# Kernel optimization log

Hardware: AMD Instinct MI355X
Metric: run time of the kernel (lower is better)

## Reference

```python
"""Hybrid decoder trunk: DEPTH pre-RMSNorm residual layers, each with
  (1) a parallel token-mixing block: one combined input projection feeds
      a differential-attention branch (T5 relative bias) and a forgetting-attention
      branch (FoX cumulative log-forget bias). Each branch is projected to D_MODEL,
      the two are merged by per-channel sigmoid gates computed from the same
      normalised input, then one output projection.
  (2) a PEER product-key expert-retrieval channel mixer (16384 single-neuron experts).
A final RMSNorm is applied at the end.
Input x: (BATCH, SEQ, D_MODEL) float32. Output: (BATCH, SEQ, D_MODEL).
"""
import math
import jax, jax.numpy as jnp
from jax import lax
import numpy as np

D_MODEL = 1024
BATCH = 8
SEQ = 2048
DEPTH = 2

HEAD_DIM = 64
N_DIFF_HEADS = 4
DIFF_V_DIM = 2 * HEAD_DIM
DIFF_QK = N_DIFF_HEADS * 2 * HEAD_DIM
DIFF_WIDTH = N_DIFF_HEADS * DIFF_V_DIM
N_FOX_HEADS = 8
FOX_WIDTH = N_FOX_HEADS * HEAD_DIM
N_BUCKETS = 32
MAX_DISTANCE = 128
Q_BLOCK = 128
N_KEYS = 128
N_EXPERTS = N_KEYS * N_KEYS
PEER_HEADS = 8
PEER_TOPK = 16
PEER_QDIM = 256
PEER_HALF = PEER_QDIM // 2
TOKEN_BLOCK = 128
EPS = 1e-6
IN_SIZES = (DIFF_QK, DIFF_QK, DIFF_WIDTH, FOX_WIDTH, FOX_WIDTH, FOX_WIDTH, N_FOX_HEADS, D_MODEL, D_MODEL)
IN_WIDTH = sum(IN_SIZES)


def rms_norm(x, g):
    xf = x.astype(jnp.float32)
    y = xf * lax.rsqrt(jnp.mean(xf * xf, axis=-1, keepdims=True) + EPS)
    return (y * g.astype(jnp.float32)).astype(x.dtype)


def t5_bucket(dist):
    n = jnp.maximum(dist, 0)
    max_exact = N_BUCKETS // 2
    nf = jnp.maximum(n, 1).astype(jnp.float32)
    large = max_exact + (jnp.log(nf / max_exact) / math.log(MAX_DISTANCE / max_exact)
                         * (N_BUCKETS - max_exact)).astype(jnp.int32)
    large = jnp.minimum(large, N_BUCKETS - 1)
    return jnp.where(n < max_exact, n, large)


def diff_attention(q, k, v, rel_bias, lam, lam_init, subln_g):
    B, S = q.shape[0], q.shape[1]
    scale = HEAD_DIM ** -0.5
    lf = lam.astype(jnp.float32)
    lam_full = jnp.exp(jnp.sum(lf[0] * lf[1])) - jnp.exp(jnp.sum(lf[2] * lf[3])) + lam_init
    outs = []
    for blk in range(S // Q_BLOCK):
        q0 = blk * Q_BLOCK
        end = q0 + Q_BLOCK
        logits = jnp.einsum('bqhmd,bkhmd->bhmqk', q[:, q0:end], k[:, :end]).astype(jnp.float32) * scale
        dist = (q0 + jnp.arange(Q_BLOCK))[:, None] - jnp.arange(end)[None, :]
        bias = jnp.transpose(rel_bias[t5_bucket(dist)], (2, 0, 1))[:, None]
        logits = jnp.where(dist >= 0, logits + bias.astype(jnp.float32), -jnp.inf)
        probs = jax.nn.softmax(logits, axis=-1)
        weights = probs[:, :, 0] - lam_full * probs[:, :, 1]
        outs.append(jnp.einsum('bhqk,bkhd->bqhd', weights.astype(v.dtype), v[:, :end]))
    o = jnp.concatenate(outs, axis=1)
    o = rms_norm(o, subln_g) * (1.0 - lam_init)
    return o.reshape(B, S, DIFF_WIDTH)


def forgetting_attention(q, k, v, f_logit):
    B, S = q.shape[0], q.shape[1]
    scale = HEAD_DIM ** -0.5
    c = jnp.swapaxes(jnp.cumsum(jax.nn.log_sigmoid(f_logit.astype(jnp.float32)), axis=1), 1, 2)
    outs = []
    for blk in range(S // Q_BLOCK):
        q0 = blk * Q_BLOCK
        end = q0 + Q_BLOCK
        logits = jnp.einsum('bqhd,bkhd->bhqk', q[:, q0:end], k[:, :end]).astype(jnp.float32) * scale
        decay = c[:, :, q0:end, None] - c[:, :, None, :end]
        dist = (q0 + jnp.arange(Q_BLOCK))[:, None] - jnp.arange(end)[None, :]
        logits = jnp.where(dist >= 0, logits + decay, -jnp.inf)
        probs = jax.nn.softmax(logits, axis=-1)
        outs.append(jnp.einsum('bhqk,bkhd->bqhd', probs.astype(v.dtype), v[:, :end]))
    return jnp.concatenate(outs, axis=1).reshape(B, S, FOX_WIDTH)


def peer_ffn(h, w_query, sub_keys, expert_u, expert_v):
    B, S, D = h.shape
    T = B * S
    t = h.reshape(T, D)
    q = (t @ w_query).reshape(T, PEER_HEADS, 2, PEER_HALF)
    s = jnp.einsum('thpd,pnd->thpn', q, sub_keys).astype(jnp.float32)
    top_s, top_i = lax.top_k(s, PEER_TOPK)
    cand_s = (top_s[:, :, 0, :, None] + top_s[:, :, 1, None, :]).reshape(T, PEER_HEADS, PEER_TOPK * PEER_TOPK)
    cand_i = (top_i[:, :, 0, :, None] * N_KEYS + top_i[:, :, 1, None, :]).reshape(T, PEER_HEADS, PEER_TOPK * PEER_TOPK)
    best_s, best_pos = lax.top_k(cand_s, PEER_TOPK)
    experts = jnp.take_along_axis(cand_i, best_pos, axis=-1).reshape(T, PEER_HEADS * PEER_TOPK)
    gates = jax.nn.softmax(best_s, axis=-1).reshape(T, PEER_HEADS * PEER_TOPK)
    nblk = T // TOKEN_BLOCK

    def expert_block(args):
        tb, eb, gb = args
        act = jax.nn.gelu(jnp.einsum('td,ted->te', tb, expert_u[eb]).astype(jnp.float32), approximate=False)
        return jnp.einsum('te,ted->td', (gb * act).astype(tb.dtype), expert_v[eb])

    out = lax.map(expert_block, (t.reshape(nblk, TOKEN_BLOCK, D),
                                 experts.reshape(nblk, TOKEN_BLOCK, -1),
                                 gates.reshape(nblk, TOKEN_BLOCK, -1)))
    return out.reshape(B, S, D)


def setup_inputs(seed: int = 0) -> dict:
    key = jax.random.key(seed)
    ks = jax.random.split(key, 17)
    nrm = lambda k, shape, scale: jax.random.normal(k, shape, jnp.float32) * scale
    return {
        "x": nrm(ks[0], (BATCH, SEQ, D_MODEL), 1.0),
        "norm1_g": 1.0 + nrm(ks[1], (DEPTH, D_MODEL), 0.02),
        "w_in": nrm(ks[2], (DEPTH, D_MODEL, IN_WIDTH), D_MODEL ** -0.5),
        "b_forget": 2.0 + nrm(ks[3], (DEPTH, N_FOX_HEADS), 0.1),
        "diff_lambda": nrm(ks[4], (DEPTH, 4, HEAD_DIM), 0.1),
        "diff_subln_g": 1.0 + nrm(ks[5], (DEPTH, DIFF_V_DIM), 0.02),
        "w_diff_o": nrm(ks[6], (DEPTH, DIFF_WIDTH, D_MODEL), DIFF_WIDTH ** -0.5),
        "w_fox_o": nrm(ks[7], (DEPTH, FOX_WIDTH, D_MODEL), FOX_WIDTH ** -0.5),
        "w_out": nrm(ks[8], (DEPTH, D_MODEL, D_MODEL), D_MODEL ** -0.5),
        "norm2_g": 1.0 + nrm(ks[9], (DEPTH, D_MODEL), 0.02),
        "w_query": nrm(ks[10], (DEPTH, D_MODEL, PEER_HEADS * PEER_QDIM), D_MODEL ** -0.5),
        "sub_keys": nrm(ks[11], (DEPTH, 2, N_KEYS, PEER_HALF), PEER_HALF ** -0.5),
        "expert_u": nrm(ks[12], (DEPTH, N_EXPERTS, D_MODEL), D_MODEL ** -0.5),
        "expert_v": nrm(ks[13], (DEPTH, N_EXPERTS, D_MODEL), (PEER_HEADS * PEER_TOPK) ** -0.5),
        "rel_bias": nrm(ks[14], (N_BUCKETS, N_DIFF_HEADS), 0.5),
        "final_norm_g": 1.0 + nrm(ks[15], (D_MODEL,), 0.02),
    }


def reference(x, norm1_g, w_in, b_forget, diff_lambda, diff_subln_g, w_diff_o, w_fox_o, w_out,
              norm2_g, w_query, sub_keys, expert_u, expert_v, rel_bias, final_norm_g):
    B, S, D = x.shape
    split_points = np.cumsum(IN_SIZES)[:-1].tolist()
    for layer in range(DEPTH):
        lam_init = 0.8 - 0.6 * math.exp(-0.3 * layer)
        h = rms_norm(x, norm1_g[layer])
        proj = h @ w_in[layer]
        dq, dk, dv, fq, fk, fv, ff, ga, gb = jnp.split(proj, split_points, axis=-1)
        y_diff = diff_attention(dq.reshape(B, S, N_DIFF_HEADS, 2, HEAD_DIM),
                                dk.reshape(B, S, N_DIFF_HEADS, 2, HEAD_DIM),
                                dv.reshape(B, S, N_DIFF_HEADS, DIFF_V_DIM),
                                rel_bias, diff_lambda[layer], lam_init, diff_subln_g[layer])
        y_fox = forgetting_attention(fq.reshape(B, S, N_FOX_HEADS, HEAD_DIM),
                                     fk.reshape(B, S, N_FOX_HEADS, HEAD_DIM),
                                     fv.reshape(B, S, N_FOX_HEADS, HEAD_DIM),
                                     ff + b_forget[layer])
        merged = jax.nn.sigmoid(ga) * (y_diff @ w_diff_o[layer]) + jax.nn.sigmoid(gb) * (y_fox @ w_fox_o[layer])
        x = x + merged @ w_out[layer]
        x = x + peer_ffn(rms_norm(x, norm2_g[layer]), w_query[layer], sub_keys[layer],
                         expert_u[layer], expert_v[layer])
    return rms_norm(x, final_norm_g)
```

## Files before the change

kernel.hip:

```cpp
#include <hip/hip_runtime.h>
#include <hip/hip_cooperative_groups.h>
#include <cstdio>
#include <cstdint>
#include <math.h>
namespace cg = cooperative_groups;
namespace pg8 {
#define PG8_LAS __attribute__((address_space(3)))
typedef unsigned short bf16_t;
typedef short bf16x8 __attribute__((ext_vector_type(8)));
typedef float f32x4 __attribute__((ext_vector_type(4)));
typedef unsigned u32x4 __attribute__((ext_vector_type(4)));
constexpr int BM = 256, BK = 64, HALF = 128, HTB = HALF * BK * 2  , STAGE_BYTES = 8 * HTB, NXCD = 8, WGM = 8;

__host__ __device__ __forceinline__ int lds_byte(int r, int c) { const int st = (r >> 4) * 2 + (c >> 5), rr = r & 15, cc = c & 31, ob = rr * 64 + cc * 2; return st * 1024 + (ob ^ (((ob >> 9) & 1) << 5)); }
__host__ __device__ __forceinline__ void stage_rc(int b, int& R, int& C) { const int st = b / 1024, sb = b % 1024, swz = sb ^ (((sb >> 9) & 1) << 5); R = (st >> 1) * 16 + swz / 64; C = (st & 1) * 32 + (swz % 64) / 2; }
__host__ __device__ __forceinline__ int perm32(int rho) { const int n = rho >> 4, i = rho & 15; return 8 * (i >> 2) + 4 * n + (i & 3); }

struct Unit { int pm, pn; };
struct Gemm { const bf16_t* A; const bf16_t* Bt; int M, N, K; };

struct StaticOrder {
    int nM, nN, nwg, G, c;
    __host__ __device__ void init(int M, int N, int G_, int c_) { nM = M / BM; nN = N / BM; nwg = nM * nN; G = G_; c = c_; }
    __host__ __device__ bool next(int i, Unit& u) const {
        const long L = (long)i * G + c; if (L >= nwg) return false;
        int wgid = (int)L; { const int q = nwg / NXCD, r = nwg % NXCD, xcd = wgid % NXCD, off = wgid / NXCD; wgid = (xcd < r ? xcd * (q + 1) : r * (q + 1) + (xcd - r) * q) + off; }
        const int nig = WGM * nN, gid = wgid / nig, fm = gid * WGM, gsz = (nM - fm) < WGM ? (nM - fm) : WGM;
        u.pm = fm + ((wgid % nig) % gsz); u.pn = (wgid % nig) / gsz; return true;
    }
    __device__ __forceinline__ void a_ready(const Unit&) const {}
    __device__ __forceinline__ void done(const Unit&) const {}
};

__device__ __forceinline__ unsigned cvt_pk_bf16(float lo, float hi) { unsigned r; asm volatile("v_cvt_pk_bf16_f32 %0, %1, %2" : "=v"(r) : "v"(lo), "v"(hi)); return r; }
typedef float f32x2 __attribute__((ext_vector_type(2)));
__device__ __forceinline__ f32x2 gelu_pk(f32x2 v) {
    const f32x2 av = __builtin_elementwise_abs(v), d = av * 0.2316418882f + 1.0f;
    f32x2 t; t.x = __builtin_amdgcn_rcpf(d.x); t.y = __builtin_amdgcn_rcpf(d.y);
    f32x2 q = t * 0.5307027145f + (-0.7265760135f); q = q * t + 0.7107068705f; q = q * t + (-0.142248368f); q = q * t + 0.127414796f; q = q * t;
    const f32x2 s = (v * v) * (-0.72134752044f);
    f32x2 e; e.x = __builtin_amdgcn_exp2f(s.x); e.y = __builtin_amdgcn_exp2f(s.y);
    const f32x2 m = v * (q * e), r = v - m;
    f32x2 o; o.x = v.x < 0.f ? m.x : r.x; o.y = v.y < 0.f ? m.y : r.y; return o;
}

template <int ACT  > struct EpiBf16 {
    static constexpr bool PERM = true, AFTER_DRAIN = false; static_assert(ACT == 0 || ACT == 1, "EpiBf16: ACT is 0 (none) or 1 (gelu_pk)");
    bf16_t* O; int ldc; const float* bias; int split_cols; size_t split_stride; float scale0;
    __device__ __forceinline__ void operator()(const f32x4 (&acc)[2][2][4][2], const Unit& u, int wr, int wc, int fr, int fq) const {
        const int row0 = u.pm * BM + wr * 64 + fr; int colt = u.pn * BM; bf16_t* base = O;
        float sc = 1.f; if (split_cols) { const int t = colt / split_cols; base += (size_t)t * split_stride; colt -= t * split_cols; if (t == 0) sc = scale0; }
        const int col0 = colt + wc * 32 + 8 * fq, bcol0 = u.pn * BM + wc * 32 + 8 * fq;
        f32x4 bv[2][2];
#pragma unroll
        for (int bj = 0; bj < 2; ++bj)
#pragma unroll
            for (int n = 0; n < 2; ++n) bv[bj][n] = bias ? *(const f32x4*)(bias + bcol0 + bj * HALF + 4 * n) : (f32x4){0.f, 0.f, 0.f, 0.f};
#pragma unroll
        for (int ai = 0; ai < 2; ++ai)
#pragma unroll
            for (int m = 0; m < 4; ++m) { bf16_t* rowp = base + (size_t)(row0 + ai * HALF + m * 16) * ldc + col0;
#pragma unroll
                for (int bj = 0; bj < 2; ++bj) { f32x4 v0 = acc[ai][bj][m][0] + bv[bj][0], v1 = acc[ai][bj][m][1] + bv[bj][1];
                    if (ACT == 1) { f32x2 a = gelu_pk((f32x2){v0[0], v0[1]}), b = gelu_pk((f32x2){v0[2], v0[3]}), c = gelu_pk((f32x2){v1[0], v1[1]}), d = gelu_pk((f32x2){v1[2], v1[3]});
                        v0 = (f32x4){a.x, a.y, b.x, b.y}; v1 = (f32x4){c.x, c.y, d.x, d.y}; }
                    v0 = v0 * sc; v1 = v1 * sc; u32x4 w; w.x = cvt_pk_bf16(v0[0], v0[1]); w.y = cvt_pk_bf16(v0[2], v0[3]); w.z = cvt_pk_bf16(v1[0], v1[1]); w.w = cvt_pk_bf16(v1[2], v1[3]);
                    *(u32x4*)(rowp + bj * HALF) = w; } }
    }
};
template <class Epi, class Sched, bool ALIGN_EPI = false, bool SP2 = false>
__device__ __forceinline__ void gemm_phase(PG8_LAS unsigned char* lds, const Gemm g, const Sched& S, const Epi& E, const int tid_in) {
    int tid_ = tid_in; asm volatile("" : "+v"(tid_));
    const int tid = tid_, wid = __builtin_amdgcn_readfirstlane(tid >> 6), lane = tid & 63, wr = wid >> 2, wc = wid & 3, fr = lane & 15, fq = lane >> 4;
    const int K = g.K, nt = K / BK;
    unsigned voffA[2], voffB[2];
#pragma unroll
    for (int i = 0; i < 2; ++i) { int R, C; stage_rc(tid * 16 + i * 8192, R, C); const int Rb = Epi::PERM ? ((R & ~31) + perm32(R & 31)) : R;
        voffA[i] = (unsigned)(R * K + C) * 2u; voffB[i] = (unsigned)(Rb * K + C) * 2u; }
    const size_t kstep = (size_t)(BK * 2);
    const size_t hstep = (size_t)HALF * K * 2;
    const size_t tstep = 2 * hstep;
    const unsigned ldsw = (unsigned)wid * 1024u;
    const int aoff = lds_byte(wr * 64 + fr, fq * 8), boff = lds_byte(wc * 32 + fr, fq * 8);
#define PG8_SA(b, h) (((b) * 2 + (h)) * HTB)
#define PG8_SB(b, h) ((4 + (b) * 2 + (h)) * HTB)
#define PG8_STAGE(bufoff, gbase, voff) do { _Pragma("unroll") for (int _i = 0; _i < 2; ++_i) \
        __builtin_amdgcn_global_load_lds((const unsigned*)((const char*)(gbase) + (voff)[_i]), (PG8_LAS unsigned*)(lds + (bufoff) + ldsw + _i * 8192), 16, 0, 0); } while (0)
#define PG8_LDA(dst, b, h) do { _Pragma("unroll") for (int m = 0; m < 4; ++m) _Pragma("unroll") for (int k = 0; k < 2; ++k) dst[m][k] = *(const PG8_LAS bf16x8*)(lds + PG8_SA(b, h) + aoff + m * 2048 + k * 1024); } while (0)
#define PG8_LDB(dst, b, h) do { _Pragma("unroll") for (int n = 0; n < 2; ++n) _Pragma("unroll") for (int k = 0; k < 2; ++k) dst[n][k] = *(const PG8_LAS bf16x8*)(lds + PG8_SB(b, h) + boff + n * 2048 + k * 1024); } while (0)
#define PG8_MMA(ai, bj, At, Bt) do { __builtin_amdgcn_s_setprio(1); _Pragma("unroll") for (int m = 0; m < 4; ++m) _Pragma("unroll") for (int n = 0; n < 2; ++n) _Pragma("unroll") for (int k = 0; k < 2; ++k) \
        acc[ai][bj][m][n] = __builtin_amdgcn_mfma_f32_16x16x32_bf16(Bt[n][k], At[m][k], acc[ai][bj][m][n], 0, 0, 0); __builtin_amdgcn_s_setprio(0); } while (0)
#define PG8_WAIT_V(n) asm volatile("s_waitcnt vmcnt(" #n ")" ::: "memory")
#define PG8_WAIT_L(n) asm volatile("s_waitcnt lgkmcnt(" #n ")" ::: "memory")
#define PG8_BAR __builtin_amdgcn_s_barrier()
#define PG8_SCHED __builtin_amdgcn_sched_barrier(0)
    Unit cur, nxt; int ui = 0;
    if (!S.next(0, cur)) return;
    f32x4 acc[2][2][4][2];
#pragma unroll
    for (int a = 0; a < 2; ++a)
#pragma unroll
        for (int b = 0; b < 2; ++b)
#pragma unroll
            for (int m = 0; m < 4; ++m)
#pragma unroll
                for (int n = 0; n < 2; ++n) acc[a][b][m][n] = (f32x4){0.f, 0.f, 0.f, 0.f};
    bf16x8 At[4][2], B0[2][2], B1[2][2];
    const char* cA = (const char*)g.A + (size_t)cur.pm * tstep; const char* cB = (const char*)g.Bt + (size_t)cur.pn * tstep;
    S.a_ready(cur);
    if constexpr (SP2) {
        PG8_STAGE(PG8_SB(0, 0), cB, voffB); PG8_STAGE(PG8_SB(0, 1), cB + hstep, voffB); PG8_STAGE(PG8_SA(0, 0), cA, voffA); PG8_STAGE(PG8_SA(0, 1), cA + hstep, voffA);
        if (wr == 1) PG8_BAR;
        PG8_WAIT_V(2); PG8_BAR;
        PG8_STAGE(PG8_SB(1, 0), cB + kstep, voffB); PG8_STAGE(PG8_SA(1, 0), cA + kstep, voffA); PG8_STAGE(PG8_SB(1, 1), cB + hstep + kstep, voffB);
        PG8_WAIT_V(6); PG8_BAR;
    } else {
        PG8_STAGE(PG8_SB(0, 0), cB, voffB); PG8_STAGE(PG8_SA(0, 0), cA, voffA); PG8_STAGE(PG8_SB(0, 1), cB + hstep, voffB); PG8_STAGE(PG8_SA(0, 1), cA + hstep, voffA);
        if (wr == 1) PG8_BAR;
        PG8_WAIT_V(4); PG8_BAR;
        PG8_STAGE(PG8_SB(1, 0), cB + kstep, voffB); PG8_STAGE(PG8_SA(1, 0), cA + kstep, voffA); PG8_STAGE(PG8_SB(1, 1), cB + hstep + kstep, voffB);
        PG8_WAIT_V(6); PG8_BAR;
    }
    for (;;) {
        const bool has_next = S.next(ui + 1, nxt);
        const char* nA = has_next ? (const char*)g.A + (size_t)nxt.pm * tstep : cA; const char* nB = has_next ? (const char*)g.Bt + (size_t)nxt.pn * tstep : cB;
        for (int t = 0; t < nt; t += 2) {
            const bool last = (t == nt - 2);
            const char* a1 = cA + (size_t)(t + 1) * kstep;
            const char* a2 = last ? nA : cA + (size_t)(t + 2) * kstep; const char* b2 = last ? nB : cB + (size_t)(t + 2) * kstep;
            const char* a3 = a2 + kstep; const char* b3 = b2 + kstep;
            if (last && has_next) S.a_ready(nxt);
            if constexpr (SP2) {
            PG8_LDB(B0, 0, 0); PG8_LDB(B1, 0, 1); PG8_SCHED; PG8_LDA(At, 0, 0); PG8_STAGE(PG8_SA(1, 1), a1 + hstep, voffA);
            PG8_WAIT_V(8); PG8_WAIT_L(0); PG8_BAR; PG8_MMA(0, 0, At, B0); PG8_MMA(0, 1, At, B1); PG8_BAR; PG8_SCHED;
            PG8_LDA(At, 0, 1); PG8_STAGE(PG8_SB(0, 0), b2, voffB); PG8_STAGE(PG8_SB(0, 1), b2 + hstep, voffB); PG8_STAGE(PG8_SA(0, 0), a2, voffA);
            PG8_WAIT_V(8); PG8_WAIT_L(0); PG8_BAR; PG8_MMA(1, 0, At, B0); PG8_MMA(1, 1, At, B1); PG8_BAR; PG8_SCHED;
            PG8_LDB(B0, 1, 0); PG8_LDB(B1, 1, 1); PG8_SCHED; PG8_LDA(At, 1, 0); PG8_STAGE(PG8_SA(0, 1), a2 + hstep, voffA);
            PG8_WAIT_V(8); PG8_WAIT_L(0); PG8_BAR; PG8_MMA(0, 0, At, B0); PG8_MMA(0, 1, At, B1); PG8_BAR; PG8_SCHED;
            PG8_LDA(At, 1, 1); PG8_STAGE(PG8_SB(1, 0), b3, voffB); PG8_STAGE(PG8_SB(1, 1), b3 + hstep, voffB); PG8_STAGE(PG8_SA(1, 0), a3, voffA);
            PG8_WAIT_V(8); PG8_WAIT_L(0); PG8_BAR; PG8_MMA(1, 0, At, B0); PG8_MMA(1, 1, At, B1); PG8_BAR; PG8_SCHED;
            } else {
            PG8_LDB(B0, 0, 0); PG8_SCHED; PG8_LDA(At, 0, 0); PG8_STAGE(PG8_SA(1, 1), a1 + hstep, voffA);
            PG8_WAIT_L(8); PG8_BAR; PG8_WAIT_L(0); PG8_MMA(0, 0, At, B0); PG8_BAR; PG8_SCHED;
            PG8_LDB(B1, 0, 1); PG8_STAGE(PG8_SB(0, 0), b2, voffB);
            PG8_BAR; PG8_WAIT_L(0); PG8_MMA(0, 1, At, B1); PG8_BAR;
            PG8_LDA(At, 0, 1); PG8_STAGE(PG8_SA(0, 0), a2, voffA);
            PG8_BAR; PG8_WAIT_L(0); PG8_MMA(1, 0, At, B0); PG8_BAR; PG8_SCHED;
            PG8_STAGE(PG8_SB(0, 1), b2 + hstep, voffB);
            PG8_WAIT_V(6); PG8_BAR; PG8_MMA(1, 1, At, B1); PG8_BAR;
            PG8_LDB(B0, 1, 0); PG8_SCHED; PG8_LDA(At, 1, 0); PG8_STAGE(PG8_SA(0, 1), a2 + hstep, voffA);
            PG8_WAIT_L(8); PG8_BAR; PG8_WAIT_L(0); PG8_MMA(0, 0, At, B0); PG8_BAR; PG8_SCHED;
            PG8_LDB(B1, 1, 1); PG8_STAGE(PG8_SB(1, 0), b3, voffB);
            PG8_BAR; PG8_WAIT_L(0); PG8_MMA(0, 1, At, B1); PG8_BAR;
            PG8_LDA(At, 1, 1); PG8_STAGE(PG8_SA(1, 0), a3, voffA);
            PG8_BAR; PG8_WAIT_L(0); PG8_MMA(1, 0, At, B0); PG8_BAR; PG8_SCHED;
            PG8_STAGE(PG8_SB(1, 1), b3 + hstep, voffB);
            PG8_WAIT_V(6); PG8_BAR; PG8_MMA(1, 1, At, B1); PG8_BAR;
            }
        }
        if constexpr (ALIGN_EPI) { if (wr == 0) PG8_BAR; }
        if constexpr (!Epi::AFTER_DRAIN) { E(acc, cur, wr, wc, fr, fq); S.done(cur); }
        if (!has_next) break;
#pragma unroll
        for (int a = 0; a < 2; ++a)
#pragma unroll
            for (int b = 0; b < 2; ++b)
#pragma unroll
                for (int m = 0; m < 4; ++m)
#pragma unroll
                    for (int n = 0; n < 2; ++n) acc[a][b][m][n] = (f32x4){0.f, 0.f, 0.f, 0.f};
        cur = nxt; cA = nA; cB = nB; ++ui;
        if constexpr (ALIGN_EPI) { if (wr == 1) PG8_BAR; }
    }
    PG8_WAIT_V(0);
    if constexpr (!ALIGN_EPI) { if (wr == 0) PG8_BAR; }
    PG8_BAR;
    if constexpr (Epi::AFTER_DRAIN) { E.fused(acc, cur, wr, wc, fr, fq, lds, wid, lane); S.done(cur); }
#undef PG8_SA
#undef PG8_SB
#undef PG8_STAGE
#undef PG8_LDA
#undef PG8_LDB
#undef PG8_MMA
#undef PG8_WAIT_V
#undef PG8_WAIT_L
#undef PG8_BAR
#undef PG8_SCHED
}
}
#define GAS __attribute__((address_space(1)))
#define LAS __attribute__((address_space(3)))
typedef unsigned short bf16_t;
typedef unsigned v4u __attribute__((ext_vector_type(4)));
typedef float f32x4 __attribute__((ext_vector_type(4)));
typedef short bf16x8 __attribute__((ext_vector_type(8)));
#define LDS_WAIT() asm volatile("s_waitcnt lgkmcnt(0)" ::: "memory")
#define VM_WAIT() asm volatile("s_waitcnt vmcnt(0)" ::: "memory")
__device__ __forceinline__ float bf2f(bf16_t v) { return __uint_as_float((uint32_t)v << 16); }
__device__ __forceinline__ unsigned f2bf(float f) { unsigned u = __builtin_bit_cast(unsigned, f); return (u + 0x7fffu + ((u >> 16) & 1u)) >> 16; }
__device__ __forceinline__ unsigned pk2(float lo, float hi) { return f2bf(lo) | (f2bf(hi) << 16); }
#define DPP_F(s, ctrl) __builtin_bit_cast(float, __builtin_amdgcn_update_dpp(0, __builtin_bit_cast(int, s), ctrl, 0xF, 0xF, false))
__device__ __forceinline__ float sum32(float v) {
    v += DPP_F(v, 0xB1); v += DPP_F(v, 0x4E); v += DPP_F(v, 0x141); v += DPP_F(v, 0x140);
    v += __builtin_bit_cast(float, __builtin_amdgcn_ds_swizzle(__builtin_bit_cast(int, v), 0x401F));
    return v;
}
__device__ __forceinline__ float max32(float v) {
    v = fmaxf(v, DPP_F(v, 0xB1)); v = fmaxf(v, DPP_F(v, 0x4E)); v = fmaxf(v, DPP_F(v, 0x141)); v = fmaxf(v, DPP_F(v, 0x140));
    v = fmaxf(v, __builtin_bit_cast(float, __builtin_amdgcn_ds_swizzle(__builtin_bit_cast(int, v), 0x401F)));
    return v;
}
__device__ __forceinline__ float wave_sum(float v) {
    v = sum32(v);
    return __builtin_bit_cast(float, __builtin_amdgcn_readlane(__builtin_bit_cast(int, v), 0)) + __builtin_bit_cast(float, __builtin_amdgcn_readlane(__builtin_bit_cast(int, v), 32));
}
__device__ __forceinline__ float wave_max(float v) {
    v = max32(v);
    return fmaxf(__builtin_bit_cast(float, __builtin_amdgcn_readlane(__builtin_bit_cast(int, v), 0)), __builtin_bit_cast(float, __builtin_amdgcn_readlane(__builtin_bit_cast(int, v), 32)));
}
__device__ __forceinline__ float bperm_f(int srclane, float v) { return __builtin_bit_cast(float, __builtin_amdgcn_ds_bpermute(srclane << 2, __builtin_bit_cast(int, v))); }
__device__ __forceinline__ int bperm_i(int srclane, int v) { return __builtin_amdgcn_ds_bpermute(srclane << 2, v); }
#define XB_TMO      128
#define XB_XCNT(j)  (256  + 64 * (j))
#define XB_XSUB(j)  (1280 + 64 * (j))
#define XB_XGEN(j)  (2304 + 64 * (j))
#define XB_TOP      3328
#define XB_TOPGEN   3392
#define XCD_BAR_WORDS 3456
#define XB_SPIN_CAP (1u << 24)

__device__ __forceinline__ unsigned xb_ld(unsigned* p)              { return __hip_atomic_load(p, __ATOMIC_RELAXED, __HIP_MEMORY_SCOPE_AGENT); }
__device__ __forceinline__ unsigned xb_add(unsigned* p, unsigned v) { return __hip_atomic_fetch_add(p, v, __ATOMIC_RELAXED, __HIP_MEMORY_SCOPE_AGENT); }
__device__ __forceinline__ unsigned xb_xcc_id() { return (unsigned)__builtin_amdgcn_s_getreg((3 << 11) | 20) & 0xFu; }
#define XB_SPIN(cond, bar) do { unsigned _sp = 0; while (cond) { __builtin_amdgcn_s_sleep(1); \
    if ((++_sp & 255u) == 0u) { if (xb_ld(&(bar)[XB_TMO])) break; if (_sp > XB_SPIN_CAP) { atomicAdd(&(bar)[XB_TMO], 1u); break; } } } } while (0)

struct XcdBarrier {
    unsigned* bar; unsigned x;
    volatile LAS unsigned* st;
};

__device__ __forceinline__ XcdBarrier xcd_barrier_post(unsigned* bar, volatile LAS unsigned* st, const int tid) {
    XcdBarrier b; b.bar = bar; b.x = xb_xcc_id(); b.st = st;
    if (tid == 0) (void)xb_add(&bar[XB_XCNT(b.x)], 1u);
    return b;
}
__device__ __forceinline__ void xcd_barrier_complete(unsigned* bar, unsigned x, unsigned& nloc, unsigned& nx) {
    const unsigned G = gridDim.x * gridDim.y * gridDim.z;
    unsigned sum, cnt, mine, sp = 0u;
    for (;;) {
        sum = 0u; cnt = 0u; mine = 0u;
#pragma unroll
        for (unsigned j = 0; j < 16; ++j) { const unsigned c = xb_ld(&bar[XB_XCNT(j)]); sum += c; cnt += (c > 0u) ? 1u : 0u; mine = (j == x) ? c : mine; }
        if (sum == G) break;
        __builtin_amdgcn_s_sleep(1);
        if ((++sp & 255u) == 0u) { if (xb_ld(&bar[XB_TMO])) break; if (sp > XB_SPIN_CAP) { atomicAdd(&bar[XB_TMO], 1u); break; } }
    }
    nloc = mine > 0u ? mine : 1u; nx = cnt > 0u ? cnt : 1u;
}

__device__ __forceinline__ void xcd_barrier(const XcdBarrier& b, const int tid) {
    asm volatile("s_waitcnt vmcnt(0)" ::: "memory");
    __syncthreads();
    if (tid == 0) {
        unsigned* bar = b.bar;
        __builtin_amdgcn_s_waitcnt(0);
        unsigned nloc = b.st[0], nx = b.st[1];
        if (nloc == 0u) { xcd_barrier_complete(bar, b.x, nloc, nx); b.st[0] = nloc; b.st[1] = nx; }
        const unsigned old = xb_add(&bar[XB_XSUB(b.x)], 1u);
        const unsigned gen = old / nloc;
        if (old + 1u == (gen + 1u) * nloc) {
            __builtin_amdgcn_fence(__ATOMIC_RELEASE, "agent");
            asm volatile("s_waitcnt vmcnt(0)" ::: "memory");
            const unsigned og = xb_add(&bar[XB_TOP], 1u);
            const unsigned tg = og / nx;
            if (og + 1u == (tg + 1u) * nx) xb_add(&bar[XB_TOPGEN], 1u);
            else XB_SPIN(xb_ld(&bar[XB_TOPGEN]) == tg, bar);
            __builtin_amdgcn_fence(__ATOMIC_ACQUIRE, "agent");
            xb_add(&bar[XB_XGEN(b.x)], 1u);
            asm volatile("s_waitcnt vmcnt(0)" ::: "memory");
        } else {
            XB_SPIN(xb_ld(&bar[XB_XGEN(b.x)]) == gen, bar);
            __builtin_amdgcn_fence(__ATOMIC_ACQUIRE, "agent");
            asm volatile("s_waitcnt vmcnt(0)" ::: "memory");
        }
    }
    __syncthreads();
}
constexpr int D = 1024, NB = 8, S = 2048, T = NB * S, DEPTH = 2, INW = 5128, NEXP = 16384;
constexpr int NPROJ = 5120;
constexpr float EPS = 1e-6f;
constexpr float LOG2E = 1.4426950408889634f;
constexpr float C2 = 0.125f * LOG2E;
constexpr int NWAVES = 8, NTHREADS = 512;
constexpr int LDS_BYTES = 147456;

constexpr size_t MiB = 1u << 20;
constexpr size_t WS_CTL = 0, CTL_ZERO_BYTES = 32 * 1024;
constexpr size_t WS_WIN = 1 * MiB;
constexpr size_t WS_WDO = 21 * MiB;
constexpr size_t WS_WFO = 23 * MiB;
constexpr size_t WS_WOUT = 25 * MiB;
constexpr size_t WS_WQ = 29 * MiB;
constexpr size_t WS_BT = 38 * MiB;
constexpr size_t WS_LOGF = 39 * MiB;
constexpr size_t WS_CUM = 39 * MiB + 512 * 1024;
constexpr size_t WS_EXP = 41 * MiB;
constexpr size_t WS_HN = 169 * MiB;
constexpr size_t WS_A = 201 * MiB;
constexpr size_t WS_MGT = WS_A, WS_MG = WS_A + 64 * MiB, WS_QP = WS_A;
constexpr size_t WS_SG = 297 * MiB;
constexpr size_t WS_SSP = 106 * MiB;
constexpr size_t WS_YD = 361 * MiB, WS_YF = 377 * MiB;
constexpr size_t WS_XR = 393 * MiB;
constexpr size_t WS_EXPI = 457 * MiB, WS_GATE = 465 * MiB;
constexpr size_t WS_END = 473 * MiB;
constexpr int CW_BAR = 4096;

struct Args {
    const float* in[16]; float* out; unsigned char* ws; int ph_lo, ph_hi;
};
struct Frame {
    LAS unsigned char* lds;
    int tid, lane, wave, gw, ngw, G, bid;
};
typedef __attribute__((address_space(4))) const unsigned char* kargp_t;
__device__ __forceinline__ kargp_t kargp() { kargp_t p = (kargp_t)__builtin_amdgcn_kernarg_segment_ptr(); asm volatile("" : "+s"(p)); return p; }
#define ARG_IN(i) (*(const float* const __attribute__((address_space(4)))*)(kargp() + 8 * (i)))
#define ARG_OUT   (*(float* const __attribute__((address_space(4)))*)(kargp() + 128))
#define ARG_WS    (*(unsigned char* const __attribute__((address_space(4)))*)(kargp() + 136))
#define ARG_PHLO  (*(const int __attribute__((address_space(4)))*)(kargp() + 144))
#define ARG_PHHI  (*(const int __attribute__((address_space(4)))*)(kargp() + 148))
static_assert(sizeof(Args) == 152, "kernarg layout: in[16] | out | ws | ph_lo | ph_hi");
template <class P> __device__ __forceinline__ P* opq(P* p) { asm volatile("" : "+s"(p)); return p; }

namespace pg8 {
struct EpiProj {
    static constexpr bool PERM = true, AFTER_DRAIN = false;
    bf16_t* qkv; bf16_t* sg;
    __device__ __forceinline__ void operator()(const f32x4 (&acc)[2][2][4][2], const Unit& u, int wr, int wc, int fr, int fq) const {
        const int row0 = u.pm * BM + wr * 64 + fr; const int ct = u.pn * BM;
        bf16_t* base; int ld, colt; bool sig; float sc = 1.f;
        if (ct < 3072) { const int t = ct >> 9; base = qkv + (size_t)t * T * 512; ld = 512; colt = ct & 511; sig = false; if (t == 0 || t == 3) sc = C2; }
        else { const int c2 = ct - 3072, t = c2 >> 10; base = sg + (size_t)t * T * 1024; ld = 1024; colt = c2 & 1023; sig = true; }
        const int col0 = colt + wc * 32 + 8 * fq;
#pragma unroll
        for (int ai = 0; ai < 2; ++ai)
#pragma unroll
            for (int m = 0; m < 4; ++m) { bf16_t* rowp = base + (size_t)(row0 + ai * HALF + m * 16) * ld + col0;
#pragma unroll
                for (int bj = 0; bj < 2; ++bj) { f32x4 v0 = acc[ai][bj][m][0], v1 = acc[ai][bj][m][1];
                    if (sig) {
#pragma unroll
                        for (int e = 0; e < 4; ++e) { v0[e] = __builtin_amdgcn_rcpf(1.0f + __builtin_amdgcn_exp2f(-LOG2E * v0[e])); v1[e] = __builtin_amdgcn_rcpf(1.0f + __builtin_amdgcn_exp2f(-LOG2E * v1[e])); }
                    } else { v0 = v0 * sc; v1 = v1 * sc; }
                    u32x4 w; w.x = cvt_pk_bf16(v0[0], v0[1]); w.y = cvt_pk_bf16(v0[2], v0[3]); w.z = cvt_pk_bf16(v1[0], v1[1]); w.w = cvt_pk_bf16(v1[2], v1[3]);
                    *(GAS u32x4*)(rowp + bj * HALF) = w; } }
    }
};
__device__ __forceinline__ void unpack8(const u32x4 w, float (&f)[8]) {
    f[0] = __uint_as_float(w.x << 16); f[1] = __uint_as_float(w.x & 0xffff0000u); f[2] = __uint_as_float(w.y << 16); f[3] = __uint_as_float(w.y & 0xffff0000u);
    f[4] = __uint_as_float(w.z << 16); f[5] = __uint_as_float(w.z & 0xffff0000u); f[6] = __uint_as_float(w.w << 16); f[7] = __uint_as_float(w.w & 0xffff0000u);
}
struct EpiMerge1 {
    static constexpr bool PERM = true, AFTER_DRAIN = false;
    const bf16_t* sga; bf16_t* tmp;
    __device__ __forceinline__ void operator()(const f32x4 (&acc)[2][2][4][2], const Unit& u, int wr, int wc, int fr, int fq) const {
        const int row0 = u.pm * BM + wr * 64 + fr, col0 = u.pn * BM + wc * 32 + 8 * fq;
#pragma unroll
        for (int ai = 0; ai < 2; ++ai)
#pragma unroll
            for (int m = 0; m < 4; ++m) { const size_t off = (size_t)(row0 + ai * HALF + m * 16) * 1024 + col0;
#pragma unroll
                for (int bj = 0; bj < 2; ++bj) { float g[8]; unpack8(*(const GAS u32x4*)(sga + off + bj * HALF), g);
                    const f32x4 v0 = acc[ai][bj][m][0], v1 = acc[ai][bj][m][1];
                    u32x4 w; w.x = cvt_pk_bf16(v0[0] * g[0], v0[1] * g[1]); w.y = cvt_pk_bf16(v0[2] * g[2], v0[3] * g[3]); w.z = cvt_pk_bf16(v1[0] * g[4], v1[1] * g[5]); w.w = cvt_pk_bf16(v1[2] * g[6], v1[3] * g[7]);
                    *(GAS u32x4*)(tmp + off + bj * HALF) = w; } }
    }
};
struct EpiMerge2 {
    static constexpr bool PERM = true, AFTER_DRAIN = false;
    const bf16_t* sgb; const bf16_t* tmp; bf16_t* mg;
    __device__ __forceinline__ void operator()(const f32x4 (&acc)[2][2][4][2], const Unit& u, int wr, int wc, int fr, int fq) const {
        const int row0 = u.pm * BM + wr * 64 + fr, col0 = u.pn * BM + wc * 32 + 8 * fq;
#pragma unroll
        for (int ai = 0; ai < 2; ++ai)
#pragma unroll
            for (int m = 0; m < 4; ++m) { const size_t off = (size_t)(row0 + ai * HALF + m * 16) * 1024 + col0;
#pragma unroll
                for (int bj = 0; bj < 2; ++bj) { float g[8], t[8]; unpack8(*(const GAS u32x4*)(sgb + off + bj * HALF), g); unpack8(*(const GAS u32x4*)(tmp + off + bj * HALF), t);
                    const f32x4 a0 = acc[ai][bj][m][0], a1 = acc[ai][bj][m][1];
                    u32x4 w; w.x = cvt_pk_bf16(t[0] + g[0] * a0[0], t[1] + g[1] * a0[1]); w.y = cvt_pk_bf16(t[2] + g[2] * a0[2], t[3] + g[3] * a0[3]);
                    w.z = cvt_pk_bf16(t[4] + g[4] * a1[0], t[5] + g[5] * a1[1]); w.w = cvt_pk_bf16(t[6] + g[6] * a1[2], t[7] + g[7] * a1[3]);
                    *(GAS u32x4*)(mg + off + bj * HALF) = w; } }
    }
};
struct EpiResidSS {
    static constexpr bool PERM = true, AFTER_DRAIN = false;
    const float* xin; float* xout; bf16_t* xb; float* ssp;
    __device__ __forceinline__ void operator()(const f32x4 (&acc)[2][2][4][2], const Unit& u, int wr, int wc, int fr, int fq) const {
        const int row0 = u.pm * BM + wr * 64 + fr, col0 = u.pn * BM + wc * 32 + 8 * fq;
#pragma unroll
        for (int ai = 0; ai < 2; ++ai)
#pragma unroll
            for (int m = 0; m < 4; ++m) { const int row = row0 + ai * HALF + m * 16; const size_t off = (size_t)row * 1024 + col0; float s = 0.f;
#pragma unroll
                for (int bj = 0; bj < 2; ++bj) {
                    const f32x4 v0 = *(const GAS f32x4*)(xin + off + bj * HALF) + acc[ai][bj][m][0], v1 = *(const GAS f32x4*)(xin + off + bj * HALF + 4) + acc[ai][bj][m][1];
                    *(GAS f32x4*)(xout + off + bj * HALF) = v0; *(GAS f32x4*)(xout + off + bj * HALF + 4) = v1;
                    u32x4 w; w.x = cvt_pk_bf16(v0[0], v0[1]); w.y = cvt_pk_bf16(v0[2], v0[3]); w.z = cvt_pk_bf16(v1[0], v1[1]); w.w = cvt_pk_bf16(v1[2], v1[3]);
                    *(GAS u32x4*)(xb + off + bj * HALF) = w;
                    s += ((v0[0] * v0[0] + v0[1] * v0[1]) + (v0[2] * v0[2] + v0[3] * v0[3])) + ((v1[0] * v1[0] + v1[1] * v1[1]) + (v1[2] * v1[2] + v1[3] * v1[3])); }
                s += __builtin_bit_cast(float, __builtin_amdgcn_ds_swizzle(__builtin_bit_cast(int, s), 0x401F));
                { auto rr = __builtin_amdgcn_permlane32_swap(__builtin_bit_cast(unsigned, s), __builtin_bit_cast(unsigned, s), false, false); s = __builtin_bit_cast(float, rr[0]) + __builtin_bit_cast(float, rr[1]); }
                if (fq == 0) ((GAS float*)ssp)[(size_t)row * 16 + u.pn * 4 + wc] = s; }
    }
};
struct EpiQP {
    static constexpr bool PERM = true, AFTER_DRAIN = false;
    bf16_t* qp; const PG8_LAS float* rsl; int pm0;
    __device__ __forceinline__ void operator()(const f32x4 (&acc)[2][2][4][2], const Unit& u, int wr, int wc, int fr, int fq) const {
        const int rl0 = wr * 64 + fr, col0 = u.pn * BM + wc * 32 + 8 * fq;
        const PG8_LAS float* rs_ = rsl + (u.pm == pm0 ? 0 : 256);
#pragma unroll
        for (int ai = 0; ai < 2; ++ai)
#pragma unroll
            for (int m = 0; m < 4; ++m) { const int rl = rl0 + ai * HALF + m * 16;
                const float rs = rs_[rl];
                bf16_t* rowp = qp + (size_t)(u.pm * BM + rl) * 2048 + col0;
#pragma unroll
                for (int bj = 0; bj < 2; ++bj) { const f32x4 v0 = acc[ai][bj][m][0] * rs, v1 = acc[ai][bj][m][1] * rs;
                    u32x4 w; w.x = cvt_pk_bf16(v0[0], v0[1]); w.y = cvt_pk_bf16(v0[2], v0[3]); w.z = cvt_pk_bf16(v1[0], v1[1]); w.w = cvt_pk_bf16(v1[2], v1[3]);
                    *(GAS u32x4*)(rowp + bj * HALF) = w; } }
    }
};
}

__device__ __forceinline__ void p0_transpose_item(const float* W, int ldw, int K, int Nd, int skip_from, int skip, bf16_t* WT, LAS float* scr, int item, int lane, const float* kscale = nullptr) {
    const int nblk = Nd / 32, kb = item / nblk, nb = item % nblk, k0 = 64 * kb, n0 = 32 * nb;
    const int s0 = n0 + (n0 >= skip_from ? skip : 0);
    float wv_[32];
    const GAS float* Wg = (const GAS float*)W + (size_t)(k0 + (lane >> 5)) * ldw + s0 + (lane & 31);
#pragma unroll
    for (int i = 0; i < 32; ++i) wv_[i] = Wg[(size_t)(2 * i) * ldw];
    if (kscale) {
        const GAS float* ks = (const GAS float*)kscale + k0 + (lane >> 5);
#pragma unroll
        for (int i = 0; i < 32; ++i) wv_[i] *= ks[2 * i];
    }
#pragma unroll
    for (int i = 0; i < 32; ++i) scr[(2 * i + (lane >> 5)) * 33 + (lane & 31)] = wv_[i];
    LDS_WAIT(); asm volatile("" ::: "memory");
    const int c = lane & 7;
#pragma unroll
    for (int j = 0; j < 4; ++j) { const int n = (lane >> 3) + 8 * j; const LAS float* s = scr + (8 * c) * 33 + n;
        v4u o; o.x = pk2(s[0 * 33], s[1 * 33]); o.y = pk2(s[2 * 33], s[3 * 33]); o.z = pk2(s[4 * 33], s[5 * 33]); o.w = pk2(s[6 * 33], s[7 * 33]);
        *(GAS v4u*)(WT + (size_t)(n0 + n) * K + k0 + 8 * c) = o; }
    LDS_WAIT(); asm volatile("" ::: "memory");
}
__device__ __forceinline__ void ph_prologue(Frame& F) {
    unsigned char* ws = ARG_WS;
    LAS float* scr = (LAS float*)(F.lds + F.wave * 16384);
    constexpr int I_IN = (D / 64) * (NPROJ / 32), I_DO = (512 / 64) * (D / 32), I_OUT = (D / 64) * (D / 32), I_Q = (D / 64) * (2048 / 32);
    constexpr int PER_L = I_IN + 2 * I_DO + I_OUT + I_Q;
    for (int it = F.gw; it < DEPTH * PER_L; it += F.ngw) {
        const int l = it / PER_L; int r = it % PER_L;
        if (r < I_IN) { p0_transpose_item(ARG_IN(2) + (size_t)l * D * INW, INW, D, NPROJ, 3072, 8, (bf16_t*)(ws + WS_WIN + (size_t)l * 10 * MiB), scr, r, F.lane); continue; } r -= I_IN;
        if (r < I_DO) { p0_transpose_item(ARG_IN(6) + (size_t)l * 512 * D, D, 512, D, 1 << 30, 0, (bf16_t*)(ws + WS_WDO + (size_t)l * MiB), scr, r, F.lane); continue; } r -= I_DO;
        if (r < I_DO) { p0_transpose_item(ARG_IN(7) + (size_t)l * 512 * D, D, 512, D, 1 << 30, 0, (bf16_t*)(ws + WS_WFO + (size_t)l * MiB), scr, r, F.lane); continue; } r -= I_DO;
        if (r < I_OUT) { p0_transpose_item(ARG_IN(8) + (size_t)l * D * D, D, D, D, 1 << 30, 0, (bf16_t*)(ws + WS_WOUT + (size_t)l * 2 * MiB), scr, r, F.lane); continue; } r -= I_OUT;
        p0_transpose_item(ARG_IN(10) + (size_t)l * D * 2048, 2048, D, 2048, 1 << 30, 0, (bf16_t*)(ws + WS_WQ + (size_t)l * 4 * MiB), scr, r, F.lane, ARG_IN(9) + l * D);
    }
    if (F.bid == 0) {
        float* tab = (float*)(ws + WS_BT); const float* rel_bias = ARG_IN(14);
        for (int i = F.tid; i < 4 * 129; i += NTHREADS) {
            const int h = i / 129, d = i % 129; int bucket;
            if (d < 16) bucket = d;
            else { const int large = 16 + (int)(logf((float)d / 16.0f) / 2.0794415416798357f * 16.0f); bucket = large < 31 ? large : 31; }
            tab[i] = rel_bias[bucket * 4 + h] * LOG2E;
        }
    }
}

__device__ __forceinline__ void ph_rmsnorm(Frame& F, const float* xp_, const float* gp_, bf16_t* outp_, const float* wffp_, const float* bfgp_, float* logfp_) {
    const int lane = F.lane;
    const GAS float* x = (const GAS float*)xp_; const GAS f32x4* gr = (const GAS f32x4*)gp_; GAS bf16_t* out = (GAS bf16_t*)outp_;
    const GAS float* wff = (const GAS float*)wffp_; const GAS float* bfg = (const GAS float*)bfgp_; GAS float* logf = (GAS float*)logfp_;
    LAS float* wl = (LAS float*)F.lds;
    for (int k = F.tid; k < D; k += NTHREADS) {
        const f32x4 w0 = *(const GAS f32x4*)(wff + (size_t)k * INW + 3072), w1 = *(const GAS f32x4*)(wff + (size_t)k * INW + 3076);
        wl[0 * D + k] = w0[0]; wl[1 * D + k] = w0[1]; wl[2 * D + k] = w0[2]; wl[3 * D + k] = w0[3]; wl[4 * D + k] = w1[0]; wl[5 * D + k] = w1[1]; wl[6 * D + k] = w1[2]; wl[7 * D + k] = w1[3];
    }
    __syncthreads();
    f32x4 nx[4];
    if (F.gw < T) {
#pragma unroll
        for (int j = 0; j < 4; ++j) nx[j] = ((const GAS f32x4*)(x + (size_t)F.gw * D))[j * 64 + lane];
    }
    for (int row = F.gw; row < T; row += F.ngw) {
        f32x4 v[4]; float ss = 0.f;
#pragma unroll
        for (int j = 0; j < 4; ++j) { v[j] = nx[j]; ss += (v[j][0] * v[j][0] + v[j][1] * v[j][1]) + (v[j][2] * v[j][2] + v[j][3] * v[j][3]); }
        if (row + F.ngw < T) {
#pragma unroll
            for (int j = 0; j < 4; ++j) nx[j] = ((const GAS f32x4*)(x + (size_t)(row + F.ngw) * D))[j * 64 + lane];
        }
        ss = wave_sum(ss);
        const float rs = rsqrtf(ss * (1.0f / D) + EPS);
#pragma unroll
        for (int j = 0; j < 4; ++j) v[j] = v[j] * gr[j * 64 + lane] * rs;
#pragma unroll
        for (int j = 0; j < 4; ++j) { typedef unsigned u32x2_ __attribute__((ext_vector_type(2))); u32x2_ o; o[0] = pk2(v[j][0], v[j][1]); o[1] = pk2(v[j][2], v[j][3]); *(GAS u32x2_*)(out + (size_t)row * D + (j * 64 + lane) * 4) = o; }
        float a[8];
#pragma unroll
        for (int hh = 0; hh < 8; ++hh) { float s = 0.f;
#pragma unroll
            for (int j = 0; j < 4; ++j) { const f32x4 w = *(const LAS f32x4*)(wl + hh * D + (j * 64 + lane) * 4); s += (v[j][0] * w[0] + v[j][1] * w[1]) + (v[j][2] * w[2] + v[j][3] * w[3]); }
            a[hh] = wave_sum(s); }
        if (lane < 8) {
            float f = lane == 0 ? a[0] : lane == 1 ? a[1] : lane == 2 ? a[2] : lane == 3 ? a[3] : lane == 4 ? a[4] : lane == 5 ? a[5] : lane == 6 ? a[6] : a[7];
            f += bfg[lane];
            logf[(size_t)row * 8 + lane] = fminf(f, 0.f) - log1pf(expf(-fabsf(f)));
        }
    }
    __syncthreads();
}
__device__ __forceinline__ void ph_cumsum(Frame& F, const float* logfp_, float* cump_) {
    const int lane = F.lane;
    const GAS float* logf = (const GAS float*)logfp_; GAS float* cum = (GAS float*)cump_;
    for (int task = F.gw; task < 64; task += F.ngw) {
        const int b = task >> 3, hh = task & 7;
        float v[32];
#pragma unroll
        for (int i = 0; i < 32; ++i) v[i] = logf[((size_t)(b * S + lane * 32 + i)) * 8 + hh];
#pragma unroll
        for (int i = 1; i < 32; ++i) v[i] += v[i - 1];
        float tot = v[31];
#pragma unroll
        for (int o = 1; o < 64; o <<= 1) { const float n = bperm_f(lane - o, tot); if (lane >= o) tot += n; }
        const float base = tot - v[31];
        GAS float* cp = cum + (size_t)task * S + lane * 32;
#pragma unroll
        for (int i = 0; i < 32; i += 4) { f32x4 o4 = {(v[i] + base) * LOG2E, (v[i + 1] + base) * LOG2E, (v[i + 2] + base) * LOG2E, (v[i + 3] + base) * LOG2E}; *(GAS f32x4*)(cp + i) = o4; }
    }
}
namespace att {
typedef float f32x16 __attribute__((ext_vector_type(16)));
typedef short s16x4 __attribute__((ext_vector_type(4)));
typedef short v4i16_t __attribute__((ext_vector_type(4)));
typedef unsigned u32x4 __attribute__((ext_vector_type(4)));
typedef float f32x2_t __attribute__((ext_vector_type(2))); typedef __bf16 bf16x2_t __attribute__((ext_vector_type(2)));
__device__ __forceinline__ int crow(int r, int hi) { return (r & 3) + 8 * (r >> 2) + 4 * hi; }
__device__ __forceinline__ unsigned cvtpk(float lo, float hi) { f32x2_t v = {lo, hi}; bf16x2_t b = __builtin_convertvector(v, bf16x2_t); return __builtin_bit_cast(unsigned, b); }
__device__ __forceinline__ void glds16(const void* gsrc, unsigned lds_dst) { unsigned keep;
    asm volatile("s_mov_b32 %0, m0\n\ts_mov_b32 m0, %2\n\ts_nop 0\n\tglobal_load_lds_dwordx4 %1, off\n\ts_mov_b32 m0, %0" : "=&s"(keep) : "v"(gsrc), "s"(lds_dst) : "memory"); }
__device__ __forceinline__ void glds16s(const void* gbase  , unsigned voff, unsigned lds_dst) { unsigned keep;
    asm volatile("s_mov_b32 %0, m0\n\ts_mov_b32 m0, %3\n\ts_nop 0\n\tglobal_load_lds_dwordx4 %1, %2\n\ts_mov_b32 m0, %0" : "=&s"(keep) : "v"(voff), "s"(gbase), "s"(lds_dst) : "memory"); }
#define ATT_WAIT_BAR() asm volatile("s_waitcnt vmcnt(0) lgkmcnt(0)\n\ts_barrier" ::: "memory")
#define ATT_MFMA(a, b, c) __builtin_amdgcn_mfma_f32_32x32x16_bf16(a, b, c, 0, 0, 0)
__device__ __forceinline__ s16x4 vtr(const LAS unsigned char* p) { return __builtin_bit_cast(s16x4, __builtin_amdgcn_ds_read_tr16_b64_v4i16((LAS v4i16_t*)p)); }
#define FX_SBAR() __builtin_amdgcn_sched_barrier(0)
#define FX_PIN(x) asm volatile("" : "+v"(x))
#define FX_WAIT_BAR(N) asm volatile("s_waitcnt vmcnt(" #N ") lgkmcnt(0)\n\ts_barrier" ::: "memory")
#define FX_MX3(a, b, c) __builtin_fmaxf(__builtin_fmaxf((a), (b)), (c))
__device__ __forceinline__ unsigned fx_cvtpk(float lo, float hi) { unsigned r; asm("v_cvt_pk_bf16_f32 %0, %1, %2" : "=v"(r) : "v"(lo), "v"(hi)); return r; }
__device__ __forceinline__ float fx_rowmax(const f32x16& p0, const f32x16& p1) {
    float a = FX_MX3(p0[0], p0[1], p1[0]), b = FX_MX3(p0[2], p0[3], p1[1]); a = FX_MX3(a, p1[2], p1[3]);
#pragma unroll
    for (int r = 4; r < 16; r += 4) { a = FX_MX3(a, p0[r], p0[r + 1]); b = FX_MX3(b, p0[r + 2], p0[r + 3]); a = FX_MX3(a, p1[r], p1[r + 1]); b = FX_MX3(b, p1[r + 2], p1[r + 3]); }
    float m = __builtin_fmaxf(a, b); auto rr = __builtin_amdgcn_permlane32_swap(__float_as_uint(m), __float_as_uint(m), false, false);
    return __builtin_fmaxf(__uint_as_float(rr[0]), __uint_as_float(rr[1])); }
__device__ __forceinline__ void fx_cmask(f32x16& p0, f32x16& p1, int jb, int qrel, int hi) {
    const int kb = 64 * jb + 4 * hi;
#pragma unroll
    for (int r = 0; r < 16; ++r) { const int kv = kb + (r & 3) + 8 * (r >> 2); if (kv > qrel) p0[r] = -INFINITY; if (kv + 32 > qrel) p1[r] = -INFINITY; } }

__device__ __forceinline__ void fox_unit(LAS unsigned char* lds, int tid, int b, int h, int qb, const bf16_t* Q, const bf16_t* K, const bf16_t* V, bf16_t* Y, const float* cum) {
    constexpr int QB = 256, SLOTB = 8192, LDS_K = 0, LDS_V = 3 * SLOTB, LDS_WS = 6 * SLOTB, LDS_TAB = LDS_WS + 2048, LDS_OST = LDS_TAB + 8192;
    constexpr float FTHR = 40.0f;
    int tid_ = tid; asm volatile("" : "+v"(tid_));
    const int lane = tid_ & 63, r32 = lane & 31, hi = lane >> 5, wid = __builtin_amdgcn_readfirstlane(tid_ >> 6);
    const int q0 = qb * QB, NT = (q0 + QB) / 64;
    const size_t rowbase = (size_t)b * S;
    const int hcol = h * 64;
    const bf16_t* Qw = Q + (rowbase + q0 + wid * 32) * 512 + hcol;
    const bf16_t* Kh = K + rowbase * 512 + hcol;
    const bf16_t* Vh = V + rowbase * 512 + hcol;
    const unsigned lds0 = (unsigned)(uintptr_t)lds;
    LAS float* wsf = (LAS float*)(lds + LDS_WS) + wid * 64;
    LAS float* tab = (LAS float*)(lds + LDS_TAB);
    const int qrel = wid * 32 + r32, qpos = q0 + qrel;
    const GAS float* cumg = (const GAS float*)cum;
    const bf16_t* ksrc = Kh + (size_t)(8 * wid + (lane & 7)) * 512 + (lane >> 3) * 8;
    const int vrow = lane >> 3, vslot = lane & 7;
    const int vchunk = (((vslot >> 2) ^ ((vrow >> 1) & 1)) << 2) | (vslot & 3);
    const bf16_t* vsrc = Vh + (size_t)(8 * wid + vrow) * 512 + vchunk * 8;
    const unsigned kdst = lds0 + LDS_K + wid * 1024, vdst = lds0 + LDS_V + wid * 1024;
#define FX_DMA_K(t, slot) glds16(ksrc + (size_t)(t) * 64 * 512, (unsigned)__builtin_amdgcn_readfirstlane(kdst + (slot)))
#define FX_DMA_V(t, slot) glds16(vsrc + (size_t)(t) * 64 * 512, (unsigned)__builtin_amdgcn_readfirstlane(vdst + (slot)))
    const int vq = (lane & 15) >> 2;
    const LAS unsigned char* vp0 = lds + LDS_V + ((lane >> 4) & 1) * 32 + (lane & 3) * 8 + (4 * hi + vq) * 128;
    const int vsw0 = ((vq >> 1) & 1) * 64, vsw1 = vsw0 ^ 64;
    const LAS unsigned char* kp0 = lds + LDS_K + (r32 >> 3) * 1024 + (r32 & 7) * 16 + hi * 128;
    const LAS float* cp0 = tab + 4 * hi;
    FX_DMA_K(0, 0); FX_DMA_V(0, 0); FX_DMA_K(1, SLOTB); FX_DMA_K(2, 2 * SLOTB);
    if (tid_ * 4 < q0 + QB) { const f32x4 c4 = ((const GAS f32x4*)cumg)[tid_]; ((LAS f32x4*)tab)[tid_] = (f32x4){-c4[0], -c4[1], -c4[2], -c4[3]}; }
    bf16x8 qr[4];
#pragma unroll
    for (int d0 = 0; d0 < 4; ++d0) qr[d0] = *(const GAS bf16x8*)(Qw + (size_t)r32 * 512 + d0 * 16 + hi * 8);
    float cq = cumg[qpos];
    asm volatile("" : "+v"(qr[0]), "+v"(qr[1]), "+v"(qr[2]), "+v"(qr[3]), "+v"(cq));
    float mhat = 0.f, l_reg = 0.f; f32x16 o[2]; o[0] = f32x16{}; o[1] = f32x16{};
    bool resc = false;
    f32x16 pA0, pA1, pB0, pB1; bf16x8 kf[8]; s16x4 vlo[8], vhi[8]; u32x4 pw0, pw1, pw2, pw3;
    int sl_prev = 0, sl_cur = 0, sl_next = SLOTB;
#define FX_ROT() do { sl_prev = sl_cur; sl_cur = sl_next; sl_next = (sl_next == 2 * SLOTB) ? 0 : sl_next + SLOTB; } while (0)
#define FX_EX(v) __builtin_amdgcn_exp2f((v) + nmh)
#define FX_RESC() do { if (resc) { _Pragma("unroll") for (int g_ = 0; g_ < 4; ++g_) { const f32x4 a4 = *(const LAS f32x4*)(wsf + 8 * g_ + 4 * hi); \
        _Pragma("unroll") for (int d_ = 0; d_ < 2; ++d_) { o[d_][4 * g_] *= a4[0]; o[d_][4 * g_ + 1] *= a4[1]; o[d_][4 * g_ + 2] *= a4[2]; o[d_][4 * g_ + 3] *= a4[3]; } } } } while (0)
#define FX_KLOAD2(kp, d0) do { kf[2 * (d0)] = *(const LAS bf16x8*)((kp) + (d0) * 256); kf[2 * (d0) + 1] = *(const LAS bf16x8*)((kp) + (d0) * 256 + 4096); } while (0)
#define FX_CLOAD(X0, X1, cp, g) do { const f32x4 c0_ = *(const LAS f32x4*)((cp) + 8 * (g)), c1_ = *(const LAS f32x4*)((cp) + 32 + 8 * (g)); \
        X0[4 * (g)] = c0_[0]; X0[4 * (g) + 1] = c0_[1]; X0[4 * (g) + 2] = c0_[2]; X0[4 * (g) + 3] = c0_[3]; X1[4 * (g)] = c1_[0]; X1[4 * (g) + 1] = c1_[1]; X1[4 * (g) + 2] = c1_[2]; X1[4 * (g) + 3] = c1_[3]; } while (0)
    FX_WAIT_BAR(3);
#pragma unroll
    for (int d0 = 0; d0 < 4; ++d0) FX_KLOAD2(kp0, d0);
#pragma unroll
    for (int g = 0; g < 4; ++g) FX_CLOAD(pA0, pA1, cp0, g);
    pA0 = ATT_MFMA(kf[0], qr[0], pA0); pA1 = ATT_MFMA(kf[1], qr[0], pA1); pA0 = ATT_MFMA(kf[2], qr[1], pA0); pA1 = ATT_MFMA(kf[3], qr[1], pA1);
    pA0 = ATT_MFMA(kf[4], qr[2], pA0); pA1 = ATT_MFMA(kf[5], qr[2], pA1); pA0 = ATT_MFMA(kf[6], qr[3], pA0); pA1 = ATT_MFMA(kf[7], qr[3], pA1);
    if (NT == 4) fx_cmask(pA0, pA1, 0, qrel, hi);
    { const float rm = fx_rowmax(pA0, pA1); mhat = rm + cq; const float nmh = cq - mhat;
#pragma unroll
      for (int r = 0; r < 16; ++r) { pA0[r] = FX_EX(pA0[r]); pA1[r] = FX_EX(pA1[r]); } }
    FX_WAIT_BAR(0);
    FX_DMA_K(3, 0); FX_DMA_V(1, SLOTB); FX_ROT();
#pragma unroll
    for (int d0 = 0; d0 < 4; ++d0) FX_KLOAD2(kp0 + sl_cur, d0);
#pragma unroll
    for (int g = 0; g < 4; ++g) FX_CLOAD(pB0, pB1, cp0 + 64, g);
    FX_WAIT_BAR(2);
#define FX_PKW(P, i) fx_cvtpk(P[i], P[i + 1])
#define FX_PAF(k) __builtin_bit_cast(bf16x8, pw##k)
#define FX_VFR(i) (bf16x8){vlo[i][0], vlo[i][1], vlo[i][2], vlo[i][3], vhi[i][0], vhi[i][1], vhi[i][2], vhi[i][3]}
#define FX_VRD(i) do { vlo[i] = vtr(vp_ + ((((i) >> 2) ? vsw1 : vsw0) + ((i) & 3) * 2048)); vhi[i] = vtr(vp_ + ((((i) >> 2) ? vsw1 : vsw0) + ((i) & 3) * 2048 + 1024)); } while (0)
#define FX_KRD(G, d0) do { if (G) { FX_KLOAD2(kp0 + sl_next, d0); FX_SBAR(); } } while (0)
#define FX_CRD(G, X0, X1, t, g) do { if (G) { FX_CLOAD(X0, X1, cp0 + 64 * ((t) + 1), g); FX_SBAR(); } } while (0)
#define FX_GAPA(MF, a0, a1, a2, a3, W0, W1, PW) do { MF; sacc += a0; sacc += a1; sacc += a2; sacc += a3; W0; W1; FX_PIN(PW); FX_PIN(sacc); FX_SBAR(); } while (0)
#define FX_GAPB(MF, X, i) do { MF; X[i] = FX_EX(X[i]); X[i + 1] = FX_EX(X[i + 1]); X[i + 2] = FX_EX(X[i + 2]); X[i + 3] = FX_EX(X[i + 3]); FX_PIN(X); FX_SBAR(); } while (0)
#define FX_STEP(C0, C1, P0, P1, t, MASK, GK, GV, GL) do { FX_SBAR(); \
    const LAS unsigned char* vp_ = vp0 + sl_prev; \
    FX_VRD(0); FX_SBAR(); float sacc = P0[0] + P0[1]; \
                       FX_GAPA(C0 = ATT_MFMA(kf[0], qr[0], C0), P0[2], P0[3], P0[4], P0[5],     pw0[0] = FX_PKW(P0, 0),  pw0[1] = FX_PKW(P0, 2),  pw0); \
    FX_VRD(4); FX_SBAR(); FX_GAPA(C1 = ATT_MFMA(kf[1], qr[0], C1), P0[6], P0[7], P0[8], P0[9],     pw0[2] = FX_PKW(P0, 4),  pw0[3] = FX_PKW(P0, 6),  pw0); \
    FX_VRD(1); FX_SBAR(); FX_GAPA(C0 = ATT_MFMA(kf[2], qr[1], C0),    P0[10], P0[11], P0[12], P0[13], pw1[0] = FX_PKW(P0, 8),  pw1[1] = FX_PKW(P0, 10), pw1); \
    FX_VRD(5); FX_SBAR(); FX_GAPA(C1 = ATT_MFMA(kf[3], qr[1], C1),    P0[14], P0[15], P1[0], P1[1],   pw1[2] = FX_PKW(P0, 12), pw1[3] = FX_PKW(P0, 14), pw1); \
    FX_VRD(2); FX_SBAR(); FX_GAPA(C0 = ATT_MFMA(kf[4], qr[2], C0),    P1[2], P1[3], P1[4], P1[5],     pw2[0] = FX_PKW(P1, 0),  pw2[1] = FX_PKW(P1, 2),  pw2); \
    FX_VRD(6); FX_SBAR(); FX_GAPA(C1 = ATT_MFMA(kf[5], qr[2], C1),    P1[6], P1[7], P1[8], P1[9],     pw2[2] = FX_PKW(P1, 4),  pw2[3] = FX_PKW(P1, 6),  pw2); \
    FX_VRD(3); FX_SBAR(); FX_GAPA(C0 = ATT_MFMA(kf[6], qr[3], C0),    P1[10], P1[11], P1[12], P1[13], pw3[0] = FX_PKW(P1, 8),  pw3[1] = FX_PKW(P1, 10), pw3); \
    FX_VRD(7); FX_SBAR(); FX_GAPA(C1 = ATT_MFMA(kf[7], qr[3], C1),    P1[14], P1[15], 0.f, 0.f,       pw3[2] = FX_PKW(P1, 12), pw3[3] = FX_PKW(P1, 14), pw3); \
    l_reg += sacc; \
    if (GK) FX_DMA_K((t) + 3, sl_cur); if (GV) FX_DMA_V((t) + 1, sl_next);                                \
    if (MASK) fx_cmask(C0, C1, (t) - (NT - 4), qrel, hi); \
    { const float rm = fx_rowmax(C0, C1) + (cq - mhat); resc = false;                                      \
      if (__builtin_expect(__any(rm > FTHR), 0)) { const float dl = __builtin_fmaxf(rm, 0.f); mhat += dl;     \
          const float f = __builtin_amdgcn_exp2f(-dl); l_reg *= f; if (hi == 0) wsf[r32] = f; resc = true; } } \
    const float nmh = cq - mhat; FX_SBAR(); \
    FX_CRD(GL, P0, P1, t, 0); FX_GAPB(o[0] = ATT_MFMA(FX_PAF(0), FX_VFR(0), o[0]), C0, 0);  FX_CRD(GL, P0, P1, t, 1); FX_GAPB(o[1] = ATT_MFMA(FX_PAF(0), FX_VFR(4), o[1]), C0, 4); \
    FX_KRD(GL, 0); FX_GAPB(o[0] = ATT_MFMA(FX_PAF(1), FX_VFR(1), o[0]), C0, 8);  FX_KRD(GL, 1); FX_GAPB(o[1] = ATT_MFMA(FX_PAF(1), FX_VFR(5), o[1]), C0, 12); \
    FX_KRD(GL, 2); FX_GAPB(o[0] = ATT_MFMA(FX_PAF(2), FX_VFR(2), o[0]), C1, 0);  FX_KRD(GL, 3); FX_GAPB(o[1] = ATT_MFMA(FX_PAF(2), FX_VFR(6), o[1]), C1, 4); \
    FX_CRD(GL, P0, P1, t, 2); FX_GAPB(o[0] = ATT_MFMA(FX_PAF(3), FX_VFR(3), o[0]), C1, 8);  FX_CRD(GL, P0, P1, t, 3); FX_GAPB(o[1] = ATT_MFMA(FX_PAF(3), FX_VFR(7), o[1]), C1, 12); \
    } while (0)
    int t = 1;
    for (; t + 5 < NT; t += 2) {
        FX_STEP(pB0, pB1, pA0, pA1, t, false, true, true, true);     FX_WAIT_BAR(2); FX_RESC(); FX_ROT();
        FX_STEP(pA0, pA1, pB0, pB1, t + 1, false, true, true, true); FX_WAIT_BAR(2); FX_RESC(); FX_ROT();
    }
#define FX_ENDW(tt) do { if ((tt) + 3 < NT) { FX_WAIT_BAR(2); } else if ((tt) + 2 < NT) { FX_WAIT_BAR(1); } else { FX_WAIT_BAR(0); } } while (0)
    for (; t + 1 < NT; t += 2) {
        FX_STEP(pB0, pB1, pA0, pA1, t, true, (t + 3 < NT), (t + 1 < NT), (t + 1 < NT));         FX_ENDW(t);     FX_RESC(); FX_ROT();
        FX_STEP(pA0, pA1, pB0, pB1, t + 1, true, (t + 4 < NT), (t + 2 < NT), (t + 2 < NT));     FX_ENDW(t + 1); FX_RESC(); FX_ROT();
    }
    FX_STEP(pB0, pB1, pA0, pA1, NT - 1, true, false, false, false); FX_RESC();
    { float sacc = pB0[0] + pB0[1];
#pragma unroll
      for (int r = 2; r < 16; ++r) sacc += pB0[r];
#pragma unroll
      for (int r = 0; r < 16; ++r) sacc += pB1[r];
      l_reg += sacc;
      pw0 = (u32x4){FX_PKW(pB0, 0), FX_PKW(pB0, 2), FX_PKW(pB0, 4), FX_PKW(pB0, 6)}; pw1 = (u32x4){FX_PKW(pB0, 8), FX_PKW(pB0, 10), FX_PKW(pB0, 12), FX_PKW(pB0, 14)};
      pw2 = (u32x4){FX_PKW(pB1, 0), FX_PKW(pB1, 2), FX_PKW(pB1, 4), FX_PKW(pB1, 6)}; pw3 = (u32x4){FX_PKW(pB1, 8), FX_PKW(pB1, 10), FX_PKW(pB1, 12), FX_PKW(pB1, 14)};
      const LAS unsigned char* vp_ = vp0 + sl_cur;
#pragma unroll
      for (int i = 0; i < 8; ++i) FX_VRD(i);
      o[0] = ATT_MFMA(FX_PAF(0), FX_VFR(0), o[0]); o[1] = ATT_MFMA(FX_PAF(0), FX_VFR(4), o[1]); o[0] = ATT_MFMA(FX_PAF(1), FX_VFR(1), o[0]); o[1] = ATT_MFMA(FX_PAF(1), FX_VFR(5), o[1]);
      o[0] = ATT_MFMA(FX_PAF(2), FX_VFR(2), o[0]); o[1] = ATT_MFMA(FX_PAF(2), FX_VFR(6), o[1]); o[0] = ATT_MFMA(FX_PAF(3), FX_VFR(3), o[0]); o[1] = ATT_MFMA(FX_PAF(3), FX_VFR(7), o[1]); }
    { auto rr = __builtin_amdgcn_permlane32_swap(__float_as_uint(l_reg), __float_as_uint(l_reg), false, false); l_reg = __uint_as_float(rr[0]) + __uint_as_float(rr[1]); }
    if (hi == 0) wsf[32 + r32] = 1.0f / l_reg;
    asm volatile("s_waitcnt lgkmcnt(0)" ::: "memory");
    float rli[16];
#pragma unroll
    for (int g = 0; g < 4; ++g) { const f32x4 a4 = *(const LAS f32x4*)(wsf + 32 + 8 * g + 4 * hi); rli[4 * g] = a4[0]; rli[4 * g + 1] = a4[1]; rli[4 * g + 2] = a4[2]; rli[4 * g + 3] = a4[3]; }
    LAS bf16_t* stg = (LAS bf16_t*)(lds + LDS_OST) + wid * 2048;
#pragma unroll
    for (int db = 0; db < 2; ++db)
#pragma unroll
        for (int r = 0; r < 16; ++r) stg[crow(r, hi) * 64 + db * 32 + r32] = (bf16_t)f2bf(o[db][r] * rli[r]);
    asm volatile("s_waitcnt lgkmcnt(0)" ::: "memory");
    bf16_t* Yw = Y + (rowbase + q0 + wid * 32) * 512 + hcol;
#pragma unroll
    for (int i = 0; i < 4; ++i) { const int row = i * 8 + (lane >> 3), ch = lane & 7; const u32x4 v = *(const LAS u32x4*)(stg + row * 64 + ch * 8); *(GAS u32x4*)(Yw + (size_t)row * 512 + ch * 8) = v; }
    ATT_WAIT_BAR();
#undef FX_DMA_K
#undef FX_DMA_V
#undef FX_ROT
#undef FX_EX
#undef FX_RESC
#undef FX_KLOAD2
#undef FX_CLOAD
#undef FX_PKW
#undef FX_PAF
#undef FX_VFR
#undef FX_VRD
#undef FX_KRD
#undef FX_CRD
#undef FX_ENDW
#undef FX_GAPA
#undef FX_GAPB
#undef FX_STEP
}
__device__ __forceinline__ float fx_max3(float a, float b, float c) { float r; asm("v_max3_f32 %0, %1, %2, %3" : "=v"(r) : "v"(a), "v"(b), "v"(c)); return r; }
__device__ __forceinline__ void diff_unit(LAS unsigned char* lds, int tid, int b, int h, int qb, const bf16_t* Q, const bf16_t* K, const bf16_t* V, bf16_t* Y,
                                          const float* aux  , float lam, float lnscale, const float* subg) {
    constexpr int QB = 128, SLOTB = 16384, LDS_K = 0, LDS_V = 3 * SLOTB, LDS_WS = 6 * SLOTB, LDS_TAB = LDS_WS + 2048, LDS_OST = LDS_TAB + 2048;
    constexpr float DTHR = 48.0f;
    int tid_ = tid; asm volatile("" : "+v"(tid_));
    const int lane = tid_ & 63, r32 = lane & 31, hi = lane >> 5, wid = __builtin_amdgcn_readfirstlane(tid_ >> 6);
    const int qg = wid & 3, m = wid >> 2;
    const int q0 = qb * QB, NT = (q0 + QB) / 64;
    const size_t rowbase = (size_t)b * S;
    const int hcol = h * 128;
    const bf16_t* Qw = Q + (rowbase + q0 + qg * 32) * 512 + hcol + m * 64;
    const bf16_t* Kh = K + rowbase * 512 + hcol;
    const bf16_t* Vh = V + rowbase * 512 + hcol;
    const unsigned lds0 = (unsigned)(uintptr_t)lds;
    LAS float* wsf = (LAS float*)(lds + LDS_WS) + wid * 64;
    LAS float* tab = (LAS float*)(lds + LDS_TAB);
    const int qpos = q0 + qg * 32 + r32;
    const unsigned koff = (unsigned)(((8 * wid + (lane & 7)) * 512 + (lane >> 3) * 8) * 2);
    const int vrow = lane >> 4, vslot = lane & 15;
    const int vchunk = (((vslot >> 2) ^ vrow) << 2) | (vslot & 3);
    const unsigned voff = (unsigned)(((4 * wid + vrow) * 512 + vchunk * 8) * 2);
    const unsigned kdst = lds0 + LDS_K + wid * 1024, vdst = lds0 + LDS_V + wid * 1024;
#define DF_DMA_K(t, slot) do { const bf16_t* kb_ = Kh + (size_t)(t) * 64 * 512; glds16s(kb_, koff, (unsigned)__builtin_amdgcn_readfirstlane(kdst + (slot))); glds16s(kb_ + 64, koff, (unsigned)__builtin_amdgcn_readfirstlane(kdst + (slot) + 8192u)); } while (0)
#define DF_DMA_V(t, slot) do { const bf16_t* vb_ = Vh + (size_t)(t) * 64 * 512; glds16s(vb_, voff, (unsigned)__builtin_amdgcn_readfirstlane(vdst + (slot))); glds16s(vb_ + 32 * 512, voff, (unsigned)__builtin_amdgcn_readfirstlane(vdst + (slot) + 8192u)); } while (0)
    const int vq = (lane & 15) >> 2;
    const LAS unsigned char* vp0 = lds + LDS_V + ((lane >> 4) & 1) * 32 + (lane & 3) * 8 + hi * 1024 + vq * 256;
    const LAS unsigned char* kp0 = lds + LDS_K + m * 8192 + (r32 >> 3) * 1024 + (r32 & 7) * 16 + hi * 128;
    DF_DMA_K(0, 0); DF_DMA_V(0, 0); DF_DMA_K(1, SLOTB); DF_DMA_K(2, 2 * SLOTB);
    {
        const GAS float* auxg = (const GAS float*)aux; const int i_ = tid_ - 128;
        tab[tid_] = i_ < 0 ? -INFINITY : (i_ < 128 ? auxg[i_] - auxg[128] : 0.f);
    }
    bf16x8 qr[4];
#pragma unroll
    for (int d0 = 0; d0 < 4; ++d0) qr[d0] = *(const GAS bf16x8*)(Qw + (size_t)r32 * 512 + d0 * 16 + hi * 8);
    asm volatile("" : "+v"(qr[0]), "+v"(qr[1]), "+v"(qr[2]), "+v"(qr[3]));
    float mhat = 0.f, l_reg = 0.f, fP = 1.f; f32x16 o[4];
#pragma unroll
    for (int db = 0; db < 4; ++db) o[db] = f32x16{};
    bool rescP = false, rescN = false;
    f32x16 pA0, pA1, pB0, pB1; bf16x8 kf[8]; s16x4 vlo[2][4], vhi[2][4]; u32x4 pw0, pw1, pw2, pw3;
    int sl_prev = 0, sl_cur = 0, sl_next = SLOTB;
#define DF_ROT() do { sl_prev = sl_cur; sl_cur = sl_next; sl_next = (sl_next == 2 * SLOTB) ? 0 : sl_next + SLOTB; } while (0)
#define DF_EX(v) __builtin_amdgcn_exp2f(v)
#define DF_RESC(par) do { if (rescP) { _Pragma("unroll") for (int g_ = 0; g_ < 4; ++g_) { const f32x4 a4 = *(const LAS f32x4*)(wsf + 32 * (par) + 8 * g_ + 4 * hi); \
        _Pragma("unroll") for (int d_ = 0; d_ < 4; ++d_) { o[d_][4 * g_] *= a4[0]; o[d_][4 * g_ + 1] *= a4[1]; o[d_][4 * g_ + 2] *= a4[2]; o[d_][4 * g_ + 3] *= a4[3]; } } } rescP = rescN; } while (0)
#define DF_KLOAD2(kp, d0) do { kf[2 * (d0)] = *(const LAS bf16x8*)((kp) + (d0) * 256); kf[2 * (d0) + 1] = *(const LAS bf16x8*)((kp) + (d0) * 256 + 4096); } while (0)
#define DF_CINIT(C0, C1, t) do { const LAS float* tp_ = tab + (qpos - ((t) * 64 + 4 * hi) + 128 - 59); \
        _Pragma("unroll") for (int r = 0; r < 16; ++r) { C0[r] = tp_[59 - ((r & 3) + 8 * (r >> 2))]; C1[r] = tp_[59 - 32 - ((r & 3) + 8 * (r >> 2))]; } } while (0)
#define DF_DECIDE(C0, C1, par) do { const float rm_ = fx_rowmax(C0, C1); rescN = false; float fN_ = 1.f; \
        if (__builtin_expect(__any(rm_ > DTHR), 0)) { const float dl_ = __builtin_fmaxf(rm_, 0.f); mhat += dl_; fN_ = __builtin_amdgcn_exp2f(-dl_); if (hi == 0) wsf[32 * (par) + r32] = fN_; rescN = true; } \
        fNext = fN_; } while (0)
#define DF_DECIDE2(par) do { float rm_ = mx; { auto rr_ = __builtin_amdgcn_permlane32_swap(__float_as_uint(rm_), __float_as_uint(rm_), false, false); rm_ = __builtin_fmaxf(__uint_as_float(rr_[0]), __uint_as_float(rr_[1])); } \
        rescN = false; float fN_ = 1.f; \
        if (__builtin_expect(__any(rm_ > DTHR), 0)) { const float dl_ = __builtin_fmaxf(rm_, 0.f); mhat += dl_; fN_ = __builtin_amdgcn_exp2f(-dl_); if (hi == 0) wsf[32 * (par) + r32] = fN_; rescN = true; } \
        fNext = fN_; } while (0)
    float fNext = 1.f;
    asm volatile("s_waitcnt vmcnt(6) lgkmcnt(0)\n\ts_barrier" ::: "memory");
#pragma unroll
    for (int d0 = 0; d0 < 4; ++d0) DF_KLOAD2(kp0, d0);
    if (NT <= 4) { DF_CINIT(pA0, pA1, 0); pA0 = ATT_MFMA(kf[0], qr[0], pA0); pA1 = ATT_MFMA(kf[1], qr[0], pA1); }
    else { pA0 = ATT_MFMA(kf[0], qr[0], f32x16{}); pA1 = ATT_MFMA(kf[1], qr[0], f32x16{}); }
    pA0 = ATT_MFMA(kf[2], qr[1], pA0); pA1 = ATT_MFMA(kf[3], qr[1], pA1);
    pA0 = ATT_MFMA(kf[4], qr[2], pA0); pA1 = ATT_MFMA(kf[5], qr[2], pA1); pA0 = ATT_MFMA(kf[6], qr[3], pA0); pA1 = ATT_MFMA(kf[7], qr[3], pA1);
    DF_DECIDE(pA0, pA1, 0);
#pragma unroll
    for (int r = 0; r < 16; ++r) { pA0[r] = DF_EX(pA0[r]); pA1[r] = DF_EX(pA1[r]); }
    rescP = rescN; fP = fNext;
    asm volatile("s_waitcnt vmcnt(0) lgkmcnt(0)\n\ts_barrier" ::: "memory");
    DF_DMA_K(3, 0); DF_DMA_V(1, SLOTB); DF_ROT();
#pragma unroll
    for (int d0 = 0; d0 < 4; ++d0) DF_KLOAD2(kp0 + sl_cur, d0);
    asm volatile("s_waitcnt vmcnt(4) lgkmcnt(0)\n\ts_barrier" ::: "memory");
#define DF_PKW(P, i) fx_cvtpk(P[i], P[i + 1])
#define DF_PAF(k) __builtin_bit_cast(bf16x8, pw##k)
#define DF_VFR(bf, db) (bf16x8){vlo[bf][db][0], vlo[bf][db][1], vlo[bf][db][2], vlo[bf][db][3], vhi[bf][db][0], vhi[bf][db][1], vhi[bf][db][2], vhi[bf][db][3]}
#define DF_VRD(bf, ks, i) do { if (((i) & 1) == 0) vlo[bf][(i) >> 1] = vtr(vp_ + ((((i) >> 1) ^ vq) * 64 + (ks) * 4096)); else vhi[bf][(i) >> 1] = vtr(vp_ + ((((i) >> 1) ^ vq) * 64 + (ks) * 4096 + 2048)); } while (0)
#define DF_VRD2(bf, ks, i) do { DF_VRD(bf, ks, i); DF_VRD(bf, ks, (i) + 1); FX_SBAR(); } while (0)
#define DF_KRD(G, d0) do { if (G) { DF_KLOAD2(kp0 + sl_next, d0); FX_SBAR(); } } while (0)
#define DF_GAPA(MF, a0, a1, a2, a3, W0, W1, PW) do { MF; sacc += a0; sacc += a1; sacc += a2; sacc += a3; W0; W1; FX_PIN(PW); FX_PIN(sacc); FX_SBAR(); } while (0)
#define DF_GAPB(MF, X, i) do { MF; mx = fx_max3(mx, X[i], X[i + 1]); X[i] = DF_EX(X[i]); X[i + 1] = DF_EX(X[i + 1]); FX_PIN(X); FX_PIN(mx); FX_SBAR(); } while (0)
#define DF_STEP(C0, C1, P0, P1, t, par, MASK, GK, GV, GL) do { FX_SBAR(); \
    const LAS unsigned char* vp_ = vp0 + sl_prev; \
    if (MASK) { DF_CINIT(C0, C1, t); FX_SBAR(); } \
    DF_VRD(0, 0, 0); FX_SBAR(); float sacc = P0[0] + P0[1]; float mx = -INFINITY; \
                              DF_GAPA(C0 = ATT_MFMA(kf[0], qr[0], (MASK) ? C0 : f32x16{}), P0[2], P0[3], P0[4], P0[5],     pw0[0] = DF_PKW(P0, 0),  pw0[1] = DF_PKW(P0, 2),  pw0); \
    DF_VRD(0, 0, 1); FX_SBAR(); DF_GAPA(C1 = ATT_MFMA(kf[1], qr[0], (MASK) ? C1 : f32x16{}), P0[6], P0[7], P0[8], P0[9],     pw0[2] = DF_PKW(P0, 4),  pw0[3] = DF_PKW(P0, 6),  pw0); \
    if (GK) { DF_DMA_K((t) + 3, sl_cur); FX_SBAR(); }                                                                  \
    DF_VRD(0, 0, 2); FX_SBAR(); DF_GAPA(C0 = ATT_MFMA(kf[2], qr[1], C0),    P0[10], P0[11], P0[12], P0[13], pw1[0] = DF_PKW(P0, 8),  pw1[1] = DF_PKW(P0, 10), pw1); \
    DF_VRD(0, 0, 3); FX_SBAR(); DF_GAPA(C1 = ATT_MFMA(kf[3], qr[1], C1),    P0[14], P0[15], P1[0], P1[1],   pw1[2] = DF_PKW(P0, 12), pw1[3] = DF_PKW(P0, 14), pw1); \
    if (GV) { DF_DMA_V((t) + 1, sl_next); FX_SBAR(); } \
    DF_VRD(0, 0, 4); FX_SBAR(); DF_GAPA(C0 = ATT_MFMA(kf[4], qr[2], C0),    P1[2], P1[3], P1[4], P1[5],     pw2[0] = DF_PKW(P1, 0),  pw2[1] = DF_PKW(P1, 2),  pw2); \
    DF_VRD(0, 0, 5); FX_SBAR(); DF_GAPA(C1 = ATT_MFMA(kf[5], qr[2], C1),    P1[6], P1[7], P1[8], P1[9],     pw2[2] = DF_PKW(P1, 4),  pw2[3] = DF_PKW(P1, 6),  pw2); \
    DF_VRD(0, 0, 6); FX_SBAR(); DF_GAPA(C0 = ATT_MFMA(kf[6], qr[3], C0),    P1[10], P1[11], P1[12], P1[13], pw3[0] = DF_PKW(P1, 8),  pw3[1] = DF_PKW(P1, 10), pw3); \
    DF_VRD(0, 0, 7); FX_SBAR(); DF_GAPA(C1 = ATT_MFMA(kf[7], qr[3], C1),    P1[14], P1[15], 0.f, 0.f,       pw3[2] = DF_PKW(P1, 12), pw3[3] = DF_PKW(P1, 14), pw3); \
    l_reg = (l_reg + sacc) * fP;                                                                           \
    if (__builtin_expect(!__all(mhat == 0.f), 0)) { _Pragma("unroll") for (int r = 0; r < 16; ++r) { C0[r] -= mhat; C1[r] -= mhat; } }       \
    FX_SBAR(); \
    DF_VRD2(1, 1, 0); DF_GAPB(o[0] = ATT_MFMA(DF_PAF(0), DF_VFR(0, 0), o[0]), C0, 0);   DF_VRD2(1, 1, 2); DF_GAPB(o[1] = ATT_MFMA(DF_PAF(0), DF_VFR(0, 1), o[1]), C0, 2); \
    DF_VRD2(1, 1, 4); DF_GAPB(o[2] = ATT_MFMA(DF_PAF(0), DF_VFR(0, 2), o[2]), C0, 4);   DF_VRD2(1, 1, 6); DF_GAPB(o[3] = ATT_MFMA(DF_PAF(0), DF_VFR(0, 3), o[3]), C0, 6); \
    DF_VRD2(0, 2, 0); DF_GAPB(o[0] = ATT_MFMA(DF_PAF(1), DF_VFR(1, 0), o[0]), C0, 8);   DF_VRD2(0, 2, 2); DF_GAPB(o[1] = ATT_MFMA(DF_PAF(1), DF_VFR(1, 1), o[1]), C0, 10); \
    DF_VRD2(0, 2, 4); DF_GAPB(o[2] = ATT_MFMA(DF_PAF(1), DF_VFR(1, 2), o[2]), C0, 12);  DF_VRD2(0, 2, 6); DF_GAPB(o[3] = ATT_MFMA(DF_PAF(1), DF_VFR(1, 3), o[3]), C0, 14); \
    DF_VRD2(1, 3, 0); DF_GAPB(o[0] = ATT_MFMA(DF_PAF(2), DF_VFR(0, 0), o[0]), C1, 0);   DF_VRD2(1, 3, 2); DF_GAPB(o[1] = ATT_MFMA(DF_PAF(2), DF_VFR(0, 1), o[1]), C1, 2); \
    DF_VRD2(1, 3, 4); DF_GAPB(o[2] = ATT_MFMA(DF_PAF(2), DF_VFR(0, 2), o[2]), C1, 4);   DF_VRD2(1, 3, 6); DF_GAPB(o[3] = ATT_MFMA(DF_PAF(2), DF_VFR(0, 3), o[3]), C1, 6); \
    DF_KRD(GL, 0); DF_GAPB(o[0] = ATT_MFMA(DF_PAF(3), DF_VFR(1, 0), o[0]), C1, 8);      DF_KRD(GL, 1); DF_GAPB(o[1] = ATT_MFMA(DF_PAF(3), DF_VFR(1, 1), o[1]), C1, 10); \
    DF_KRD(GL, 2); DF_GAPB(o[2] = ATT_MFMA(DF_PAF(3), DF_VFR(1, 2), o[2]), C1, 12);     DF_KRD(GL, 3); DF_GAPB(o[3] = ATT_MFMA(DF_PAF(3), DF_VFR(1, 3), o[3]), C1, 14); \
    DF_DECIDE2(par); \
    } while (0)
#define DF_WAIT_BAR(N) asm volatile("s_waitcnt vmcnt(" #N ") lgkmcnt(0)\n\ts_barrier" ::: "memory")
#define DF_AFTER(par_prev) do { DF_RESC(par_prev); fP = fNext; } while (0)
    int t = 1;
    for (; t + 5 < NT; t += 2) {
        DF_STEP(pB0, pB1, pA0, pA1, t, 1, false, true, true, true);     DF_WAIT_BAR(4); DF_AFTER(0); DF_ROT();
        DF_STEP(pA0, pA1, pB0, pB1, t + 1, 0, false, true, true, true); DF_WAIT_BAR(4); DF_AFTER(1); DF_ROT();
    }
#define DF_ENDW(tt) do { if ((tt) + 3 < NT) { DF_WAIT_BAR(4); } else if ((tt) + 2 < NT) { DF_WAIT_BAR(2); } else { DF_WAIT_BAR(0); } } while (0)
    for (; t + 1 < NT; t += 2) {
        DF_STEP(pB0, pB1, pA0, pA1, t, 1, true, (t + 3 < NT), (t + 1 < NT), (t + 1 < NT));         DF_ENDW(t);     DF_AFTER(0); DF_ROT();
        DF_STEP(pA0, pA1, pB0, pB1, t + 1, 0, true, (t + 4 < NT), (t + 2 < NT), (t + 2 < NT));     DF_ENDW(t + 1); DF_AFTER(1); DF_ROT();
    }
    if (NT == 2) DF_WAIT_BAR(0);
    DF_STEP(pB0, pB1, pA0, pA1, NT - 1, 1, true, false, false, false); DF_AFTER(0);
    { float sacc = pB0[0] + pB0[1];
#pragma unroll
      for (int r = 2; r < 16; ++r) sacc += pB0[r];
#pragma unroll
      for (int r = 0; r < 16; ++r) sacc += pB1[r];
      l_reg += sacc;
      pw0 = (u32x4){DF_PKW(pB0, 0), DF_PKW(pB0, 2), DF_PKW(pB0, 4), DF_PKW(pB0, 6)}; pw1 = (u32x4){DF_PKW(pB0, 8), DF_PKW(pB0, 10), DF_PKW(pB0, 12), DF_PKW(pB0, 14)};
      pw2 = (u32x4){DF_PKW(pB1, 0), DF_PKW(pB1, 2), DF_PKW(pB1, 4), DF_PKW(pB1, 6)}; pw3 = (u32x4){DF_PKW(pB1, 8), DF_PKW(pB1, 10), DF_PKW(pB1, 12), DF_PKW(pB1, 14)};
      const LAS unsigned char* vp_ = vp0 + sl_cur;
#pragma unroll
      for (int i = 0; i < 8; ++i) { DF_VRD(0, 0, i); DF_VRD(1, 1, i); }
      o[0] = ATT_MFMA(DF_PAF(0), DF_VFR(0, 0), o[0]); o[1] = ATT_MFMA(DF_PAF(0), DF_VFR(0, 1), o[1]); o[2] = ATT_MFMA(DF_PAF(0), DF_VFR(0, 2), o[2]); o[3] = ATT_MFMA(DF_PAF(0), DF_VFR(0, 3), o[3]);
      o[0] = ATT_MFMA(DF_PAF(1), DF_VFR(1, 0), o[0]); o[1] = ATT_MFMA(DF_PAF(1), DF_VFR(1, 1), o[1]); o[2] = ATT_MFMA(DF_PAF(1), DF_VFR(1, 2), o[2]); o[3] = ATT_MFMA(DF_PAF(1), DF_VFR(1, 3), o[3]);
      FX_SBAR();
#pragma unroll
      for (int i = 0; i < 8; ++i) { DF_VRD(0, 2, i); DF_VRD(1, 3, i); }
      o[0] = ATT_MFMA(DF_PAF(2), DF_VFR(0, 0), o[0]); o[1] = ATT_MFMA(DF_PAF(2), DF_VFR(0, 1), o[1]); o[2] = ATT_MFMA(DF_PAF(2), DF_VFR(0, 2), o[2]); o[3] = ATT_MFMA(DF_PAF(2), DF_VFR(0, 3), o[3]);
      o[0] = ATT_MFMA(DF_PAF(3), DF_VFR(1, 0), o[0]); o[1] = ATT_MFMA(DF_PAF(3), DF_VFR(1, 1), o[1]); o[2] = ATT_MFMA(DF_PAF(3), DF_VFR(1, 2), o[2]); o[3] = ATT_MFMA(DF_PAF(3), DF_VFR(1, 3), o[3]); }
    { auto rr = __builtin_amdgcn_permlane32_swap(__float_as_uint(l_reg), __float_as_uint(l_reg), false, false); l_reg = __uint_as_float(rr[0]) + __uint_as_float(rr[1]); }
    if (hi == 0) wsf[32 + r32] = (m == 1) ? lam / l_reg : 1.0f / l_reg;
    asm volatile("s_waitcnt lgkmcnt(0)" ::: "memory");
    float rli[16];
#pragma unroll
    for (int g = 0; g < 4; ++g) { const f32x4 a4 = *(const LAS f32x4*)(wsf + 32 + 8 * g + 4 * hi); rli[4 * g] = a4[0]; rli[4 * g + 1] = a4[1]; rli[4 * g + 2] = a4[2]; rli[4 * g + 3] = a4[3]; }
    ATT_WAIT_BAR();
    {
        LAS float* xch = (LAS float*)lds + qg * 4096;
        if (m == 1) {
#pragma unroll
            for (int db = 0; db < 4; ++db)
#pragma unroll
                for (int r = 0; r < 16; ++r) xch[(db * 16 + r) * 64 + lane] = o[db][r] * rli[r];
        }
        ATT_WAIT_BAR();
        if (m == 0) {
            float ss[16];
#pragma unroll
            for (int r = 0; r < 16; ++r) ss[r] = 0.f;
#pragma unroll
            for (int db = 0; db < 4; ++db)
#pragma unroll
                for (int r = 0; r < 16; ++r) { const float v = o[db][r] * rli[r] - xch[(db * 16 + r) * 64 + lane]; o[db][r] = v; ss[r] += v * v; }
#pragma unroll
            for (int r = 0; r < 16; ++r) {
                float v = ss[r];
                v = sum32(v);
                ss[r] = rsqrtf(v * (1.0f / 128.0f) + EPS) * lnscale;
            }
            LAS bf16_t* stg = (LAS bf16_t*)(lds + LDS_OST) + qg * 4096;
#pragma unroll
            for (int db = 0; db < 4; ++db) { const float gd = ((const GAS float*)subg)[db * 32 + r32];
#pragma unroll
                for (int r = 0; r < 16; ++r) stg[crow(r, hi) * 128 + db * 32 + r32] = (bf16_t)f2bf(o[db][r] * ss[r] * gd); }
            asm volatile("s_waitcnt lgkmcnt(0)" ::: "memory");
            bf16_t* Yw = Y + (rowbase + q0 + qg * 32) * 512 + hcol;
#pragma unroll
            for (int i = 0; i < 8; ++i) { const int row = i * 4 + (lane >> 4), ch = lane & 15; const u32x4 v = *(const LAS u32x4*)(stg + row * 128 + ch * 8); *(GAS u32x4*)(Yw + (size_t)row * 512 + ch * 8) = v; }
        }
    }
    ATT_WAIT_BAR();
#undef DF_DMA_K
#undef DF_DMA_V
#undef DF_ROT
#undef DF_EX
#undef DF_RESC
#undef DF_KLOAD2
#undef DF_CINIT
#undef DF_DECIDE
#undef DF_DECIDE2
#undef DF_PKW
#undef DF_PAF
#undef DF_VFR
#undef DF_VRD
#undef DF_VRD2
#undef DF_KRD
#undef DF_GAPA
#undef DF_GAPB
#undef DF_STEP
#undef DF_WAIT_BAR
#undef DF_AFTER
#undef DF_ENDW
}
}

__device__ __forceinline__ void ph_attention(Frame& F, const bf16_t* QKV, const float* BT, const float* CUM, const float* lamv, const float* subg, float lam_init, bf16_t* YD, bf16_t* YF) {
    const int vcu = (F.G % 8 == 0) ? (F.bid % 8) * (F.G / 8) + F.bid / 8 : F.bid;
    const float l01 = wave_sum(lamv[F.lane] * lamv[64 + F.lane]), l23 = wave_sum(lamv[128 + F.lane] * lamv[192 + F.lane]);
    const float lam = expf(l01) - expf(l23) + lam_init;
    for (int pi = vcu; pi < 256; pi += F.G) {
        const int bh = pi >> 3, s = pi & 7, b = bh >> 2, h = bh & 3;
        for (int k = 0; k < 2; ++k) {
            att::diff_unit(F.lds, F.tid, b, h, k == 0 ? 15 - s : s, QKV, QKV + (size_t)T * 512, QKV + (size_t)2 * T * 512, YD, BT + h * 129, lam, 1.0f - lam_init, subg);
        }
    }
    for (int pi = vcu; pi < 256; pi += F.G) {
        const int bh = pi >> 2, s = pi & 3, b = bh >> 3, h = bh & 7;
        for (int k = 0; k < 2; ++k) {
            att::fox_unit(F.lds, F.tid, b, h, k == 0 ? 7 - s : s, QKV + (size_t)3 * T * 512, QKV + (size_t)4 * T * 512, QKV + (size_t)5 * T * 512, YF, CUM + (size_t)bh * S);
        }
    }
}
namespace peer {
typedef float f32x2 __attribute__((ext_vector_type(2)));
typedef unsigned v6u __attribute__((ext_vector_type(6)));
typedef unsigned u32x2 __attribute__((ext_vector_type(2)));
typedef float v32f __attribute__((ext_vector_type(32)));
typedef float v16f __attribute__((ext_vector_type(16)));
constexpr float USCALE = 64.f, VSCALE = 23.f;
constexpr int ROWB = 768;
constexpr size_t TBL_BYTES = (size_t)NEXP * ROWB;

__device__ __forceinline__ unsigned e2m3_code(float x) {
    const float a = fminf(fabsf(x), 7.5f);
    float c = a < 2.f ? __builtin_rintf(a * 8.f) : (a < 4.f ? 16.f + __builtin_rintf((a - 2.f) * 4.f) : 24.f + __builtin_rintf((a - 4.f) * 2.f));
    return (unsigned)c | (x < 0.f ? 32u : 0u);
}
__device__ __forceinline__ void convert_chunk(const float* eu, const float* ev, unsigned char* dst, LAS unsigned char* stg, int lane, int which, size_t ch) {
    const size_t per_l = (size_t)NEXP * D / 32;
    const GAS f32x4* src = (const GAS f32x4*)(which == 0 ? eu : ev);
    const float sc = which == 0 ? USCALE : VSCALE;
    f32x4 in_[8];
#pragma unroll
    for (int k = 0; k < 8; ++k) in_[k] = src[ch * 512 + k * 64 + lane];
#pragma unroll
    for (int k = 0; k < 8; ++k) { const int pidx = k * 64 + lane; *(LAS f32x4*)(stg + pidx * 16 + (pidx >> 3) * 16) = in_[k]; }
    asm volatile("s_waitcnt lgkmcnt(0)" ::: "memory");
    const size_t i = ch * 64 + lane;
    const size_t l = i / per_l, r = i % per_l;
    v6u o;
    {
        v16f ev_, od_;
#pragma unroll
        for (int k = 0; k < 8; ++k) {
            const f32x4 v = *(const LAS f32x4*)(stg + lane * 144 + k * 16) * sc;
            ev_[2 * k] = v[0]; od_[2 * k] = v[1]; ev_[2 * k + 1] = v[2]; od_[2 * k + 1] = v[3];
        }
        o = __builtin_amdgcn_cvt_scalef32_2xpk16_fp6_f32(ev_, od_, 1.0f);
    }
    asm volatile("s_waitcnt lgkmcnt(0)" ::: "memory");
    GAS u32x2* d2 = (GAS u32x2*)(dst + (l * 2 + which) * TBL_BYTES + r * 24);
    d2[0] = (u32x2){o[0], o[1]}; d2[1] = (u32x2){o[2], o[3]}; d2[2] = (u32x2){o[4], o[5]};
}
__device__ __forceinline__ void convert_tables(Frame& F, const float* eu, const float* ev, unsigned char* dst) {
    const size_t nch = (size_t)NEXP * D / 2048;
    const size_t per_l = (size_t)NEXP * D / 32;
    const int lane = F.lane;
    LAS unsigned char* stg = F.lds + F.wave * 9216;
    for (int which = 0; which < 2; ++which) {
        const GAS f32x4* src = (const GAS f32x4*)(which == 0 ? eu : ev);
        const float sc = which == 0 ? USCALE : VSCALE;
        f32x4 in_[8], nx_[8];
        size_t ch = (size_t)F.gw;
        if (ch < nch) {
#pragma unroll
            for (int k = 0; k < 8; ++k) in_[k] = src[ch * 512 + k * 64 + lane];
        }
        for (; ch < nch; ch += (size_t)F.ngw) {
            const size_t chn = ch + (size_t)F.ngw;
            if (chn < nch) {
#pragma unroll
                for (int k = 0; k < 8; ++k) nx_[k] = src[chn * 512 + k * 64 + lane];
            }
#pragma unroll
            for (int k = 0; k < 8; ++k) { const int pidx = k * 64 + lane; *(LAS f32x4*)(stg + pidx * 16 + (pidx >> 3) * 16) = in_[k]; }
            asm volatile("s_waitcnt lgkmcnt(0)" ::: "memory");
            const size_t i = ch * 64 + lane;
            const size_t l = i / per_l, r = i % per_l;
            v6u o;
            {   v16f ev_, od_;
#pragma unroll
                for (int k = 0; k < 8; ++k) {
                    const f32x4 v = *(const LAS f32x4*)(stg + lane * 144 + k * 16) * sc;
                    ev_[2 * k] = v[0]; od_[2 * k] = v[1]; ev_[2 * k + 1] = v[2]; od_[2 * k + 1] = v[3];
                }
                o = __builtin_amdgcn_cvt_scalef32_2xpk16_fp6_f32(ev_, od_, 1.0f);
            }
            asm volatile("s_waitcnt lgkmcnt(0)" ::: "memory");
            GAS u32x2* d2 = (GAS u32x2*)(dst + (l * 2 + which) * TBL_BYTES + r * 24);
            d2[0] = (u32x2){o[0], o[1]}; d2[1] = (u32x2){o[2], o[3]}; d2[2] = (u32x2){o[4], o[5]};
#pragma unroll
            for (int k = 0; k < 8; ++k) in_[k] = nx_[k];
        }
    }
}

__device__ __forceinline__ float allreduce16(float s) {
    s += __builtin_bit_cast(float, __builtin_amdgcn_update_dpp(0, __builtin_bit_cast(int, s), 0xB1, 0xF, 0xF, false));
    s += __builtin_bit_cast(float, __builtin_amdgcn_update_dpp(0, __builtin_bit_cast(int, s), 0x4E, 0xF, 0xF, false));
    s += __builtin_bit_cast(float, __builtin_amdgcn_update_dpp(0, __builtin_bit_cast(int, s), 0x141, 0xF, 0xF, false));
    s += __builtin_bit_cast(float, __builtin_amdgcn_update_dpp(0, __builtin_bit_cast(int, s), 0x140, 0xF, 0xF, false));
    return s;
}
__device__ __forceinline__ v32f dec32(unsigned a, unsigned b, unsigned c, unsigned d, unsigned e, unsigned f) { return __builtin_amdgcn_cvt_scalef32_pk32_f32_fp6((v6u){a, b, c, d, e, f}, 1.0f); }

template <int MODE>
__device__ __forceinline__ void ph_peer_gather(Frame& F, const bf16_t* HNp, const float* g2pp, const float* SSPp, const int* EXPIp, const float* GATEp, const unsigned char* EU6p, const unsigned char* EV6p, float* XRp,
                                               const float* gnp, bf16_t* HNoutp, const float* wffp, const float* bfgp, float* logfp, float* outp) {
    const int lane0 = F.lane;
    LAS float* wl = (LAS float*)F.lds;
    if (MODE == 1) {
        const GAS float* wff = (const GAS float*)wffp;
        for (int k = F.tid; k < D; k += NTHREADS) {
            const f32x4 w0 = *(const GAS f32x4*)(wff + (size_t)k * INW + 3072), w1 = *(const GAS f32x4*)(wff + (size_t)k * INW + 3076);
            const int ln = ((k >> 5) & 31) + 32 * ((k >> 4) & 1), slot = (((k >> 2) & 3) * 64 + ln) * 4 + (k & 3);
            wl[0 * D + slot] = w0[0]; wl[1 * D + slot] = w0[1]; wl[2 * D + slot] = w0[2]; wl[3 * D + slot] = w0[3]; wl[4 * D + slot] = w1[0]; wl[5 * D + slot] = w1[1]; wl[6 * D + slot] = w1[2]; wl[7 * D + slot] = w1[3];
        }
        __syncthreads();
    }
    const unsigned char* wsb0 = (const unsigned char*)HNp - WS_HN;
    const GAS unsigned char* EU6 = (const GAS unsigned char*)EU6p; const GAS unsigned char* EV6 = (const GAS unsigned char*)EV6p;
    const GAS float* g2p = (const GAS float*)g2pp;
    int pi0 = 0, pi1 = 0; float pg0 = 0.f, pg1 = 0.f, pss = 0.f;
#define PEER_PREF(tt, ln, wb) do { const GAS int* ei_ = (const GAS int*)((wb) + WS_EXPI) + (size_t)(tt) * 128 + (ln); const GAS float* ga_ = (const GAS float*)((wb) + WS_GATE) + (size_t)(tt) * 128 + (ln); \
        pi0 = ei_[0]; pi1 = ei_[64]; pg0 = ga_[0]; pg1 = ga_[64]; pss = ((ln) < 16) ? ((const GAS float*)((wb) + WS_SSP))[(size_t)(tt) * 16 + (ln)] : 0.f; } while (0)
    if (F.gw < T) PEER_PREF(F.gw, lane0, wsb0);
    size_t cvc = (size_t)F.gw;
    for (int t = F.gw; t < T; t += F.ngw) {
        int lane = lane0; asm volatile("" : "+v"(lane));
        const unsigned char* wsb = opq(wsb0);
        const GAS bf16_t* HN = (const GAS bf16_t*)(wsb + WS_HN); GAS float* XR = (GAS float*)(wsb + WS_XR);
        const int r32 = lane & 31, hi = lane >> 5;
        int idx0 = pi0, idx1 = pi1; float gate0 = pg0, gate1 = pg1; const float ssv0 = pss;
        if (t + F.ngw < T) PEER_PREF(t + F.ngw, lane, wsb);
        {
            unsigned k0 = ((unsigned)idx0 << 7) | (unsigned)lane, k1 = ((unsigned)idx1 << 7) | (unsigned)(64 + lane);
#pragma unroll
            for (int kk = 2; kk <= 128; kk <<= 1) {
#pragma unroll
                for (int j = kk >> 1; j > 0; j >>= 1) {
                    if (j == 64) { const unsigned lo = k0 < k1 ? k0 : k1, hi2 = k0 < k1 ? k1 : k0; k0 = lo; k1 = hi2; }
                    else {
                        const unsigned p0 = (unsigned)bperm_i(lane ^ j, (int)k0), p1 = (unsigned)bperm_i(lane ^ j, (int)k1);
                        const bool lower = (lane & j) == 0;
                        const bool up0 = (lane & kk) == 0 || kk == 128, up1 = ((64 + lane) & kk) == 0 || kk == 128;
                        const bool kmin0 = (lower == up0), kmin1 = (lower == up1);
                        k0 = kmin0 ? (k0 < p0 ? k0 : p0) : (k0 > p0 ? k0 : p0);
                        k1 = kmin1 ? (k1 < p1 ? k1 : p1) : (k1 > p1 ? k1 : p1);
                    }
                }
            }
            const int s0 = (int)(k0 & 127u), s1 = (int)(k1 & 127u);
            const float ga0 = bperm_f(s0 & 63, gate0), gb0 = bperm_f(s0 & 63, gate1), ga1 = bperm_f(s1 & 63, gate0), gb1 = bperm_f(s1 & 63, gate1);
            gate0 = s0 < 64 ? ga0 : gb0; gate1 = s1 < 64 ? ga1 : gb1;
            idx0 = (int)(k0 >> 7); idx1 = (int)(k1 >> 7);
        }
        float cv0 = 0.f, cv1 = 0.f;
        {
            f32x2 tu[16];
            u32x2 ub[4][3];
#define PEER_ULOAD(s, slot) do { const int ix_ = bperm_i((lane & 32) + ((s) & 31), ((s) >> 5) ? idx1 : idx0); \
            const GAS u32x2* p_ = (const GAS u32x2*)(EU6 + (size_t)ix_ * ROWB + r32 * 24); ub[slot][0] = p_[0]; ub[slot][1] = p_[1]; ub[slot][2] = p_[2]; } while (0)
#define PEER_UCOMP(s, slot) do { f32x2 a0_ = {0.f, 0.f}, a1_ = {0.f, 0.f}; \
            { const v32f g_ = dec32(ub[slot][0][0], ub[slot][0][1], ub[slot][1][0], ub[slot][1][1], ub[slot][2][0], ub[slot][2][1]); \
              _Pragma("unroll") for (int j = 0; j < 16; j += 2) { a0_ = (f32x2){g_[2 * j], g_[2 * j + 1]} * tu[j] + a0_; a1_ = (f32x2){g_[2 * j + 2], g_[2 * j + 3]} * tu[j + 1] + a1_; } } \
            const float tot_ = sum32((a0_[0] + a0_[1]) + (a1_[0] + a1_[1])); \
            if (((s) >> 5) == 0) { if (r32 == ((s) & 31)) cv0 = tot_; } else { if (r32 == ((s) & 31)) cv1 = tot_; } } while (0)
            asm volatile("" ::: "memory");
            v4u trow[4];
#pragma unroll
            for (int q = 0; q < 4; ++q) trow[q] = ((const GAS v4u*)(HN + (size_t)t * D + r32 * 32))[q];
            PEER_ULOAD(0, 0); PEER_ULOAD(1, 1); PEER_ULOAD(2, 2);
            {
              const float ssv = sum32(ssv0);
              const float rsn = rsqrtf(__builtin_bit_cast(float, __builtin_amdgcn_readlane(__builtin_bit_cast(int, ssv), 0)) * (1.0f / D) + EPS);
              const GAS f32x4* gq = (const GAS f32x4*)(g2p + r32 * 32);
#pragma unroll
              for (int q = 0; q < 4; ++q) { const v4u a = trow[q]; const f32x4 ga = gq[2 * q] * rsn, gb = gq[2 * q + 1] * rsn;
                  tu[q * 4 + 0] = (f32x2){__uint_as_float(a[0] << 16) * ga[0], __uint_as_float(a[0] & 0xffff0000u) * ga[1]};
                  tu[q * 4 + 1] = (f32x2){__uint_as_float(a[1] << 16) * ga[2], __uint_as_float(a[1] & 0xffff0000u) * ga[3]};
                  tu[q * 4 + 2] = (f32x2){__uint_as_float(a[2] << 16) * gb[0], __uint_as_float(a[2] & 0xffff0000u) * gb[1]};
                  tu[q * 4 + 3] = (f32x2){__uint_as_float(a[3] << 16) * gb[2], __uint_as_float(a[3] & 0xffff0000u) * gb[3]}; } }
            for (int s0 = 0; s0 < 60; s0 += 4) {
                PEER_ULOAD(s0 + 3, 3); PEER_UCOMP(s0, 0);
                PEER_ULOAD(s0 + 4, 0); PEER_UCOMP(s0 + 1, 1);
                PEER_ULOAD(s0 + 5, 1); PEER_UCOMP(s0 + 2, 2);
                PEER_ULOAD(s0 + 6, 2); PEER_UCOMP(s0 + 3, 3);
            }
            PEER_ULOAD(63, 3); PEER_UCOMP(60, 0); PEER_UCOMP(61, 1); PEER_UCOMP(62, 2); PEER_UCOMP(63, 3);
#undef PEER_ULOAD
#undef PEER_UCOMP
        }
        float c0, c1;
        { const float x0 = cv0 * (1.0f / USCALE), x1 = cv1 * (1.0f / USCALE);
          c0 = gate0 * (0.5f * x0 * (1.0f + erff(x0 * 0.70710678118654752f))) * (1.0f / VSCALE);
          c1 = gate1 * (0.5f * x1 * (1.0f + erff(x1 * 0.70710678118654752f))) * (1.0f / VSCALE); }
        f32x2 acc[16];
#pragma unroll
        for (int k = 0; k < 16; ++k) acc[k] = (f32x2){0.f, 0.f};
        u32x2 vb[6][3];
#define PEER_VLOAD(s, slot) do { const int sl_ = (lane & 32) + ((s) & 31); const int ix_ = bperm_i(sl_, ((s) >> 5) ? idx1 : idx0); \
            const GAS u32x2* p_ = (const GAS u32x2*)(EV6 + (size_t)ix_ * ROWB + r32 * 24); vb[slot][0] = p_[0]; vb[slot][1] = p_[1]; vb[slot][2] = p_[2]; } while (0)
#define PEER_VCOMP(s, slot) do { const int sl_ = (lane & 32) + ((s) & 31); const float c_ = bperm_f(sl_, ((s) >> 5) ? c1 : c0); const f32x2 cc_ = {c_, c_}; \
            const v32f g_ = dec32(vb[slot][0][0], vb[slot][0][1], vb[slot][1][0], vb[slot][1][1], vb[slot][2][0], vb[slot][2][1]); \
            _Pragma("unroll") for (int j = 0; j < 16; ++j) acc[j] = (f32x2){g_[2 * j], g_[2 * j + 1]} * cc_ + acc[j]; } while (0)
#pragma unroll
        for (int k = 0; k < 5; ++k) PEER_VLOAD(k, k);
        for (int s0 = 0; s0 < 54; s0 += 6) {
#pragma unroll
            for (int k = 0; k < 6; ++k) { PEER_VLOAD(s0 + k + 5, (k + 5) % 6); PEER_VCOMP(s0 + k, k); }
        }
#pragma unroll
        for (int k = 0; k < 5; ++k) { PEER_VLOAD(59 + k, (k + 5) % 6); PEER_VCOMP(54 + k, k); }
#pragma unroll
        for (int k = 0; k < 5; ++k) PEER_VCOMP(59 + k, (k + 5) % 6);
#undef PEER_VLOAD
#undef PEER_VCOMP
        float pv[16];
#pragma unroll
        for (int j = 0; j < 8; ++j) {
            const float mx = hi ? acc[8 + j][0] : acc[j][0], my = hi ? acc[8 + j][1] : acc[j][1];
            const float ox = hi ? acc[j][0] : acc[8 + j][0], oy = hi ? acc[j][1] : acc[8 + j][1];
            pv[2 * j] = mx + bperm_f(lane ^ 32, ox); pv[2 * j + 1] = my + bperm_f(lane ^ 32, oy);
        }
        int e0 = r32 * 32 + hi * 16; asm volatile("" : "+v"(e0));
        GAS f32x4* xp = (GAS f32x4*)(XR + (size_t)t * D + e0);
        f32x4 xv[4];
#pragma unroll
        for (int j = 0; j < 4; ++j) xv[j] = xp[j];
        float ss = 0.f;
#pragma unroll
        for (int j = 0; j < 4; ++j) { xv[j][0] += pv[4 * j]; xv[j][1] += pv[4 * j + 1]; xv[j][2] += pv[4 * j + 2]; xv[j][3] += pv[4 * j + 3];
            ss += xv[j][0] * xv[j][0] + xv[j][1] * xv[j][1] + xv[j][2] * xv[j][2] + xv[j][3] * xv[j][3]; }
        if (MODE != 2) {
#pragma unroll
            for (int j = 0; j < 4; ++j) xp[j] = xv[j];
        }
        ss = wave_sum(ss);
        const float rs = rsqrtf(ss * (1.0f / D) + EPS);
        const GAS f32x4* gp = (const GAS f32x4*)(gnp + e0);
#pragma unroll
        for (int j = 0; j < 4; ++j) { const f32x4 gg = gp[j]; xv[j] = xv[j] * gg * rs; }
        if (MODE == 2) {
            GAS f32x4* op = (GAS f32x4*)(outp + (size_t)t * D + e0);
#pragma unroll
            for (int j = 0; j < 4; ++j) op[j] = xv[j];
        } else {
            v4u h0, h1;
            h0[0] = pk2(xv[0][0], xv[0][1]); h0[1] = pk2(xv[0][2], xv[0][3]); h0[2] = pk2(xv[1][0], xv[1][1]); h0[3] = pk2(xv[1][2], xv[1][3]);
            h1[0] = pk2(xv[2][0], xv[2][1]); h1[1] = pk2(xv[2][2], xv[2][3]); h1[2] = pk2(xv[3][0], xv[3][1]); h1[3] = pk2(xv[3][2], xv[3][3]);
            GAS v4u* hp = (GAS v4u*)((GAS bf16_t*)(wsb + WS_HN) + (size_t)t * D + e0); hp[0] = h0; hp[1] = h1;
            float a[8];
#pragma unroll
            for (int q = 0; q < 8; ++q) { float s = 0.f;
#pragma unroll
                for (int j = 0; j < 4; ++j) { const f32x4 w = *(const LAS f32x4*)(wl + q * D + (j * 64 + lane) * 4); s += (xv[j][0] * w[0] + xv[j][1] * w[1]) + (xv[j][2] * w[2] + xv[j][3] * w[3]); }
                a[q] = wave_sum(s); }
            if (lane < 8) {
                float f = lane == 0 ? a[0] : lane == 1 ? a[1] : lane == 2 ? a[2] : lane == 3 ? a[3] : lane == 4 ? a[4] : lane == 5 ? a[5] : lane == 6 ? a[6] : a[7];
                f += bfgp[lane];
                ((GAS float*)(wsb + WS_LOGF))[(size_t)t * 8 + lane] = fminf(f, 0.f) - log1pf(expf(-fabsf(f)));
            }
        }
        if (MODE == 1) {
            constexpr size_t NCHL = (size_t)NEXP * D / 2048;
            if (cvc < 2 * NCHL) { int lc_ = lane; asm volatile("" : "+v"(lc_));
                peer::convert_chunk(ARG_IN(12), ARG_IN(13), (unsigned char*)(opq(wsb0) + WS_EXP), F.lds + 32768 + F.wave * 9216, lc_, (int)(cvc / NCHL), NCHL + cvc % NCHL); cvc += (size_t)F.ngw; }
        }
    }
    if (MODE == 1) {
        constexpr size_t NCHL = (size_t)NEXP * D / 2048;
        for (; cvc < 2 * NCHL; cvc += (size_t)F.ngw) { int lc_ = lane0; asm volatile("" : "+v"(lc_)); peer::convert_chunk(ARG_IN(12), ARG_IN(13), (unsigned char*)(opq(wsb0) + WS_EXP), F.lds + 32768 + F.wave * 9216, lc_, (int)(cvc / NCHL), NCHL + cvc % NCHL); }
    }
}
}
namespace route {
typedef float f32x16 __attribute__((ext_vector_type(16)));
typedef unsigned u32x2 __attribute__((ext_vector_type(2)));
constexpr int KROW = 272;
constexpr int KIMG = 128 * KROW;
constexpr int OFF_SLOT = 2 * KIMG;

#define RT_CE(a, b) do { const float hi_ = fmaxf(a, b), lo_ = fminf(a, b); a = hi_; b = lo_; } while (0)
template <int BASE> __device__ __forceinline__ void sort16(float (&v)[64]) {
    constexpr int NET[60][2] = {{0, 13}, {1, 12}, {2, 15}, {3, 14}, {4, 8}, {5, 6}, {7, 11}, {9, 10},   {0, 5}, {1, 7}, {2, 9}, {3, 4}, {6, 13}, {8, 14}, {10, 15}, {11, 12},
                                {0, 1}, {2, 3}, {4, 5}, {6, 8}, {7, 9}, {10, 11}, {12, 13}, {14, 15},   {0, 2}, {1, 3}, {4, 10}, {5, 11}, {6, 7}, {8, 9}, {12, 14}, {13, 15},
                                {1, 2}, {3, 12}, {4, 6}, {5, 7}, {8, 10}, {9, 11}, {13, 14},   {1, 4}, {2, 6}, {5, 8}, {7, 10}, {9, 13}, {11, 14},   {2, 4}, {3, 6}, {9, 12}, {11, 13},
                                {3, 5}, {6, 8}, {7, 9}, {10, 12},   {3, 4}, {5, 6}, {7, 8}, {9, 10}, {11, 12},   {6, 7}, {8, 9}};
#pragma unroll
    for (int c = 0; c < 60; ++c) RT_CE(v[BASE + NET[c][0]], v[BASE + NET[c][1]]);
}
template <int A, int B> __device__ __forceinline__ void merge16(float (&v)[64]) {
#pragma unroll
    for (int i = 0; i < 16; ++i) v[A + i] = fmaxf(v[A + i], v[B + 15 - i]);
#pragma unroll
    for (int j = 8; j > 0; j >>= 1)
#pragma unroll
        for (int i = 0; i < 16; ++i) { const int l = i ^ j; if (l > i) RT_CE(v[A + i], v[A + l]); }
}
__device__ __forceinline__ void top16_of_64(float (&v)[64]) { sort16<0>(v); sort16<16>(v); sort16<32>(v); sort16<48>(v); merge16<0, 16>(v); merge16<32, 48>(v); merge16<0, 32>(v); }

__device__ __forceinline__ void ph_route(Frame& F, const pg8::StaticOrder& So, const bf16_t* QPp, const float* SKp, int* EXPIp, float* GATEp) {
    const int lane = F.lane, r32 = lane & 31, hi = lane >> 5;
    const GAS bf16_t* QP = (const GAS bf16_t*)QPp; const GAS float* SK = (const GAS float*)SKp;
    {
        f32x4 k4[16];
#pragma unroll
        for (int q = 0; q < 16; ++q) k4[q] = *(const GAS f32x4*)(SK + (size_t)(F.tid + q * NTHREADS) * 4);
#pragma unroll
        for (int q = 0; q < 16; ++q) {
            const int e = (F.tid + q * NTHREADS) * 4, p = e >> 14, n = (e >> 7) & 127, d = e & 127;
            u32x2 o; o[0] = pk2(k4[q][0], k4[q][1]); o[1] = pk2(k4[q][2], k4[q][3]);
            *(LAS u32x2*)(F.lds + p * KIMG + n * KROW + d * 2) = o;
        }
    }
    __syncthreads();
    LAS unsigned* slot = (LAS unsigned*)(F.lds + OFF_SLOT + F.wave * 8192) + lane;
    pg8::Unit u_;
    for (int ui = 0; So.next(ui, u_); ++ui) {
        const int tile = u_.pm * 8 + F.wave, h = u_.pn;
        const int tok = tile * 32 + r32;
        float s01[2][16];
#pragma unroll
        for (int p = 0; p < 2; ++p) {
            bf16x8 qf[8];
#pragma unroll
            for (int ks = 0; ks < 8; ++ks) qf[ks] = *(const GAS bf16x8*)(QP + (size_t)tok * 2048 + h * 256 + p * 128 + ks * 16 + hi * 8);
            f32x16 acc[4];
#pragma unroll
            for (int kb = 0; kb < 4; ++kb) acc[kb] = f32x16{};
            const LAS unsigned char* kbase = F.lds + p * KIMG + r32 * KROW + hi * 16;
#pragma unroll
            for (int ks = 0; ks < 8; ++ks)
#pragma unroll
                for (int kb = 0; kb < 4; ++kb) {
                    const bf16x8 a = *(const LAS bf16x8*)(kbase + kb * 32 * KROW + ks * 32);
                    acc[kb] = __builtin_amdgcn_mfma_f32_32x32x16_bf16(a, qf[ks], acc[kb], 0, 0, 0);
                }
            float v[64];
#pragma unroll
            for (int kb = 0; kb < 4; ++kb)
#pragma unroll
                for (int r = 0; r < 16; ++r) {
                    const unsigned n = (unsigned)(32 * kb + (r & 3) + 8 * (r >> 2)) + 4u * (unsigned)hi;
                    v[kb * 16 + r] = __uint_as_float((__float_as_uint(acc[kb][r]) & 0xFFFFFF80u) | n);
                }
            top16_of_64(v);
            float w[16];
#pragma unroll
            for (int i = 0; i < 16; ++i) w[i] = bperm_f(lane ^ 32, v[15 - i]);
#pragma unroll
            for (int i = 0; i < 16; ++i) v[i] = fmaxf(v[i], w[i]);
#pragma unroll
            for (int j = 8; j > 0; j >>= 1)
#pragma unroll
                for (int i = 0; i < 16; ++i) { const int l = i ^ j; if (l > i) RT_CE(v[i], v[l]); }
#pragma unroll
            for (int i = 0; i < 16; ++i) s01[p][i] = v[i];
        }
#pragma unroll
        for (int i = 0; i < 16; ++i) { slot[i * 64] = __float_as_uint(s01[0][i]) & 127u; slot[(16 + i) * 64] = __float_as_uint(s01[1][i]) & 127u; }
        float c[64];
        {
            constexpr int CNT[16] = {16, 8, 5, 4, 3, 2, 2, 2, 1, 1, 1, 1, 1, 1, 1, 1}, OFS[16] = {0, 16, 24, 29, 33, 36, 38, 40, 42, 43, 44, 45, 46, 47, 48, 49};
#pragma unroll
            for (int a = 0; a < 16; ++a)
#pragma unroll
                for (int b = 0; b < 16; ++b)
                    if (b < CNT[a]) c[OFS[a] + b] = __uint_as_float((__float_as_uint(s01[0][a] + s01[1][b]) & 0xFFFFFF00u) | (unsigned)(a * 16 + b));
#pragma unroll
            for (int i = 50; i < 64; ++i) c[i] = -INFINITY;
        }
        sort16<16>(c); sort16<32>(c); RT_CE(c[48], c[49]); merge16<0, 16>(c); merge16<32, 48>(c); merge16<0, 32>(c);
        float g[16]; int ex[16];
        asm volatile("s_waitcnt lgkmcnt(0)" ::: "memory");
        const float mx = __uint_as_float(__float_as_uint(c[0]) & 0xFFFFFF00u);
        float sum = 0.f;
#pragma unroll
        for (int i = 0; i < 16; ++i) {
            const unsigned bits = __float_as_uint(c[i]);
            const unsigned a = (bits >> 4) & 15u, b = bits & 15u;
            g[i] = __expf(__uint_as_float(bits & 0xFFFFFF00u) - mx); sum += g[i];
            ex[i] = (int)(slot[a * 64] * 128u + slot[(16 + b) * 64]);
        }
        const float inv = 1.0f / sum;
        GAS int* eo = (GAS int*)EXPIp + ((size_t)tok * 8 + h) * 16 + hi * 8;
        GAS float* go = (GAS float*)GATEp + ((size_t)tok * 8 + h) * 16 + hi * 8;
        if (hi == 0) {
            *(GAS v4u*)eo = (v4u){(unsigned)ex[0], (unsigned)ex[1], (unsigned)ex[2], (unsigned)ex[3]}; *(GAS v4u*)(eo + 4) = (v4u){(unsigned)ex[4], (unsigned)ex[5], (unsigned)ex[6], (unsigned)ex[7]};
            *(GAS f32x4*)go = (f32x4){g[0] * inv, g[1] * inv, g[2] * inv, g[3] * inv}; *(GAS f32x4*)(go + 4) = (f32x4){g[4] * inv, g[5] * inv, g[6] * inv, g[7] * inv};
        } else {
            *(GAS v4u*)eo = (v4u){(unsigned)ex[8], (unsigned)ex[9], (unsigned)ex[10], (unsigned)ex[11]}; *(GAS v4u*)(eo + 4) = (v4u){(unsigned)ex[12], (unsigned)ex[13], (unsigned)ex[14], (unsigned)ex[15]};
            *(GAS f32x4*)go = (f32x4){g[8] * inv, g[9] * inv, g[10] * inv, g[11] * inv}; *(GAS f32x4*)(go + 4) = (f32x4){g[12] * inv, g[13] * inv, g[14] * inv, g[15] * inv};
        }
        asm volatile("s_waitcnt lgkmcnt(0)" ::: "memory");
    }
}
#undef RT_CE
}
constexpr int NPL = 6;
constexpr int N_PHASES = 1 + DEPTH * NPL;
__global__ void __launch_bounds__(NTHREADS, 2) mega_fwd(Args  ) {
    extern __shared__ __attribute__((aligned(16))) unsigned char lds[];
    cg::grid_group grid = cg::this_grid();
    Frame F;
    F.lds = (LAS unsigned char*)lds;
    F.G = gridDim.x; F.ngw = F.G * NWAVES;
    volatile LAS unsigned* bst = (volatile LAS unsigned*)(F.lds + LDS_BYTES - 64);
    const int wave0 = __builtin_amdgcn_readfirstlane((int)threadIdx.x >> 6);
    if (threadIdx.x == 0) { bst[0] = 0u; bst[1] = 0u; }
    __syncthreads();
    const XcdBarrier bar = xcd_barrier_post((unsigned*)(ARG_WS + WS_CTL) + CW_BAR, bst, (int)threadIdx.x);
    for (int ph = ARG_PHLO; ph < ARG_PHHI; ++ph) {
        { int t_; asm volatile("v_mbcnt_lo_u32_b32 %0, -1, 0\n\tv_mbcnt_hi_u32_b32 %0, -1, %0" : "=v"(t_)); t_ += wave0 * 64; asm volatile("" : "+v"(t_)); int b_ = blockIdx.x; asm volatile("" : "+s"(b_));
          int l_ = t_ & 63; asm volatile("" : "+v"(l_));
          F.tid = t_; F.lane = l_; F.wave = __builtin_amdgcn_readfirstlane(t_ >> 6); F.bid = b_; F.gw = b_ * NWAVES + F.wave; }
        unsigned char* ws = ARG_WS;
        float* XR = (float*)(ws + WS_XR);
        bf16_t* HN = (bf16_t*)(ws + WS_HN);
        if (ph == 0) {
            ph_prologue(F);
            __syncthreads();
            peer::convert_tables(F, ARG_IN(12), ARG_IN(13), ws + WS_EXP);
            __syncthreads();
            ph_rmsnorm(F, ARG_IN(0), ARG_IN(1), HN, ARG_IN(2), ARG_IN(3), (float*)(ws + WS_LOGF));
        } else {
            const int l = (ph - 1) / NPL, k = (ph - 1) % NPL;
            const float* xin = (l == 0) ? ARG_IN(0) : XR;
            switch (k) {
            case 0: {
                ph_cumsum(F, (const float*)(ws + WS_LOGF), (float*)(ws + WS_CUM));
                pg8::Gemm g{HN, (const bf16_t*)(ws + WS_WIN + (size_t)l * 10 * MiB), T, NPROJ, D}; pg8::StaticOrder So; So.init(T, NPROJ, F.G, F.bid);
                pg8::EpiProj E{(bf16_t*)(ws + WS_A), (bf16_t*)(ws + WS_SG)};
                pg8::gemm_phase<pg8::EpiProj, pg8::StaticOrder, true, true>(F.lds, g, So, E, F.tid);
            } break;
            case 1: {
                const float lam_init = 0.8f - 0.6f * expf(-0.3f * (float)l);
                ph_attention(F, (const bf16_t*)(ws + WS_A), (const float*)(ws + WS_BT), (const float*)(ws + WS_CUM), ARG_IN(4) + l * 256, ARG_IN(5) + l * 128, lam_init, (bf16_t*)(ws + WS_YD), (bf16_t*)(ws + WS_YF));
            } break;
            case 2: {
                { pg8::Gemm g{(const bf16_t*)(ws + WS_YD), (const bf16_t*)(ws + WS_WDO + (size_t)l * MiB), T, D, 512}; pg8::StaticOrder So; So.init(T, D, F.G, F.bid);
                  pg8::EpiMerge1 E{(const bf16_t*)(ws + WS_SG), (bf16_t*)(ws + WS_MGT)};
                  pg8::gemm_phase<pg8::EpiMerge1, pg8::StaticOrder, true, true>(F.lds, g, So, E, F.tid); }
                ws = opq(ws);
                { pg8::Gemm g{(const bf16_t*)(ws + WS_YF), (const bf16_t*)(ws + WS_WFO + (size_t)l * MiB), T, D, 512}; pg8::StaticOrder So; So.init(T, D, F.G, F.bid);
                  pg8::EpiMerge2 E{(const bf16_t*)(ws + WS_SG) + (size_t)T * 1024, (const bf16_t*)(ws + WS_MGT), (bf16_t*)(ws + WS_MG)};
                  pg8::gemm_phase<pg8::EpiMerge2, pg8::StaticOrder, true, true>(F.lds, g, So, E, F.tid); }
            } break;
            case 3: {
                pg8::Gemm g{(const bf16_t*)(ws + WS_MG), (const bf16_t*)(ws + WS_WOUT + (size_t)l * 2 * MiB), T, D, D}; pg8::StaticOrder So; So.init(T, D, F.G, F.bid);
                pg8::EpiResidSS E{xin, XR, HN, (float*)(ws + WS_SSP)};
                pg8::gemm_phase<pg8::EpiResidSS, pg8::StaticOrder, true, true>(F.lds, g, So, E, F.tid);
            } break;
            case 4: {
                pg8::StaticOrder So; So.init(T, 2048, F.G, F.bid);
                LAS float* rsl = (LAS float*)(F.lds + 131072 + 4096);
                int pm0 = 0;
                { pg8::Unit u_; for (int ui = 0; ui < 2 && So.next(ui, u_); ++ui) { if (ui == 0) pm0 = u_.pm;
                      if (F.tid < 256) { const GAS f32x4* sp = (const GAS f32x4*)((const float*)(ws + WS_SSP) + (size_t)(u_.pm * 256 + F.tid) * 16);
                          const f32x4 s0 = sp[0], s1 = sp[1], s2 = sp[2], s3 = sp[3];
                          const float ss = ((s0[0] + s0[1]) + (s0[2] + s0[3])) + ((s1[0] + s1[1]) + (s1[2] + s1[3])) + ((s2[0] + s2[1]) + (s2[2] + s2[3])) + ((s3[0] + s3[1]) + (s3[2] + s3[3]));
                          rsl[(u_.pm == pm0 ? 0 : 256) + F.tid] = rsqrtf(ss * (1.0f / D) + EPS); } } }
                __syncthreads();
                { pg8::Gemm g{HN, (const bf16_t*)(ws + WS_WQ + (size_t)l * 4 * MiB), T, 2048, D};
                  pg8::EpiQP E{(bf16_t*)(ws + WS_QP), rsl, pm0};
                  pg8::gemm_phase<pg8::EpiQP, pg8::StaticOrder, true, true>(F.lds, g, So, E, F.tid); }
                asm volatile("s_waitcnt vmcnt(0)" ::: "memory");
                __syncthreads();
                if (F.tid == 0) { __builtin_amdgcn_fence(__ATOMIC_ACQUIRE, "agent"); asm volatile("s_waitcnt vmcnt(0)" ::: "memory"); }
                __syncthreads();
                ws = opq(ws);
                route::ph_route(F, So, (const bf16_t*)(ws + WS_QP), ARG_IN(11) + (size_t)l * 2 * 128 * 128, (int*)(ws + WS_EXPI), (float*)(ws + WS_GATE));
            } break;
            case 5: {
                const unsigned char* eu8 = ws + WS_EXP + (size_t)(l * 2) * peer::TBL_BYTES; const unsigned char* ev8 = eu8 + peer::TBL_BYTES;
                if (l + 1 < DEPTH)
                    peer::ph_peer_gather<1>(F, HN, ARG_IN(9) + l * D, (const float*)(ws + WS_SSP), (const int*)(ws + WS_EXPI), (const float*)(ws + WS_GATE), eu8, ev8, XR,
                                            ARG_IN(1) + (l + 1) * D, HN, ARG_IN(2) + (size_t)(l + 1) * D * INW, ARG_IN(3) + (l + 1) * 8, (float*)(ws + WS_LOGF), nullptr);
                else
                    peer::ph_peer_gather<2>(F, HN, ARG_IN(9) + l * D, (const float*)(ws + WS_SSP), (const int*)(ws + WS_EXPI), (const float*)(ws + WS_GATE), eu8, ev8, XR,
                                            ARG_IN(15), nullptr, nullptr, nullptr, nullptr, ARG_OUT);
            } break;
            }
        }
        if (ph + 1 < ARG_PHHI) { if (ARG_PHHI > N_PHASES) grid.sync(); else xcd_barrier(bar, F.tid); }
    }
}

extern "C" void kernel_launch(void* const* d_in, const int* in_sizes, int n_in, void* d_out, int out_size, void* d_ws, size_t ws_size, hipStream_t stream) {
    static int grid = 0;
    if (grid == 0) {
        if (n_in != 16 || ws_size < WS_END) { fprintf(stderr, "kernel_launch: unexpected inputs (n_in %d, ws %zu)\n", n_in, ws_size); grid = -1; return; }
        int dev = 0, cus = 0, per_cu = 0;
        if (hipGetDevice(&dev) != hipSuccess || hipDeviceGetAttribute(&cus, hipDeviceAttributeMultiprocessorCount, dev) != hipSuccess) { grid = -1; return; }
        if (hipFuncSetAttribute((const void*)mega_fwd, hipFuncAttributeMaxDynamicSharedMemorySize, LDS_BYTES) != hipSuccess) { fprintf(stderr, "kernel_launch: hipFuncSetAttribute failed\n"); grid = -1; return; }
        if (hipOccupancyMaxActiveBlocksPerMultiprocessor(&per_cu, (const void*)mega_fwd, NTHREADS, LDS_BYTES) != hipSuccess || per_cu < 1) { fprintf(stderr, "kernel_launch: occupancy query says %d\n", per_cu); per_cu = 1; }
        (void)hipGetLastError();
        grid = cus;
    }
    if (grid < 0) return;
    (void)hipMemsetAsync((char*)d_ws + WS_CTL, 0, CTL_ZERO_BYTES, stream);
    Args a{};
    for (int i = 0; i < 16; ++i) a.in[i] = (const float*)d_in[i];
    a.out = (float*)d_out; a.ws = (unsigned char*)d_ws; a.ph_lo = 0; a.ph_hi = N_PHASES;
    void* kargs[] = {&a};
    hipError_t e = hipLaunchCooperativeKernel((const void*)mega_fwd, dim3(grid), dim3(NTHREADS), kargs, LDS_BYTES, stream);
    if (e != hipSuccess) fprintf(stderr, "kernel_launch: cooperative launch failed: %s (grid %d)\n", hipGetErrorString(e), grid);
}
```

Measured before the change: 1.821 ms.

## Chain merge GEMMs in registers, store residual bf16, overlap table conversion with attention

The two merge GEMMs are fused into one paired-order pass. The first product is scaled in registers by the ratio of the two gates and accumulated with the second before a single store, which removes the intermediate temp buffer round-trip. The residual stream is stored as bf16 instead of fp32, the expert-table conversion moves from the prologue into idle slots of the layer-0 attention phase, and the cumsum is restructured to run per batch across waves. It also prefetches epilogue loads, uses a faster log-sigmoid and moves barrier fences. The residual stream loses precision in bf16, and dividing by the gate clamped to a tiny value risks numerical error.

```diff
diff --git a/kernel.hip b/kernel.hip
--- a/kernel.hip
+++ b/kernel.hip
@@ -17,7 +17,7 @@
 __host__ __device__ __forceinline__ int perm32(int rho) { const int n = rho >> 4, i = rho & 15; return 8 * (i >> 2) + 4 * n + (i & 3); }
 
 struct Unit { int pm, pn; };
-struct Gemm { const bf16_t* A; const bf16_t* Bt; int M, N, K; };
+struct Gemm { const bf16_t* A; const bf16_t* Bt; int M, N, K; const bf16_t* A2; const bf16_t* Bt2; };
 
 struct StaticOrder {
     int nM, nN, nwg, G, c;
@@ -28,6 +28,14 @@
         const int nig = WGM * nN, gid = wgid / nig, fm = gid * WGM, gsz = (nM - fm) < WGM ? (nM - fm) : WGM;
         u.pm = fm + ((wgid % nig) % gsz); u.pn = (wgid % nig) / gsz; return true;
     }
+    __device__ __forceinline__ void a_ready(const Unit&) const {}
+    __device__ __forceinline__ void done(const Unit&) const {}
+};
+
+struct PairOrder {
+    StaticOrder base;
+    __host__ __device__ void init(int M, int N, int G_, int c_) { base.init(M, N, G_, c_); }
+    __host__ __device__ bool next(int i, Unit& u) const { return base.next(i >> 1, u); }
     __device__ __forceinline__ void a_ready(const Unit&) const {}
     __device__ __forceinline__ void done(const Unit&) const {}
 };
@@ -45,7 +53,7 @@
 }
 
 template <int ACT  > struct EpiBf16 {
-    static constexpr bool PERM = true, AFTER_DRAIN = false; static_assert(ACT == 0 || ACT == 1, "EpiBf16: ACT is 0 (none) or 1 (gelu_pk)");
+    static constexpr bool PERM = true, AFTER_DRAIN = false, CHAIN = false; static_assert(ACT == 0 || ACT == 1, "EpiBf16: ACT is 0 (none) or 1 (gelu_pk)");
     bf16_t* O; int ldc; const float* bias; int split_cols; size_t split_stride; float scale0;
     __device__ __forceinline__ void operator()(const f32x4 (&acc)[2][2][4][2], const Unit& u, int wr, int wc, int fr, int fq) const {
         const int row0 = u.pm * BM + wr * 64 + fr; int colt = u.pn * BM; bf16_t* base = O;
@@ -123,7 +131,8 @@
     }
     for (;;) {
         const bool has_next = S.next(ui + 1, nxt);
-        const char* nA = has_next ? (const char*)g.A + (size_t)nxt.pm * tstep : cA; const char* nB = has_next ? (const char*)g.Bt + (size_t)nxt.pn * tstep : cB;
+        const bool nsec = Epi::CHAIN && ((ui + 1) & 1);
+        const char* nA = has_next ? (const char*)(nsec ? g.A2 : g.A) + (size_t)nxt.pm * tstep : cA; const char* nB = has_next ? (const char*)(nsec ? g.Bt2 : g.Bt) + (size_t)nxt.pn * tstep : cB;
         for (int t = 0; t < nt; t += 2) {
             const bool last = (t == nt - 2);
             const char* a1 = cA + (size_t)(t + 1) * kstep;
@@ -159,8 +168,10 @@
             }
         }
         if constexpr (ALIGN_EPI) { if (wr == 0) PG8_BAR; }
-        if constexpr (!Epi::AFTER_DRAIN) { E(acc, cur, wr, wc, fr, fq); S.done(cur); }
+        if constexpr (Epi::CHAIN) { if ((ui & 1) == 0) E.mid(acc, cur, wr, wc, fr, fq); else E(acc, cur, wr, wc, fr, fq); }
+        else if constexpr (!Epi::AFTER_DRAIN) { E(acc, cur, wr, wc, fr, fq); S.done(cur); }
         if (!has_next) break;
+        if (!Epi::CHAIN || (ui & 1))
 #pragma unroll
         for (int a = 0; a < 2; ++a)
 #pragma unroll
@@ -218,6 +229,10 @@
     v = max32(v);
     return fmaxf(__builtin_bit_cast(float, __builtin_amdgcn_readlane(__builtin_bit_cast(int, v), 0)), __builtin_bit_cast(float, __builtin_amdgcn_readlane(__builtin_bit_cast(int, v), 32)));
 }
+__device__ __forceinline__ float log_sigmoid(float f) {
+    const float e = __builtin_amdgcn_exp2f(-fabsf(f) * 1.4426950408889634f);
+    return fminf(f, 0.f) - __builtin_amdgcn_logf(1.0f + e) * 0.6931471805599453f;
+}
 __device__ __forceinline__ float bperm_f(int srclane, float v) { return __builtin_bit_cast(float, __builtin_amdgcn_ds_bpermute(srclane << 2, __builtin_bit_cast(int, v))); }
 __device__ __forceinline__ int bperm_i(int srclane, int v) { return __builtin_amdgcn_ds_bpermute(srclane << 2, v); }
 #define XB_TMO      128
@@ -274,14 +289,14 @@
             asm volatile("s_waitcnt vmcnt(0)" ::: "memory");
             const unsigned og = xb_add(&bar[XB_TOP], 1u);
             const unsigned tg = og / nx;
+            __builtin_amdgcn_fence(__ATOMIC_ACQUIRE, "agent");
             if (og + 1u == (tg + 1u) * nx) xb_add(&bar[XB_TOPGEN], 1u);
             else XB_SPIN(xb_ld(&bar[XB_TOPGEN]) == tg, bar);
-            __builtin_amdgcn_fence(__ATOMIC_ACQUIRE, "agent");
             xb_add(&bar[XB_XGEN(b.x)], 1u);
             asm volatile("s_waitcnt vmcnt(0)" ::: "memory");
         } else {
+            __builtin_amdgcn_fence(__ATOMIC_ACQUIRE, "agent");
             XB_SPIN(xb_ld(&bar[XB_XGEN(b.x)]) == gen, bar);
-            __builtin_amdgcn_fence(__ATOMIC_ACQUIRE, "agent");
             asm volatile("s_waitcnt vmcnt(0)" ::: "memory");
         }
     }
@@ -336,7 +351,7 @@
 
 namespace pg8 {
 struct EpiProj {
-    static constexpr bool PERM = true, AFTER_DRAIN = false;
+    static constexpr bool PERM = true, AFTER_DRAIN = false, CHAIN = false;
     bf16_t* qkv; bf16_t* sg;
     __device__ __forceinline__ void operator()(const f32x4 (&acc)[2][2][4][2], const Unit& u, int wr, int wc, int fr, int fq) const {
         const int row0 = u.pm * BM + wr * 64 + fr; const int ct = u.pn * BM;
@@ -363,61 +378,127 @@
     f[4] = __uint_as_float(w.z << 16); f[5] = __uint_as_float(w.z & 0xffff0000u); f[6] = __uint_as_float(w.w << 16); f[7] = __uint_as_float(w.w & 0xffff0000u);
 }
 struct EpiMerge1 {
-    static constexpr bool PERM = true, AFTER_DRAIN = false;
+    static constexpr bool PERM = true, AFTER_DRAIN = false, CHAIN = false;
     const bf16_t* sga; bf16_t* tmp;
     __device__ __forceinline__ void operator()(const f32x4 (&acc)[2][2][4][2], const Unit& u, int wr, int wc, int fr, int fq) const {
         const int row0 = u.pm * BM + wr * 64 + fr, col0 = u.pn * BM + wc * 32 + 8 * fq;
+        u32x4 gq[2][4][2];
 #pragma unroll
         for (int ai = 0; ai < 2; ++ai)
 #pragma unroll
+            for (int m = 0; m < 4; ++m)
+#pragma unroll
+                for (int bj = 0; bj < 2; ++bj) gq[ai][m][bj] = *(const GAS u32x4*)(sga + (size_t)(row0 + ai * HALF + m * 16) * 1024 + col0 + bj * HALF);
+#pragma unroll
+        for (int ai = 0; ai < 2; ++ai)
+#pragma unroll
             for (int m = 0; m < 4; ++m) { const size_t off = (size_t)(row0 + ai * HALF + m * 16) * 1024 + col0;
 #pragma unroll
-                for (int bj = 0; bj < 2; ++bj) { float g[8]; unpack8(*(const GAS u32x4*)(sga + off + bj * HALF), g);
+                for (int bj = 0; bj < 2; ++bj) { float g[8]; unpack8(gq[ai][m][bj], g);
                     const f32x4 v0 = acc[ai][bj][m][0], v1 = acc[ai][bj][m][1];
                     u32x4 w; w.x = cvt_pk_bf16(v0[0] * g[0], v0[1] * g[1]); w.y = cvt_pk_bf16(v0[2] * g[2], v0[3] * g[3]); w.z = cvt_pk_bf16(v1[0] * g[4], v1[1] * g[5]); w.w = cvt_pk_bf16(v1[2] * g[6], v1[3] * g[7]);
                     *(GAS u32x4*)(tmp + off + bj * HALF) = w; } }
     }
 };
 struct EpiMerge2 {
-    static constexpr bool PERM = true, AFTER_DRAIN = false;
+    static constexpr bool PERM = true, AFTER_DRAIN = false, CHAIN = false;
     const bf16_t* sgb; const bf16_t* tmp; bf16_t* mg;
     __device__ __forceinline__ void operator()(const f32x4 (&acc)[2][2][4][2], const Unit& u, int wr, int wc, int fr, int fq) const {
         const int row0 = u.pm * BM + wr * 64 + fr, col0 = u.pn * BM + wc * 32 + 8 * fq;
 #pragma unroll
-        for (int ai = 0; ai < 2; ++ai)
+        for (int ai = 0; ai < 2; ++ai) {
+            u32x4 gq[4][2], tq[4][2];
+#pragma unroll
+            for (int m = 0; m < 4; ++m)
+#pragma unroll
+                for (int bj = 0; bj < 2; ++bj) { const size_t o_ = (size_t)(row0 + ai * HALF + m * 16) * 1024 + col0 + bj * HALF; gq[m][bj] = *(const GAS u32x4*)(sgb + o_); tq[m][bj] = *(const GAS u32x4*)(tmp + o_); }
 #pragma unroll
             for (int m = 0; m < 4; ++m) { const size_t off = (size_t)(row0 + ai * HALF + m * 16) * 1024 + col0;
 #pragma unroll
-                for (int bj = 0; bj < 2; ++bj) { float g[8], t[8]; unpack8(*(const GAS u32x4*)(sgb + off + bj * HALF), g); unpack8(*(const GAS u32x4*)(tmp + off + bj * HALF), t);
+                for (int bj = 0; bj < 2; ++bj) { float g[8], t[8]; unpack8(gq[m][bj], g); unpack8(tq[m][bj], t);
                     const f32x4 a0 = acc[ai][bj][m][0], a1 = acc[ai][bj][m][1];
                     u32x4 w; w.x = cvt_pk_bf16(t[0] + g[0] * a0[0], t[1] + g[1] * a0[1]); w.y = cvt_pk_bf16(t[2] + g[2] * a0[2], t[3] + g[3] * a0[3]);
                     w.z = cvt_pk_bf16(t[4] + g[4] * a1[0], t[5] + g[5] * a1[1]); w.w = cvt_pk_bf16(t[6] + g[6] * a1[2], t[7] + g[7] * a1[3]);
-                    *(GAS u32x4*)(mg + off + bj * HALF) = w; } }
+                    *(GAS u32x4*)(mg + off + bj * HALF) = w; } } }
     }
 };
-struct EpiResidSS {
-    static constexpr bool PERM = true, AFTER_DRAIN = false;
-    const float* xin; float* xout; bf16_t* xb; float* ssp;
+struct EpiMergeC {
+    static constexpr bool PERM = true, AFTER_DRAIN = false, CHAIN = true;
+    const bf16_t* sga; const bf16_t* sgb; bf16_t* mg;
+    __device__ __forceinline__ void mid(f32x4 (&acc)[2][2][4][2], const Unit& u, int wr, int wc, int fr, int fq) const {
+        const int row0 = u.pm * BM + wr * 64 + fr, col0 = u.pn * BM + wc * 32 + 8 * fq;
+#pragma unroll
+        for (int ai = 0; ai < 2; ++ai) {
+            u32x4 gq[4][2], hq[4][2];
+#pragma unroll
+            for (int m = 0; m < 4; ++m)
+#pragma unroll
+                for (int bj = 0; bj < 2; ++bj) { const size_t o_ = (size_t)(row0 + ai * HALF + m * 16) * 1024 + col0 + bj * HALF; gq[m][bj] = *(const GAS u32x4*)(sga + o_); hq[m][bj] = *(const GAS u32x4*)(sgb + o_); }
+#pragma unroll
+            for (int m = 0; m < 4; ++m)
+#pragma unroll
+                for (int bj = 0; bj < 2; ++bj) { float g[8], h[8]; unpack8(gq[m][bj], g); unpack8(hq[m][bj], h);
+#pragma unroll
+                    for (int i = 0; i < 8; ++i) g[i] *= __builtin_amdgcn_rcpf(fmaxf(h[i], 7.8886090522101181e-31f));
+                    acc[ai][bj][m][0] = acc[ai][bj][m][0] * (f32x4){g[0], g[1], g[2], g[3]}; acc[ai][bj][m][1] = acc[ai][bj][m][1] * (f32x4){g[4], g[5], g[6], g[7]}; }
+        }
+    }
     __device__ __forceinline__ void operator()(const f32x4 (&acc)[2][2][4][2], const Unit& u, int wr, int wc, int fr, int fq) const {
         const int row0 = u.pm * BM + wr * 64 + fr, col0 = u.pn * BM + wc * 32 + 8 * fq;
+        u32x4 hq[2][4][2];
 #pragma unroll
         for (int ai = 0; ai < 2; ++ai)
 #pragma unroll
+            for (int m = 0; m < 4; ++m)
+#pragma unroll
+                for (int bj = 0; bj < 2; ++bj) hq[ai][m][bj] = *(const GAS u32x4*)(sgb + (size_t)(row0 + ai * HALF + m * 16) * 1024 + col0 + bj * HALF);
+#pragma unroll
+        for (int ai = 0; ai < 2; ++ai)
+#pragma unroll
+            for (int m = 0; m < 4; ++m) { const size_t off = (size_t)(row0 + ai * HALF + m * 16) * 1024 + col0;
+#pragma unroll
+                for (int bj = 0; bj < 2; ++bj) { float h[8]; unpack8(hq[ai][m][bj], h);
+#pragma unroll
+                    for (int i = 0; i < 8; ++i) h[i] = fmaxf(h[i], 7.8886090522101181e-31f);
+                    const f32x4 v0 = acc[ai][bj][m][0], v1 = acc[ai][bj][m][1];
+                    u32x4 w; w.x = cvt_pk_bf16(v0[0] * h[0], v0[1] * h[1]); w.y = cvt_pk_bf16(v0[2] * h[2], v0[3] * h[3]); w.z = cvt_pk_bf16(v1[0] * h[4], v1[1] * h[5]); w.w = cvt_pk_bf16(v1[2] * h[6], v1[3] * h[7]);
+                    *(GAS u32x4*)(mg + off + bj * HALF) = w; } }
+    }
+};
+template <bool XBF>
+struct EpiResidSS {
+    static constexpr bool PERM = true, AFTER_DRAIN = false, CHAIN = false;
+    const void* xin; bf16_t* xb; float* ssp;
+    __device__ __forceinline__ void operator()(const f32x4 (&acc)[2][2][4][2], const Unit& u, int wr, int wc, int fr, int fq) const {
+        const int row0 = u.pm * BM + wr * 64 + fr, col0 = u.pn * BM + wc * 32 + 8 * fq;
+#pragma unroll
+        for (int ai = 0; ai < 2; ++ai) {
+            f32x4 xq[4][2][2];
+#pragma unroll
+            for (int m = 0; m < 4; ++m)
+#pragma unroll
+                for (int bj = 0; bj < 2; ++bj) { const size_t o_ = (size_t)(row0 + ai * HALF + m * 16) * 1024 + col0 + bj * HALF;
+                    if constexpr (XBF) { const u32x4 w_ = *(const GAS u32x4*)((const bf16_t*)xin + o_);
+                        xq[m][bj][0][0] = __builtin_bit_cast(float, w_.x << 16); xq[m][bj][0][1] = __builtin_bit_cast(float, w_.x & 0xffff0000u);
+                        xq[m][bj][0][2] = __builtin_bit_cast(float, w_.y << 16); xq[m][bj][0][3] = __builtin_bit_cast(float, w_.y & 0xffff0000u);
+                        xq[m][bj][1][0] = __builtin_bit_cast(float, w_.z << 16); xq[m][bj][1][1] = __builtin_bit_cast(float, w_.z & 0xffff0000u);
+                        xq[m][bj][1][2] = __builtin_bit_cast(float, w_.w << 16); xq[m][bj][1][3] = __builtin_bit_cast(float, w_.w & 0xffff0000u); }
+                    else { const GAS f32x4* xp_ = (const GAS f32x4*)((const float*)xin + o_); xq[m][bj][0] = xp_[0]; xq[m][bj][1] = xp_[1]; } }
+#pragma unroll
             for (int m = 0; m < 4; ++m) { const int row = row0 + ai * HALF + m * 16; const size_t off = (size_t)row * 1024 + col0; float s = 0.f;
 #pragma unroll
                 for (int bj = 0; bj < 2; ++bj) {
-                    const f32x4 v0 = *(const GAS f32x4*)(xin + off + bj * HALF) + acc[ai][bj][m][0], v1 = *(const GAS f32x4*)(xin + off + bj * HALF + 4) + acc[ai][bj][m][1];
-                    *(GAS f32x4*)(xout + off + bj * HALF) = v0; *(GAS f32x4*)(xout + off + bj * HALF + 4) = v1;
+                    const f32x4 v0 = xq[m][bj][0] + acc[ai][bj][m][0], v1 = xq[m][bj][1] + acc[ai][bj][m][1];
                     u32x4 w; w.x = cvt_pk_bf16(v0[0], v0[1]); w.y = cvt_pk_bf16(v0[2], v0[3]); w.z = cvt_pk_bf16(v1[0], v1[1]); w.w = cvt_pk_bf16(v1[2], v1[3]);
                     *(GAS u32x4*)(xb + off + bj * HALF) = w;
                     s += ((v0[0] * v0[0] + v0[1] * v0[1]) + (v0[2] * v0[2] + v0[3] * v0[3])) + ((v1[0] * v1[0] + v1[1] * v1[1]) + (v1[2] * v1[2] + v1[3] * v1[3])); }
                 s += __builtin_bit_cast(float, __builtin_amdgcn_ds_swizzle(__builtin_bit_cast(int, s), 0x401F));
                 { auto rr = __builtin_amdgcn_permlane32_swap(__builtin_bit_cast(unsigned, s), __builtin_bit_cast(unsigned, s), false, false); s = __builtin_bit_cast(float, rr[0]) + __builtin_bit_cast(float, rr[1]); }
-                if (fq == 0) ((GAS float*)ssp)[(size_t)row * 16 + u.pn * 4 + wc] = s; }
+                if (fq == 0) ((GAS float*)ssp)[(size_t)row * 16 + u.pn * 4 + wc] = s; } }
     }
 };
 struct EpiQP {
-    static constexpr bool PERM = true, AFTER_DRAIN = false;
+    static constexpr bool PERM = true, AFTER_DRAIN = false, CHAIN = false;
     bf16_t* qp; const PG8_LAS float* rsl; int pm0;
     __device__ __forceinline__ void operator()(const f32x4 (&acc)[2][2][4][2], const Unit& u, int wr, int wc, int fr, int fq) const {
         const int rl0 = wr * 64 + fr, col0 = u.pn * BM + wc * 32 + 8 * fq;
@@ -520,28 +601,45 @@
         if (lane < 8) {
             float f = lane == 0 ? a[0] : lane == 1 ? a[1] : lane == 2 ? a[2] : lane == 3 ? a[3] : lane == 4 ? a[4] : lane == 5 ? a[5] : lane == 6 ? a[6] : a[7];
             f += bfg[lane];
-            logf[(size_t)row * 8 + lane] = fminf(f, 0.f) - log1pf(expf(-fabsf(f)));
+            logf[(size_t)row * 8 + lane] = log_sigmoid(f);
         }
     }
     __syncthreads();
 }
 __device__ __forceinline__ void ph_cumsum(Frame& F, const float* logfp_, float* cump_) {
-    const int lane = F.lane;
+    const int lane = F.lane, w = F.wave;
     const GAS float* logf = (const GAS float*)logfp_; GAS float* cum = (GAS float*)cump_;
-    for (int task = F.gw; task < 64; task += F.ngw) {
-        const int b = task >> 3, hh = task & 7;
-        float v[32];
-#pragma unroll
-        for (int i = 0; i < 32; ++i) v[i] = logf[((size_t)(b * S + lane * 32 + i)) * 8 + hh];
-#pragma unroll
-        for (int i = 1; i < 32; ++i) v[i] += v[i - 1];
-        float tot = v[31];
-#pragma unroll
-        for (int o = 1; o < 64; o <<= 1) { const float n = bperm_f(lane - o, tot); if (lane >= o) tot += n; }
-        const float base = tot - v[31];
-        GAS float* cp = cum + (size_t)task * S + lane * 32;
-#pragma unroll
-        for (int i = 0; i < 32; i += 4) { f32x4 o4 = {(v[i] + base) * LOG2E, (v[i + 1] + base) * LOG2E, (v[i + 2] + base) * LOG2E, (v[i + 3] + base) * LOG2E}; *(GAS f32x4*)(cp + i) = o4; }
+    LAS float* tot = (LAS float*)F.lds;
+    for (int b = F.bid; b < NB; b += F.G) {
+        const int t0 = w * 256 + lane * 4;
+        f32x4 x[4][2];
+#pragma unroll
+        for (int i = 0; i < 4; ++i) { const GAS f32x4* p_ = (const GAS f32x4*)(logf + ((size_t)(b * S + t0 + i)) * 8); x[i][0] = p_[0]; x[i][1] = p_[1]; }
+        float v[8][4], inc[8];
+#pragma unroll
+        for (int hh = 0; hh < 8; ++hh) {
+            v[hh][0] = x[0][hh >> 2][hh & 3];
+#pragma unroll
+            for (int i = 1; i < 4; ++i) v[hh][i] = v[hh][i - 1] + x[i][hh >> 2][hh & 3];
+            float t = v[hh][3];
+#pragma unroll
+            for (int o = 1; o < 64; o <<= 1) { const float n = bperm_f(lane - o, t); if (lane >= o) t += n; }
+            inc[hh] = t;
+        }
+        if (lane == 63) {
+#pragma unroll
+            for (int hh = 0; hh < 8; ++hh) tot[w * 8 + hh] = inc[hh];
+        }
+        __syncthreads();
+#pragma unroll
+        for (int hh = 0; hh < 8; ++hh) {
+            float base = inc[hh] - v[hh][3];
+#pragma unroll
+            for (int ww = 0; ww < 7; ++ww) base += (ww < w) ? tot[ww * 8 + hh] : 0.f;
+            const f32x4 o4 = {(v[hh][0] + base) * LOG2E, (v[hh][1] + base) * LOG2E, (v[hh][2] + base) * LOG2E, (v[hh][3] + base) * LOG2E};
+            *(GAS f32x4*)(cum + ((size_t)(b * 8 + hh)) * S + t0) = o4;
+        }
+        __syncthreads();
     }
 }
 namespace att {
@@ -591,13 +689,13 @@
     LAS float* tab = (LAS float*)(lds + LDS_TAB);
     const int qrel = wid * 32 + r32, qpos = q0 + qrel;
     const GAS float* cumg = (const GAS float*)cum;
-    const bf16_t* ksrc = Kh + (size_t)(8 * wid + (lane & 7)) * 512 + (lane >> 3) * 8;
+    const unsigned koff = (unsigned)(((8 * wid + (lane & 7)) * 512 + (lane >> 3) * 8) * 2);
     const int vrow = lane >> 3, vslot = lane & 7;
     const int vchunk = (((vslot >> 2) ^ ((vrow >> 1) & 1)) << 2) | (vslot & 3);
-    const bf16_t* vsrc = Vh + (size_t)(8 * wid + vrow) * 512 + vchunk * 8;
+    const unsigned voff = (unsigned)(((8 * wid + vrow) * 512 + vchunk * 8) * 2);
     const unsigned kdst = lds0 + LDS_K + wid * 1024, vdst = lds0 + LDS_V + wid * 1024;
-#define FX_DMA_K(t, slot) glds16(ksrc + (size_t)(t) * 64 * 512, (unsigned)__builtin_amdgcn_readfirstlane(kdst + (slot)))
-#define FX_DMA_V(t, slot) glds16(vsrc + (size_t)(t) * 64 * 512, (unsigned)__builtin_amdgcn_readfirstlane(vdst + (slot)))
+#define FX_DMA_K(t, slot) glds16s(Kh + (size_t)(t) * 64 * 512, koff, (unsigned)__builtin_amdgcn_readfirstlane(kdst + (slot)))
+#define FX_DMA_V(t, slot) glds16s(Vh + (size_t)(t) * 64 * 512, voff, (unsigned)__builtin_amdgcn_readfirstlane(vdst + (slot)))
     const int vq = (lane & 15) >> 2;
     const LAS unsigned char* vp0 = lds + LDS_V + ((lane >> 4) & 1) * 32 + (lane & 3) * 8 + (4 * hi + vq) * 128;
     const int vsw0 = ((vq >> 1) & 1) * 64, vsw1 = vsw0 ^ 64;
@@ -610,14 +708,18 @@
     for (int d0 = 0; d0 < 4; ++d0) qr[d0] = *(const GAS bf16x8*)(Qw + (size_t)r32 * 512 + d0 * 16 + hi * 8);
     float cq = cumg[qpos];
     asm volatile("" : "+v"(qr[0]), "+v"(qr[1]), "+v"(qr[2]), "+v"(qr[3]), "+v"(cq));
-    float mhat = 0.f, l_reg = 0.f; f32x16 o[2]; o[0] = f32x16{}; o[1] = f32x16{};
+    float mhat = 0.f; f32x16 o[2]; o[0] = f32x16{}; o[1] = f32x16{};
+    f32x16 osum = f32x16{};
+    const u32x4 onesw = {0x3F803F80u, 0x3F803F80u, 0x3F803F80u, 0x3F803F80u};
+    const bf16x8 ones = __builtin_bit_cast(bf16x8, onesw);
     bool resc = false;
     f32x16 pA0, pA1, pB0, pB1; bf16x8 kf[8]; s16x4 vlo[8], vhi[8]; u32x4 pw0, pw1, pw2, pw3;
     int sl_prev = 0, sl_cur = 0, sl_next = SLOTB;
 #define FX_ROT() do { sl_prev = sl_cur; sl_cur = sl_next; sl_next = (sl_next == 2 * SLOTB) ? 0 : sl_next + SLOTB; } while (0)
 #define FX_EX(v) __builtin_amdgcn_exp2f((v) + nmh)
 #define FX_RESC() do { if (resc) { _Pragma("unroll") for (int g_ = 0; g_ < 4; ++g_) { const f32x4 a4 = *(const LAS f32x4*)(wsf + 8 * g_ + 4 * hi); \
-        _Pragma("unroll") for (int d_ = 0; d_ < 2; ++d_) { o[d_][4 * g_] *= a4[0]; o[d_][4 * g_ + 1] *= a4[1]; o[d_][4 * g_ + 2] *= a4[2]; o[d_][4 * g_ + 3] *= a4[3]; } } } } while (0)
+        _Pragma("unroll") for (int d_ = 0; d_ < 2; ++d_) { o[d_][4 * g_] *= a4[0]; o[d_][4 * g_ + 1] *= a4[1]; o[d_][4 * g_ + 2] *= a4[2]; o[d_][4 * g_ + 3] *= a4[3]; } \
+        osum[4 * g_] *= a4[0]; osum[4 * g_ + 1] *= a4[1]; osum[4 * g_ + 2] *= a4[2]; osum[4 * g_ + 3] *= a4[3]; } } } while (0)
 #define FX_KLOAD2(kp, d0) do { kf[2 * (d0)] = *(const LAS bf16x8*)((kp) + (d0) * 256); kf[2 * (d0) + 1] = *(const LAS bf16x8*)((kp) + (d0) * 256 + 4096); } while (0)
 #define FX_CLOAD(X0, X1, cp, g) do { const f32x4 c0_ = *(const LAS f32x4*)((cp) + 8 * (g)), c1_ = *(const LAS f32x4*)((cp) + 32 + 8 * (g)); \
         X0[4 * (g)] = c0_[0]; X0[4 * (g) + 1] = c0_[1]; X0[4 * (g) + 2] = c0_[2]; X0[4 * (g) + 3] = c0_[3]; X1[4 * (g)] = c1_[0]; X1[4 * (g) + 1] = c1_[1]; X1[4 * (g) + 2] = c1_[2]; X1[4 * (g) + 3] = c1_[3]; } while (0)
@@ -645,11 +747,11 @@
 #define FX_VRD(i) do { vlo[i] = vtr(vp_ + ((((i) >> 2) ? vsw1 : vsw0) + ((i) & 3) * 2048)); vhi[i] = vtr(vp_ + ((((i) >> 2) ? vsw1 : vsw0) + ((i) & 3) * 2048 + 1024)); } while (0)
 #define FX_KRD(G, d0) do { if (G) { FX_KLOAD2(kp0 + sl_next, d0); FX_SBAR(); } } while (0)
 #define FX_CRD(G, X0, X1, t, g) do { if (G) { FX_CLOAD(X0, X1, cp0 + 64 * ((t) + 1), g); FX_SBAR(); } } while (0)
-#define FX_GAPA(MF, a0, a1, a2, a3, W0, W1, PW) do { MF; sacc += a0; sacc += a1; sacc += a2; sacc += a3; W0; W1; FX_PIN(PW); FX_PIN(sacc); FX_SBAR(); } while (0)
+#define FX_GAPA(MF, a0, a1, a2, a3, W0, W1, PW) do { MF; W0; W1; FX_PIN(PW); FX_SBAR(); } while (0)
 #define FX_GAPB(MF, X, i) do { MF; X[i] = FX_EX(X[i]); X[i + 1] = FX_EX(X[i + 1]); X[i + 2] = FX_EX(X[i + 2]); X[i + 3] = FX_EX(X[i + 3]); FX_PIN(X); FX_SBAR(); } while (0)
 #define FX_STEP(C0, C1, P0, P1, t, MASK, GK, GV, GL) do { FX_SBAR(); \
     const LAS unsigned char* vp_ = vp0 + sl_prev; \
-    FX_VRD(0); FX_SBAR(); float sacc = P0[0] + P0[1]; \
+    FX_VRD(0); FX_SBAR(); \
                        FX_GAPA(C0 = ATT_MFMA(kf[0], qr[0], C0), P0[2], P0[3], P0[4], P0[5],     pw0[0] = FX_PKW(P0, 0),  pw0[1] = FX_PKW(P0, 2),  pw0); \
     FX_VRD(4); FX_SBAR(); FX_GAPA(C1 = ATT_MFMA(kf[1], qr[0], C1), P0[6], P0[7], P0[8], P0[9],     pw0[2] = FX_PKW(P0, 4),  pw0[3] = FX_PKW(P0, 6),  pw0); \
     FX_VRD(1); FX_SBAR(); FX_GAPA(C0 = ATT_MFMA(kf[2], qr[1], C0),    P0[10], P0[11], P0[12], P0[13], pw1[0] = FX_PKW(P0, 8),  pw1[1] = FX_PKW(P0, 10), pw1); \
@@ -658,17 +760,16 @@
     FX_VRD(6); FX_SBAR(); FX_GAPA(C1 = ATT_MFMA(kf[5], qr[2], C1),    P1[6], P1[7], P1[8], P1[9],     pw2[2] = FX_PKW(P1, 4),  pw2[3] = FX_PKW(P1, 6),  pw2); \
     FX_VRD(3); FX_SBAR(); FX_GAPA(C0 = ATT_MFMA(kf[6], qr[3], C0),    P1[10], P1[11], P1[12], P1[13], pw3[0] = FX_PKW(P1, 8),  pw3[1] = FX_PKW(P1, 10), pw3); \
     FX_VRD(7); FX_SBAR(); FX_GAPA(C1 = ATT_MFMA(kf[7], qr[3], C1),    P1[14], P1[15], 0.f, 0.f,       pw3[2] = FX_PKW(P1, 12), pw3[3] = FX_PKW(P1, 14), pw3); \
-    l_reg += sacc; \
     if (GK) FX_DMA_K((t) + 3, sl_cur); if (GV) FX_DMA_V((t) + 1, sl_next);                                \
     if (MASK) fx_cmask(C0, C1, (t) - (NT - 4), qrel, hi); \
     { const float rm = fx_rowmax(C0, C1) + (cq - mhat); resc = false;                                      \
       if (__builtin_expect(__any(rm > FTHR), 0)) { const float dl = __builtin_fmaxf(rm, 0.f); mhat += dl;     \
-          const float f = __builtin_amdgcn_exp2f(-dl); l_reg *= f; if (hi == 0) wsf[r32] = f; resc = true; } } \
+          const float f = __builtin_amdgcn_exp2f(-dl); if (hi == 0) wsf[r32] = f; resc = true; } } \
     const float nmh = cq - mhat; FX_SBAR(); \
-    FX_CRD(GL, P0, P1, t, 0); FX_GAPB(o[0] = ATT_MFMA(FX_PAF(0), FX_VFR(0), o[0]), C0, 0);  FX_CRD(GL, P0, P1, t, 1); FX_GAPB(o[1] = ATT_MFMA(FX_PAF(0), FX_VFR(4), o[1]), C0, 4); \
-    FX_KRD(GL, 0); FX_GAPB(o[0] = ATT_MFMA(FX_PAF(1), FX_VFR(1), o[0]), C0, 8);  FX_KRD(GL, 1); FX_GAPB(o[1] = ATT_MFMA(FX_PAF(1), FX_VFR(5), o[1]), C0, 12); \
-    FX_KRD(GL, 2); FX_GAPB(o[0] = ATT_MFMA(FX_PAF(2), FX_VFR(2), o[0]), C1, 0);  FX_KRD(GL, 3); FX_GAPB(o[1] = ATT_MFMA(FX_PAF(2), FX_VFR(6), o[1]), C1, 4); \
-    FX_CRD(GL, P0, P1, t, 2); FX_GAPB(o[0] = ATT_MFMA(FX_PAF(3), FX_VFR(3), o[0]), C1, 8);  FX_CRD(GL, P0, P1, t, 3); FX_GAPB(o[1] = ATT_MFMA(FX_PAF(3), FX_VFR(7), o[1]), C1, 12); \
+    FX_CRD(GL, P0, P1, t, 0); FX_GAPB(o[0] = ATT_MFMA(FX_PAF(0), FX_VFR(0), o[0]), C0, 0);  FX_CRD(GL, P0, P1, t, 1); FX_GAPB(o[1] = ATT_MFMA(FX_PAF(0), FX_VFR(4), o[1]); osum = ATT_MFMA(FX_PAF(0), ones, osum), C0, 4); \
+    FX_KRD(GL, 0); FX_GAPB(o[0] = ATT_MFMA(FX_PAF(1), FX_VFR(1), o[0]), C0, 8);  FX_KRD(GL, 1); FX_GAPB(o[1] = ATT_MFMA(FX_PAF(1), FX_VFR(5), o[1]); osum = ATT_MFMA(FX_PAF(1), ones, osum), C0, 12); \
+    FX_KRD(GL, 2); FX_GAPB(o[0] = ATT_MFMA(FX_PAF(2), FX_VFR(2), o[0]), C1, 0);  FX_KRD(GL, 3); FX_GAPB(o[1] = ATT_MFMA(FX_PAF(2), FX_VFR(6), o[1]); osum = ATT_MFMA(FX_PAF(2), ones, osum), C1, 4); \
+    FX_CRD(GL, P0, P1, t, 2); FX_GAPB(o[0] = ATT_MFMA(FX_PAF(3), FX_VFR(3), o[0]), C1, 8);  FX_CRD(GL, P0, P1, t, 3); FX_GAPB(o[1] = ATT_MFMA(FX_PAF(3), FX_VFR(7), o[1]); osum = ATT_MFMA(FX_PAF(3), ones, osum), C1, 12); \
     } while (0)
     int t = 1;
     for (; t + 5 < NT; t += 2) {
@@ -681,25 +782,18 @@
         FX_STEP(pA0, pA1, pB0, pB1, t + 1, true, (t + 4 < NT), (t + 2 < NT), (t + 2 < NT));     FX_ENDW(t + 1); FX_RESC(); FX_ROT();
     }
     FX_STEP(pB0, pB1, pA0, pA1, NT - 1, true, false, false, false); FX_RESC();
-    { float sacc = pB0[0] + pB0[1];
-#pragma unroll
-      for (int r = 2; r < 16; ++r) sacc += pB0[r];
-#pragma unroll
-      for (int r = 0; r < 16; ++r) sacc += pB1[r];
-      l_reg += sacc;
+    {
       pw0 = (u32x4){FX_PKW(pB0, 0), FX_PKW(pB0, 2), FX_PKW(pB0, 4), FX_PKW(pB0, 6)}; pw1 = (u32x4){FX_PKW(pB0, 8), FX_PKW(pB0, 10), FX_PKW(pB0, 12), FX_PKW(pB0, 14)};
       pw2 = (u32x4){FX_PKW(pB1, 0), FX_PKW(pB1, 2), FX_PKW(pB1, 4), FX_PKW(pB1, 6)}; pw3 = (u32x4){FX_PKW(pB1, 8), FX_PKW(pB1, 10), FX_PKW(pB1, 12), FX_PKW(pB1, 14)};
       const LAS unsigned char* vp_ = vp0 + sl_cur;
 #pragma unroll
       for (int i = 0; i < 8; ++i) FX_VRD(i);
       o[0] = ATT_MFMA(FX_PAF(0), FX_VFR(0), o[0]); o[1] = ATT_MFMA(FX_PAF(0), FX_VFR(4), o[1]); o[0] = ATT_MFMA(FX_PAF(1), FX_VFR(1), o[0]); o[1] = ATT_MFMA(FX_PAF(1), FX_VFR(5), o[1]);
-      o[0] = ATT_MFMA(FX_PAF(2), FX_VFR(2), o[0]); o[1] = ATT_MFMA(FX_PAF(2), FX_VFR(6), o[1]); o[0] = ATT_MFMA(FX_PAF(3), FX_VFR(3), o[0]); o[1] = ATT_MFMA(FX_PAF(3), FX_VFR(7), o[1]); }
-    { auto rr = __builtin_amdgcn_permlane32_swap(__float_as_uint(l_reg), __float_as_uint(l_reg), false, false); l_reg = __uint_as_float(rr[0]) + __uint_as_float(rr[1]); }
-    if (hi == 0) wsf[32 + r32] = 1.0f / l_reg;
-    asm volatile("s_waitcnt lgkmcnt(0)" ::: "memory");
+      o[0] = ATT_MFMA(FX_PAF(2), FX_VFR(2), o[0]); o[1] = ATT_MFMA(FX_PAF(2), FX_VFR(6), o[1]); o[0] = ATT_MFMA(FX_PAF(3), FX_VFR(3), o[0]); o[1] = ATT_MFMA(FX_PAF(3), FX_VFR(7), o[1]);
+      osum = ATT_MFMA(FX_PAF(0), ones, osum); osum = ATT_MFMA(FX_PAF(1), ones, osum); osum = ATT_MFMA(FX_PAF(2), ones, osum); osum = ATT_MFMA(FX_PAF(3), ones, osum); }
     float rli[16];
 #pragma unroll
-    for (int g = 0; g < 4; ++g) { const f32x4 a4 = *(const LAS f32x4*)(wsf + 32 + 8 * g + 4 * hi); rli[4 * g] = a4[0]; rli[4 * g + 1] = a4[1]; rli[4 * g + 2] = a4[2]; rli[4 * g + 3] = a4[3]; }
+    for (int r = 0; r < 16; ++r) rli[r] = 1.0f / osum[r];
     LAS bf16_t* stg = (LAS bf16_t*)(lds + LDS_OST) + wid * 2048;
 #pragma unroll
     for (int db = 0; db < 2; ++db)
@@ -935,7 +1029,9 @@
 }
 }
 
-__device__ __forceinline__ void ph_attention(Frame& F, const bf16_t* QKV, const float* BT, const float* CUM, const float* lamv, const float* subg, float lam_init, bf16_t* YD, bf16_t* YF) {
+template <class Hook>
+__device__ __forceinline__ void ph_attention(Frame& F, const bf16_t* QKV, const float* BT, const float* CUM, const float* lamv, const float* subg, float lam_init, bf16_t* YD, bf16_t* YF, Hook after_unit) {
+    int unit_no = 0;
     const int vcu = (F.G % 8 == 0) ? (F.bid % 8) * (F.G / 8) + F.bid / 8 : F.bid;
     const float l01 = wave_sum(lamv[F.lane] * lamv[64 + F.lane]), l23 = wave_sum(lamv[128 + F.lane] * lamv[192 + F.lane]);
     const float lam = expf(l01) - expf(l23) + lam_init;
@@ -943,12 +1039,14 @@
         const int bh = pi >> 3, s = pi & 7, b = bh >> 2, h = bh & 3;
         for (int k = 0; k < 2; ++k) {
             att::diff_unit(F.lds, F.tid, b, h, k == 0 ? 15 - s : s, QKV, QKV + (size_t)T * 512, QKV + (size_t)2 * T * 512, YD, BT + h * 129, lam, 1.0f - lam_init, subg);
+            after_unit(unit_no++);
         }
     }
     for (int pi = vcu; pi < 256; pi += F.G) {
         const int bh = pi >> 2, s = pi & 3, b = bh >> 3, h = bh & 7;
         for (int k = 0; k < 2; ++k) {
             att::fox_unit(F.lds, F.tid, b, h, k == 0 ? 7 - s : s, QKV + (size_t)3 * T * 512, QKV + (size_t)4 * T * 512, QKV + (size_t)5 * T * 512, YF, CUM + (size_t)bh * S);
+            after_unit(unit_no++);
         }
     }
 }
@@ -962,20 +1060,13 @@
 constexpr int ROWB = 768;
 constexpr size_t TBL_BYTES = (size_t)NEXP * ROWB;
 
-__device__ __forceinline__ unsigned e2m3_code(float x) {
-    const float a = fminf(fabsf(x), 7.5f);
-    float c = a < 2.f ? __builtin_rintf(a * 8.f) : (a < 4.f ? 16.f + __builtin_rintf((a - 2.f) * 4.f) : 24.f + __builtin_rintf((a - 4.f) * 2.f));
-    return (unsigned)c | (x < 0.f ? 32u : 0u);
-}
-__device__ __forceinline__ void convert_chunk(const float* eu, const float* ev, unsigned char* dst, LAS unsigned char* stg, int lane, int which, size_t ch) {
+__device__ __forceinline__ void convert_stage(LAS unsigned char* stg, int lane, const f32x4 (&in_)[8]) {
+#pragma unroll
+    for (int k = 0; k < 8; ++k) { const int pidx = k * 64 + lane; *(LAS f32x4*)(stg + pidx * 16 + (pidx >> 3) * 16) = in_[k]; }
+}
+__device__ __forceinline__ void convert_encode(unsigned char* dst, LAS unsigned char* stg, int lane, int which, size_t ch) {
     const size_t per_l = (size_t)NEXP * D / 32;
-    const GAS f32x4* src = (const GAS f32x4*)(which == 0 ? eu : ev);
     const float sc = which == 0 ? USCALE : VSCALE;
-    f32x4 in_[8];
-#pragma unroll
-    for (int k = 0; k < 8; ++k) in_[k] = src[ch * 512 + k * 64 + lane];
-#pragma unroll
-    for (int k = 0; k < 8; ++k) { const int pidx = k * 64 + lane; *(LAS f32x4*)(stg + pidx * 16 + (pidx >> 3) * 16) = in_[k]; }
     asm volatile("s_waitcnt lgkmcnt(0)" ::: "memory");
     const size_t i = ch * 64 + lane;
     const size_t l = i / per_l, r = i % per_l;
@@ -993,47 +1084,13 @@
     GAS u32x2* d2 = (GAS u32x2*)(dst + (l * 2 + which) * TBL_BYTES + r * 24);
     d2[0] = (u32x2){o[0], o[1]}; d2[1] = (u32x2){o[2], o[3]}; d2[2] = (u32x2){o[4], o[5]};
 }
-__device__ __forceinline__ void convert_tables(Frame& F, const float* eu, const float* ev, unsigned char* dst) {
-    const size_t nch = (size_t)NEXP * D / 2048;
-    const size_t per_l = (size_t)NEXP * D / 32;
-    const int lane = F.lane;
-    LAS unsigned char* stg = F.lds + F.wave * 9216;
-    for (int which = 0; which < 2; ++which) {
-        const GAS f32x4* src = (const GAS f32x4*)(which == 0 ? eu : ev);
-        const float sc = which == 0 ? USCALE : VSCALE;
-        f32x4 in_[8], nx_[8];
-        size_t ch = (size_t)F.gw;
-        if (ch < nch) {
-#pragma unroll
-            for (int k = 0; k < 8; ++k) in_[k] = src[ch * 512 + k * 64 + lane];
-        }
-        for (; ch < nch; ch += (size_t)F.ngw) {
-            const size_t chn = ch + (size_t)F.ngw;
-            if (chn < nch) {
-#pragma unroll
-                for (int k = 0; k < 8; ++k) nx_[k] = src[chn * 512 + k * 64 + lane];
-            }
-#pragma unroll
-            for (int k = 0; k < 8; ++k) { const int pidx = k * 64 + lane; *(LAS f32x4*)(stg + pidx * 16 + (pidx >> 3) * 16) = in_[k]; }
-            asm volatile("s_waitcnt lgkmcnt(0)" ::: "memory");
-            const size_t i = ch * 64 + lane;
-            const size_t l = i / per_l, r = i % per_l;
-            v6u o;
-            {   v16f ev_, od_;
-#pragma unroll
-                for (int k = 0; k < 8; ++k) {
-                    const f32x4 v = *(const LAS f32x4*)(stg + lane * 144 + k * 16) * sc;
-                    ev_[2 * k] = v[0]; od_[2 * k] = v[1]; ev_[2 * k + 1] = v[2]; od_[2 * k + 1] = v[3];
-                }
-                o = __builtin_amdgcn_cvt_scalef32_2xpk16_fp6_f32(ev_, od_, 1.0f);
-            }
-            asm volatile("s_waitcnt lgkmcnt(0)" ::: "memory");
-            GAS u32x2* d2 = (GAS u32x2*)(dst + (l * 2 + which) * TBL_BYTES + r * 24);
-            d2[0] = (u32x2){o[0], o[1]}; d2[1] = (u32x2){o[2], o[3]}; d2[2] = (u32x2){o[4], o[5]};
-#pragma unroll
-            for (int k = 0; k < 8; ++k) in_[k] = nx_[k];
-        }
-    }
+__device__ __forceinline__ void convert_chunk(const float* eu, const float* ev, unsigned char* dst, LAS unsigned char* stg, int lane, int which, size_t ch) {
+    const GAS f32x4* src = (const GAS f32x4*)(which == 0 ? eu : ev);
+    f32x4 in_[8];
+#pragma unroll
+    for (int k = 0; k < 8; ++k) in_[k] = src[ch * 512 + k * 64 + lane];
+    convert_stage(stg, lane, in_);
+    convert_encode(dst, stg, lane, which, ch);
 }
 
 __device__ __forceinline__ float allreduce16(float s) {
@@ -1046,7 +1103,7 @@
 __device__ __forceinline__ v32f dec32(unsigned a, unsigned b, unsigned c, unsigned d, unsigned e, unsigned f) { return __builtin_amdgcn_cvt_scalef32_pk32_f32_fp6((v6u){a, b, c, d, e, f}, 1.0f); }
 
 template <int MODE>
-__device__ __forceinline__ void ph_peer_gather(Frame& F, const bf16_t* HNp, const float* g2pp, const float* SSPp, const int* EXPIp, const float* GATEp, const unsigned char* EU6p, const unsigned char* EV6p, float* XRp,
+__device__ __forceinline__ void ph_peer_gather(Frame& F, const bf16_t* HNp, const float* g2pp, const float* SSPp, const int* EXPIp, const float* GATEp, const unsigned char* EU6p, const unsigned char* EV6p, bf16_t* XRp,
                                                const float* gnp, bf16_t* HNoutp, const float* wffp, const float* bfgp, float* logfp, float* outp) {
     const int lane0 = F.lane;
     LAS float* wl = (LAS float*)F.lds;
@@ -1070,7 +1127,7 @@
     for (int t = F.gw; t < T; t += F.ngw) {
         int lane = lane0; asm volatile("" : "+v"(lane));
         const unsigned char* wsb = opq(wsb0);
-        const GAS bf16_t* HN = (const GAS bf16_t*)(wsb + WS_HN); GAS float* XR = (GAS float*)(wsb + WS_XR);
+        const GAS bf16_t* HN = (const GAS bf16_t*)(wsb + WS_HN); GAS bf16_t* XRB = (GAS bf16_t*)(wsb + WS_XR);
         const int r32 = lane & 31, hi = lane >> 5;
         int idx0 = pi0, idx1 = pi1; float gate0 = pg0, gate1 = pg1; const float ssv0 = pss;
         if (t + F.ngw < T) PEER_PREF(t + F.ngw, lane, wsb);
@@ -1153,8 +1210,11 @@
         }
 #pragma unroll
         for (int k = 0; k < 5; ++k) { PEER_VLOAD(59 + k, (k + 5) % 6); PEER_VCOMP(54 + k, k); }
-#pragma unroll
-        for (int k = 0; k < 5; ++k) PEER_VCOMP(59 + k, (k + 5) % 6);
+        PEER_VCOMP(59, 5); PEER_VCOMP(60, 0);
+        int e0 = r32 * 32 + hi * 16; asm volatile("" : "+v"(e0));
+        v4u xa, xc;
+        { const GAS v4u* xp = (const GAS v4u*)(HN + (size_t)t * D + e0); xa = xp[0]; xc = xp[1]; }
+        PEER_VCOMP(61, 1); PEER_VCOMP(62, 2); PEER_VCOMP(63, 3);
 #undef PEER_VLOAD
 #undef PEER_VCOMP
         float pv[16];
@@ -1164,18 +1224,21 @@
             const float ox = hi ? acc[j][0] : acc[8 + j][0], oy = hi ? acc[j][1] : acc[8 + j][1];
             pv[2 * j] = mx + bperm_f(lane ^ 32, ox); pv[2 * j + 1] = my + bperm_f(lane ^ 32, oy);
         }
-        int e0 = r32 * 32 + hi * 16; asm volatile("" : "+v"(e0));
-        GAS f32x4* xp = (GAS f32x4*)(XR + (size_t)t * D + e0);
         f32x4 xv[4];
-#pragma unroll
-        for (int j = 0; j < 4; ++j) xv[j] = xp[j];
+        {
+#pragma unroll
+          for (int j = 0; j < 2; ++j) {
+              xv[j][0]     = __builtin_bit_cast(float, xa[2 * j] << 16); xv[j][1]     = __builtin_bit_cast(float, xa[2 * j] & 0xffff0000u); xv[j][2]     = __builtin_bit_cast(float, xa[2 * j + 1] << 16); xv[j][3]     = __builtin_bit_cast(float, xa[2 * j + 1] & 0xffff0000u);
+              xv[2 + j][0] = __builtin_bit_cast(float, xc[2 * j] << 16); xv[2 + j][1] = __builtin_bit_cast(float, xc[2 * j] & 0xffff0000u); xv[2 + j][2] = __builtin_bit_cast(float, xc[2 * j + 1] << 16); xv[2 + j][3] = __builtin_bit_cast(float, xc[2 * j + 1] & 0xffff0000u); } }
         float ss = 0.f;
 #pragma unroll
         for (int j = 0; j < 4; ++j) { xv[j][0] += pv[4 * j]; xv[j][1] += pv[4 * j + 1]; xv[j][2] += pv[4 * j + 2]; xv[j][3] += pv[4 * j + 3];
             ss += xv[j][0] * xv[j][0] + xv[j][1] * xv[j][1] + xv[j][2] * xv[j][2] + xv[j][3] * xv[j][3]; }
         if (MODE != 2) {
-#pragma unroll
-            for (int j = 0; j < 4; ++j) xp[j] = xv[j];
+            v4u r0, r1;
+            r0[0] = pk2(xv[0][0], xv[0][1]); r0[1] = pk2(xv[0][2], xv[0][3]); r0[2] = pk2(xv[1][0], xv[1][1]); r0[3] = pk2(xv[1][2], xv[1][3]);
+            r1[0] = pk2(xv[2][0], xv[2][1]); r1[1] = pk2(xv[2][2], xv[2][3]); r1[2] = pk2(xv[3][0], xv[3][1]); r1[3] = pk2(xv[3][2], xv[3][3]);
+            GAS v4u* rp = (GAS v4u*)(XRB + (size_t)t * D + e0); rp[0] = r0; rp[1] = r1;
         }
         ss = wave_sum(ss);
         const float rs = rsqrtf(ss * (1.0f / D) + EPS);
@@ -1200,7 +1263,7 @@
             if (lane < 8) {
                 float f = lane == 0 ? a[0] : lane == 1 ? a[1] : lane == 2 ? a[2] : lane == 3 ? a[3] : lane == 4 ? a[4] : lane == 5 ? a[5] : lane == 6 ? a[6] : a[7];
                 f += bfgp[lane];
-                ((GAS float*)(wsb + WS_LOGF))[(size_t)t * 8 + lane] = fminf(f, 0.f) - log1pf(expf(-fabsf(f)));
+                ((GAS float*)(wsb + WS_LOGF))[(size_t)t * 8 + lane] = log_sigmoid(f);
             }
         }
         if (MODE == 1) {
@@ -1357,17 +1420,14 @@
           int l_ = t_ & 63; asm volatile("" : "+v"(l_));
           F.tid = t_; F.lane = l_; F.wave = __builtin_amdgcn_readfirstlane(t_ >> 6); F.bid = b_; F.gw = b_ * NWAVES + F.wave; }
         unsigned char* ws = ARG_WS;
-        float* XR = (float*)(ws + WS_XR);
+        bf16_t* XRB = (bf16_t*)(ws + WS_XR);
         bf16_t* HN = (bf16_t*)(ws + WS_HN);
         if (ph == 0) {
             ph_prologue(F);
             __syncthreads();
-            peer::convert_tables(F, ARG_IN(12), ARG_IN(13), ws + WS_EXP);
-            __syncthreads();
             ph_rmsnorm(F, ARG_IN(0), ARG_IN(1), HN, ARG_IN(2), ARG_IN(3), (float*)(ws + WS_LOGF));
         } else {
             const int l = (ph - 1) / NPL, k = (ph - 1) % NPL;
-            const float* xin = (l == 0) ? ARG_IN(0) : XR;
             switch (k) {
             case 0: {
                 ph_cumsum(F, (const float*)(ws + WS_LOGF), (float*)(ws + WS_CUM));
@@ -1377,21 +1437,41 @@
             } break;
             case 1: {
                 const float lam_init = 0.8f - 0.6f * expf(-0.3f * (float)l);
-                ph_attention(F, (const bf16_t*)(ws + WS_A), (const float*)(ws + WS_BT), (const float*)(ws + WS_CUM), ARG_IN(4) + l * 256, ARG_IN(5) + l * 128, lam_init, (bf16_t*)(ws + WS_YD), (bf16_t*)(ws + WS_YF));
+                if (l == 0) {
+                    constexpr size_t NCHL = (size_t)NEXP * D / 2048, PERSLOT = 2;
+                    size_t cvc = (size_t)F.gw;
+                    auto conv = [&](int) {
+                        if (cvc + (size_t)F.ngw < 2 * NCHL) {
+                            int lc_ = F.lane; asm volatile("" : "+v"(lc_));
+                            const size_t c0_ = cvc, c1_ = cvc + (size_t)F.ngw;
+                            const GAS f32x4* s0_ = (const GAS f32x4*)(c0_ < NCHL ? ARG_IN(12) : ARG_IN(13)) + (c0_ % NCHL) * 512 + lc_;
+                            const GAS f32x4* s1_ = (const GAS f32x4*)(c1_ < NCHL ? ARG_IN(12) : ARG_IN(13)) + (c1_ % NCHL) * 512 + lc_;
+                            f32x4 a_[8], b_[8];
+#pragma unroll
+                            for (int k = 0; k < 8; ++k) { a_[k] = s0_[k * 64]; b_[k] = s1_[k * 64]; }
+                            LAS unsigned char* stg_ = F.lds + F.wave * 9216;
+                            peer::convert_stage(stg_, lc_, a_); peer::convert_encode(ARG_WS + WS_EXP, stg_, lc_, (int)(c0_ / NCHL), c0_ % NCHL);
+                            peer::convert_stage(stg_, lc_, b_); peer::convert_encode(ARG_WS + WS_EXP, stg_, lc_, (int)(c1_ / NCHL), c1_ % NCHL);
+                            cvc += 2 * (size_t)F.ngw;
+                        }
+                        __syncthreads();
+                    };
+                ph_attention(F, (const bf16_t*)(ws + WS_A), (const float*)(ws + WS_BT), (const float*)(ws + WS_CUM), ARG_IN(4) + l * 256, ARG_IN(5) + l * 128, lam_init, (bf16_t*)(ws + WS_YD), (bf16_t*)(ws + WS_YF), conv);
+                    for (; cvc < 2 * NCHL; cvc += (size_t)F.ngw) { int lc_ = F.lane; asm volatile("" : "+v"(lc_)); peer::convert_chunk(ARG_IN(12), ARG_IN(13), ARG_WS + WS_EXP, F.lds + F.wave * 9216, lc_, (int)(cvc / NCHL), cvc % NCHL); }
+                } else {
+                ph_attention(F, (const bf16_t*)(ws + WS_A), (const float*)(ws + WS_BT), (const float*)(ws + WS_CUM), ARG_IN(4) + l * 256, ARG_IN(5) + l * 128, lam_init, (bf16_t*)(ws + WS_YD), (bf16_t*)(ws + WS_YF), [](int) {});
+                }
             } break;
             case 2: {
-                { pg8::Gemm g{(const bf16_t*)(ws + WS_YD), (const bf16_t*)(ws + WS_WDO + (size_t)l * MiB), T, D, 512}; pg8::StaticOrder So; So.init(T, D, F.G, F.bid);
-                  pg8::EpiMerge1 E{(const bf16_t*)(ws + WS_SG), (bf16_t*)(ws + WS_MGT)};
-                  pg8::gemm_phase<pg8::EpiMerge1, pg8::StaticOrder, true, true>(F.lds, g, So, E, F.tid); }
-                ws = opq(ws);
-                { pg8::Gemm g{(const bf16_t*)(ws + WS_YF), (const bf16_t*)(ws + WS_WFO + (size_t)l * MiB), T, D, 512}; pg8::StaticOrder So; So.init(T, D, F.G, F.bid);
-                  pg8::EpiMerge2 E{(const bf16_t*)(ws + WS_SG) + (size_t)T * 1024, (const bf16_t*)(ws + WS_MGT), (bf16_t*)(ws + WS_MG)};
-                  pg8::gemm_phase<pg8::EpiMerge2, pg8::StaticOrder, true, true>(F.lds, g, So, E, F.tid); }
+                pg8::Gemm g{(const bf16_t*)(ws + WS_YD), (const bf16_t*)(ws + WS_WDO + (size_t)l * MiB), T, D, 512, (const bf16_t*)(ws + WS_YF), (const bf16_t*)(ws + WS_WFO + (size_t)l * MiB)};
+                pg8::PairOrder So; So.init(T, D, F.G, F.bid);
+                pg8::EpiMergeC E{(const bf16_t*)(ws + WS_SG), (const bf16_t*)(ws + WS_SG) + (size_t)T * 1024, (bf16_t*)(ws + WS_MG)};
+                pg8::gemm_phase<pg8::EpiMergeC, pg8::PairOrder, true, true>(F.lds, g, So, E, F.tid);
             } break;
             case 3: {
                 pg8::Gemm g{(const bf16_t*)(ws + WS_MG), (const bf16_t*)(ws + WS_WOUT + (size_t)l * 2 * MiB), T, D, D}; pg8::StaticOrder So; So.init(T, D, F.G, F.bid);
-                pg8::EpiResidSS E{xin, XR, HN, (float*)(ws + WS_SSP)};
-                pg8::gemm_phase<pg8::EpiResidSS, pg8::StaticOrder, true, true>(F.lds, g, So, E, F.tid);
+                if (l == 0) { pg8::EpiResidSS<false> E{ARG_IN(0), HN, (float*)(ws + WS_SSP)}; pg8::gemm_phase<pg8::EpiResidSS<false>, pg8::StaticOrder, true, true>(F.lds, g, So, E, F.tid); }
+                else        { pg8::EpiResidSS<true>  E{XRB,       HN, (float*)(ws + WS_SSP)}; pg8::gemm_phase<pg8::EpiResidSS<true>,  pg8::StaticOrder, true, true>(F.lds, g, So, E, F.tid); }
             } break;
             case 4: {
                 pg8::StaticOrder So; So.init(T, 2048, F.G, F.bid);
@@ -1416,10 +1496,10 @@
             case 5: {
                 const unsigned char* eu8 = ws + WS_EXP + (size_t)(l * 2) * peer::TBL_BYTES; const unsigned char* ev8 = eu8 + peer::TBL_BYTES;
                 if (l + 1 < DEPTH)
-                    peer::ph_peer_gather<1>(F, HN, ARG_IN(9) + l * D, (const float*)(ws + WS_SSP), (const int*)(ws + WS_EXPI), (const float*)(ws + WS_GATE), eu8, ev8, XR,
+                    peer::ph_peer_gather<1>(F, HN, ARG_IN(9) + l * D, (const float*)(ws + WS_SSP), (const int*)(ws + WS_EXPI), (const float*)(ws + WS_GATE), eu8, ev8, XRB,
                                             ARG_IN(1) + (l + 1) * D, HN, ARG_IN(2) + (size_t)(l + 1) * D * INW, ARG_IN(3) + (l + 1) * 8, (float*)(ws + WS_LOGF), nullptr);
                 else
-                    peer::ph_peer_gather<2>(F, HN, ARG_IN(9) + l * D, (const float*)(ws + WS_SSP), (const int*)(ws + WS_EXPI), (const float*)(ws + WS_GATE), eu8, ev8, XR,
+                    peer::ph_peer_gather<2>(F, HN, ARG_IN(9) + l * D, (const float*)(ws + WS_SSP), (const int*)(ws + WS_EXPI), (const float*)(ws + WS_GATE), eu8, ev8, XRB,
                                             ARG_IN(15), nullptr, nullptr, nullptr, nullptr, ARG_OUT);
             } break;
             }
```

Result: faster. 1.702 ms (-6.6%).
